# Optimization experiments

Measured on AMD Instinct MI355X. Metric: run time of the kernel, lower is better.

## Reference

```python
"""One inference step of a hybrid causal decoder trunk: DEPTH interleaved layers, two request groups, one set of weights.

Layer i (mixer = i mod 3, DeepNorm post-norm, alpha = (2*DEPTH)**0.25, macaron channel mixer):
  x <- LN(alpha*x + 0.5*SwiGLU_1(x))
  x <- LN(alpha*x + Mixer_{i mod 3}(x))
  x <- LN(alpha*x + 0.5*SwiGLU_2(x))
Mixer 0 (layers 0, 3): dilated sliding-window attention, 3 head groups with (window, dilation) =
  (128,1), (512,4), (2048,16); each query reads itself and the keys at distances d, 2d, ... <= window
  (129 keys per group); partial rotary (first quarter of head dims, theta 500000); the groups' outputs
  for head slot h are merged with weights proportional to their softmax denominators.
Mixer 1 (layer 1): gated DeltaNet (short causal conv on q/k/v, L2-normed q/k, per-head decay, delta rule, gated RMSNorm).
Mixer 2 (layer 2): Mamba-2 SSD (grouped B/C, causal conv on x/B/C, SiLU gate, grouped gated RMSNorm).

Inputs:
  x_prompt (BATCH, SEQ, D_MODEL), positions 0..SEQ-1 (fresh sequences, zero initial state)
  x_sample (DEC_BATCH, DEC_SEQ, D_MODEL), positions PAST_LEN..PAST_LEN+DEC_SEQ-1
  cache_a_kv_w{128,512,2048}: (N_A_LAYERS, DEC_BATCH, min(W, PAST_LEN), 2, A_HEADS, A_HEAD_DIM)
      rotated keys [.., 0] and values [.., 1] of the last min(W, PAST_LEN) positions, oldest first
  state_b_ssm  (N_B_LAYERS, DEC_BATCH, B_V_HEADS, B_HEAD_DIM, B_HEAD_DIM)   delta-rule matrix (key x value)
  state_b_conv (N_B_LAYERS, DEC_BATCH, B_CONV-1, B_CONV_DIM)                last pre-conv q/k/v rows
  state_c_ssm  (N_C_LAYERS, DEC_BATCH, C_HEADS, C_HEAD_DIM, C_D_STATE)      SSD state
  state_c_conv (N_C_LAYERS, DEC_BATCH, C_CONV-1, C_CONV_DIM)                last pre-conv x/B/C rows
Returns the tuple
  (y_prompt (BATCH, SEQ, D_MODEL), y_sample (DEC_BATCH, DEC_SEQ, D_MODEL),
   a128_p (N_A_LAYERS, BATCH, min(128,SEQ), 2, A_HEADS, A_HEAD_DIM), a128_s (N_A_LAYERS, DEC_BATCH, min(128,PAST_LEN), 2, A_HEADS, A_HEAD_DIM),
   a512_p, a512_s, a2048_p, a2048_s  (same layout with W = 512, 2048),
   b_ssm_p (N_B_LAYERS, BATCH, ...), b_ssm_s (N_B_LAYERS, DEC_BATCH, ...),
   b_conv_p, b_conv_s, c_ssm_p, c_ssm_s, c_conv_p, c_conv_s)  each in the layout of its state input.
"""
import math
import jax
import jax.numpy as jnp
from jax import lax

D_MODEL = 2048
BATCH = 2
SEQ = 4096
DEPTH = 4
DEC_BATCH = 8
DEC_SEQ = 4
PAST_LEN = 16384

N_MIXERS = 3
N_A_LAYERS = (DEPTH + 2) // 3
N_B_LAYERS = (DEPTH + 1) // 3
N_C_LAYERS = DEPTH // 3
DN_ALPHA = (2.0 * DEPTH) ** 0.25
DN_BETA = (8.0 * DEPTH) ** -0.25
LN_EPS = 1e-5
RMS_EPS = 1e-6
D_FF = 5632
CHUNK = 64

A_WINDOWS = (128, 512, 2048)
A_DILATIONS = (1, 4, 16)
A_GROUPS = 3
A_HEADS = 8
A_HEAD_DIM = 128
A_ROT_DIM = A_HEAD_DIM // 4
A_SPAN = 128
A_BLOCK = 128
ROPE_THETA = 500000.0
A_QKV = 3 * A_GROUPS * A_HEADS * A_HEAD_DIM

B_QK_HEADS = 16
B_V_HEADS = 32
B_HEAD_DIM = 128
B_CONV = 4
B_KEY_DIM = B_QK_HEADS * B_HEAD_DIM
B_VAL_DIM = B_V_HEADS * B_HEAD_DIM
B_CONV_DIM = 2 * B_KEY_DIM + B_VAL_DIM
B_IN = B_CONV_DIM + B_VAL_DIM + 2 * B_V_HEADS

C_D_INNER = 2 * D_MODEL
C_HEAD_DIM = 64
C_HEADS = C_D_INNER // C_HEAD_DIM
C_GROUPS = 8
C_D_STATE = 128
C_CONV = 4
C_CONV_DIM = C_D_INNER + 2 * C_GROUPS * C_D_STATE
C_IN = C_D_INNER + C_CONV_DIM + C_HEADS


F32 = jnp.float32


def layer_norm(x, g, b):
    xf = x.astype(F32)
    mu = jnp.mean(xf, -1, keepdims=True)
    xc = xf - mu
    var = jnp.mean(xc * xc, -1, keepdims=True)
    return (xc * lax.rsqrt(var + LN_EPS) * g.astype(F32) + b.astype(F32)).astype(x.dtype)


def post_norm(x, f, g, b):
    return layer_norm(DN_ALPHA * x + f, g, b)


def swiglu(x, w_gu, w_down):
    gate, up = jnp.split(x @ w_gu, 2, axis=-1)
    return (jax.nn.silu(gate) * up) @ w_down


def causal_conv(u, prev, w):
    K = w.shape[0]
    T = u.shape[1]
    full = jnp.concatenate([prev.astype(u.dtype), u], axis=1)
    out = full[:, 0:T] * w[0]
    for j in range(1, K):
        out = out + full[:, j:j + T] * w[j]
    return out, full[:, T:]


def _pad_time(t, tp):
    return jnp.pad(t, [(0, 0), (0, tp - t.shape[1])] + [(0, 0)] * (t.ndim - 2))


def _chunk(t, c):
    bn, tp = t.shape[:2]
    return jnp.moveaxis(t.reshape(bn, tp // c, c, *t.shape[2:]), 1, 0)


def rope_partial(x, pos):
    half = A_ROT_DIM // 2
    inv_freq = ROPE_THETA ** (-jnp.arange(half, dtype=F32) / half)
    ang = pos.astype(F32)[:, None] * inv_freq[None, :]
    cos = jnp.cos(ang)[:, None, :]
    sin = jnp.sin(ang)[:, None, :]
    xr = x[..., :A_ROT_DIM].astype(F32)
    x1, x2 = xr[..., :half], xr[..., half:]
    rot = jnp.concatenate([x1 * cos - x2 * sin, x2 * cos + x1 * sin], -1).astype(x.dtype)
    return jnp.concatenate([rot, x[..., A_ROT_DIM:]], -1)


def a_project(x, pos, w_qkv):
    bn, t, _ = x.shape
    qkv = (x @ w_qkv).reshape(bn, t, 3, A_GROUPS * A_HEADS, A_HEAD_DIM)
    q = rope_partial(qkv[:, :, 0], pos)
    k = rope_partial(qkv[:, :, 1], pos)
    v = qkv[:, :, 2]
    split = lambda z: z.reshape(bn, t, A_GROUPS, A_HEADS, A_HEAD_DIM)
    return split(q), split(k), split(v)


def _attend(s, mask):
    s = jnp.where(mask, s, -jnp.inf)
    m = jnp.max(s, -1, keepdims=True)
    p = jnp.exp(s - m)
    l = jnp.sum(p, -1, keepdims=True)
    return p / l, (m + jnp.log(l))[..., 0]


def dilated_group_prompt(q, k, v, dil):
    bn, t, h, dh = q.shape
    period = dil * A_BLOCK
    tp = -(-t // period) * period
    L = tp // dil
    nb = L // A_BLOCK

    def by_stride(z):
        z = _pad_time(z, tp).reshape(bn, L, dil, h, dh).transpose(0, 2, 1, 3, 4)
        return z.reshape(bn, dil, nb, A_BLOCK, h, dh)

    def with_prev(z):
        prev = jnp.pad(z, ((0, 0), (0, 0), (1, 0), (0, 0), (0, 0), (0, 0)))[:, :, :-1]
        return jnp.concatenate([prev, z], axis=3)

    qb = by_stride(q)
    kk = with_prev(by_stride(k))
    vv = with_prev(by_stride(v))
    s = jnp.einsum('brnqhd,brnkhd->brnhqk', qb, kk, preferred_element_type=F32) * (A_HEAD_DIM ** -0.5)
    qi = jnp.arange(A_BLOCK)[:, None]
    ki = jnp.arange(2 * A_BLOCK)[None, :]
    dist = A_BLOCK + qi - ki
    band = (dist >= 0) & (dist <= A_SPAN)
    has_prev = (jnp.arange(nb) > 0)[:, None, None] | (ki >= A_BLOCK)[None]
    mask = (band[None] & has_prev)[:, None]
    p, lse = _attend(s, mask)
    o = jnp.einsum('brnhqk,brnkhd->brnqhd', p, vv.astype(F32))
    o = o.reshape(bn, dil, L, h, dh).transpose(0, 2, 1, 3, 4).reshape(bn, tp, h, dh)[:, :t]
    lse = lse.transpose(0, 1, 2, 4, 3).reshape(bn, dil, L, h).transpose(0, 2, 1, 3).reshape(bn, tp, h)[:, :t]
    return o, lse


def dilated_group_sample(q, k_all, v_all, dil):
    t = q.shape[1]
    wb = k_all.shape[1] - t
    idx = wb + jnp.arange(t)[:, None] - dil * jnp.arange(A_SPAN + 1)[None, :]
    valid = idx >= 0
    idx = jnp.maximum(idx, 0)
    kg = k_all[:, idx]
    vg = v_all[:, idx]
    s = jnp.einsum('bthd,btkhd->bhtk', q, kg, preferred_element_type=F32) * (A_HEAD_DIM ** -0.5)
    p, lse = _attend(s, valid[None, None])
    o = jnp.einsum('bhtk,btkhd->bthd', p, vg.astype(F32))
    return o, lse.transpose(0, 2, 1)


def a_merge(outs, lses, w_o, dtype):
    o = jnp.stack(outs)
    wts = jax.nn.softmax(jnp.stack(lses), axis=0)
    o = jnp.einsum('gbthd,gbth->bthd', o, wts)
    bn, t = o.shape[:2]
    return o.reshape(bn, t, A_HEADS * A_HEAD_DIM).astype(dtype) @ w_o


def mixer_a_prompt(x, w_qkv, w_o):
    t = x.shape[1]
    q, k, v = a_project(x, jnp.arange(t), w_qkv)
    outs, lses, rows = [], [], []
    for g in range(A_GROUPS):
        o, lse = dilated_group_prompt(q[:, :, g], k[:, :, g], v[:, :, g], A_DILATIONS[g])
        outs.append(o)
        lses.append(lse)
        keep = min(A_WINDOWS[g], t)
        rows.append(jnp.stack([k[:, t - keep:, g], v[:, t - keep:, g]], axis=2))
    return a_merge(outs, lses, w_o, x.dtype), rows


def mixer_a_sample(x, bufs, w_qkv, w_o):
    t = x.shape[1]
    q, k, v = a_project(x, PAST_LEN + jnp.arange(t), w_qkv)
    outs, lses, rows = [], [], []
    for g in range(A_GROUPS):
        buf = bufs[g]
        wb = buf.shape[1]
        k_all = jnp.concatenate([buf[:, :, 0], k[:, :, g].astype(buf.dtype)], axis=1)
        v_all = jnp.concatenate([buf[:, :, 1], v[:, :, g].astype(buf.dtype)], axis=1)
        o, lse = dilated_group_sample(q[:, :, g], k_all, v_all, A_DILATIONS[g])
        outs.append(o)
        lses.append(lse)
        rows.append(jnp.stack([k_all, v_all], axis=2)[:, t:t + wb])
    return a_merge(outs, lses, w_o, x.dtype), rows


def l2norm(z):
    zf = z.astype(F32)
    return zf * lax.rsqrt(jnp.sum(zf * zf, -1, keepdims=True) + 1e-6)


def gated_delta_chunked(q, k, v, g, beta, s0):
    bn, t, h, dk = q.shape
    c = min(CHUNK, t)
    tp = -(-t // c) * c
    q = q * dk ** -0.5
    xs = [_chunk(_pad_time(z, tp), c) for z in (q, k, v, g, beta)]
    xs[3] = jnp.cumsum(xs[3], axis=2)
    ii = jnp.arange(c)[:, None]
    jj = jnp.arange(c)[None, :]
    incl = ii >= jj
    strict = ii > jj
    eye = jnp.eye(c, dtype=F32)

    def step(S, inp):
        q_c, k_c, v_c, g_c, b_c = inp
        gh = g_c.transpose(0, 2, 1)
        decay = jnp.exp(jnp.where(incl, gh[..., :, None] - gh[..., None, :], -jnp.inf))
        kb = k_c * b_c[..., None]
        lmat = jnp.where(strict, jnp.einsum('bihd,bjhd->bhij', kb, k_c) * decay, 0.0)
        rhs = jnp.concatenate([v_c * b_c[..., None], kb * jnp.exp(g_c)[..., None]], -1).transpose(0, 2, 1, 3)
        sol = lax.linalg.triangular_solve(lmat + eye, rhs, left_side=True, lower=True, unit_diagonal=True)
        dv = v_c.shape[-1]
        u, w = sol[..., :dv], sol[..., dv:]
        v_new = u - jnp.einsum('bhcd,bhde->bhce', w, S)
        qk = jnp.where(incl, jnp.einsum('bihd,bjhd->bhij', q_c, k_c) * decay, 0.0)
        o = (jnp.einsum('bihd,bhde->bihe', q_c * jnp.exp(g_c)[..., None], S)
             + jnp.einsum('bhij,bhje->bihe', qk, v_new))
        k_dec = k_c * jnp.exp(g_c[:, -1:] - g_c)[..., None]
        S = S * jnp.exp(gh[..., -1])[..., None, None] + jnp.einsum('bchd,bhce->bhde', k_dec, v_new)
        return S, o

    S, o = lax.scan(step, s0, tuple(xs))
    o = jnp.moveaxis(o, 0, 1).reshape(bn, tp, h, -1)[:, :t]
    return o, S


def mixer_b(x, s0, conv0, w_in, conv_w, a_log, dt_bias, norm_w, w_out):
    bn, t, _ = x.shape
    qkv, z, b_raw, a_raw = jnp.split(x @ w_in, [B_CONV_DIM, B_CONV_DIM + B_VAL_DIM,
                                                B_CONV_DIM + B_VAL_DIM + B_V_HEADS], axis=-1)
    qkv, conv_new = causal_conv(qkv, conv0, conv_w)
    qkv = jax.nn.silu(qkv)
    q, k, v = jnp.split(qkv, [B_KEY_DIM, 2 * B_KEY_DIM], axis=-1)
    rep = B_V_HEADS // B_QK_HEADS
    q = jnp.repeat(l2norm(q.reshape(bn, t, B_QK_HEADS, B_HEAD_DIM)), rep, axis=2)
    k = jnp.repeat(l2norm(k.reshape(bn, t, B_QK_HEADS, B_HEAD_DIM)), rep, axis=2)
    v = v.reshape(bn, t, B_V_HEADS, B_HEAD_DIM).astype(F32)
    beta = jax.nn.sigmoid(b_raw.astype(F32))
    g = -jnp.exp(a_log.astype(F32)) * jax.nn.softplus(a_raw.astype(F32) + dt_bias.astype(F32))
    o, s_new = gated_delta_chunked(q, k, v, g, beta, s0.astype(F32))
    o = o * lax.rsqrt(jnp.mean(o * o, -1, keepdims=True) + RMS_EPS) * norm_w.astype(F32)
    o = o * jax.nn.silu(z.reshape(bn, t, B_V_HEADS, B_HEAD_DIM).astype(F32))
    y = o.reshape(bn, t, B_VAL_DIM).astype(x.dtype) @ w_out
    return y, s_new, conv_new


def ssd_chunked(x, dt, a, bm, cm, h0):
    bn, t = x.shape[:2]
    c = min(CHUNK, t)
    tp = -(-t // c) * c
    la = dt * a
    xs = [_chunk(_pad_time(z, tp), c) for z in (x, dt, la, bm, cm)]
    xs[2] = jnp.cumsum(xs[2], axis=2)
    tri = (jnp.arange(c)[:, None] >= jnp.arange(c)[None, :])[None, :, :, None, None]

    def step(h, inp):
        x_c, dt_c, acs, b_c, c_c = inp
        decay = jnp.exp(jnp.where(tri, acs[:, :, None] - acs[:, None, :], -jnp.inf))
        cb = jnp.einsum('bign,bjgn->bijg', c_c, b_c)
        y = jnp.einsum('bijg,bijgh,bjghp->bighp', cb, decay, dt_c[..., None] * x_c)
        y = y + jnp.einsum('bign,bghpn->bighp', c_c, h) * jnp.exp(acs)[..., None]
        w_end = jnp.exp(acs[:, -1:] - acs) * dt_c
        h = (h * jnp.exp(acs[:, -1])[..., None, None]
             + jnp.einsum('bjgn,bjghp->bghpn', b_c, w_end[..., None] * x_c))
        return h, y

    h, y = lax.scan(step, h0, tuple(xs))
    y = jnp.moveaxis(y, 0, 1).reshape(bn, tp, *x.shape[2:])[:, :t]
    return y, h


def mixer_c(x, h0, conv0, w_in, conv_w, conv_b, dt_bias, a_log, d_skip, norm_w, w_out):
    bn, t, _ = x.shape
    hg = C_HEADS // C_GROUPS
    z, xbc, dt = jnp.split(x @ w_in, [C_D_INNER, C_D_INNER + C_CONV_DIM], axis=-1)
    xbc, conv_new = causal_conv(xbc, conv0, conv_w)
    xbc = jax.nn.silu(xbc + conv_b)
    xs, bm, cm = jnp.split(xbc, [C_D_INNER, C_D_INNER + C_GROUPS * C_D_STATE], axis=-1)
    xs = xs.reshape(bn, t, C_GROUPS, hg, C_HEAD_DIM).astype(F32)
    bm = bm.reshape(bn, t, C_GROUPS, C_D_STATE).astype(F32)
    cm = cm.reshape(bn, t, C_GROUPS, C_D_STATE).astype(F32)
    dt = jax.nn.softplus(dt.astype(F32) + dt_bias.astype(F32)).reshape(bn, t, C_GROUPS, hg)
    a = -jnp.exp(a_log.astype(F32)).reshape(C_GROUPS, hg)
    h0 = h0.astype(F32).reshape(bn, C_GROUPS, hg, C_HEAD_DIM, C_D_STATE)
    y, h_new = ssd_chunked(xs, dt, a, bm, cm, h0)
    y = y + d_skip.astype(F32).reshape(C_GROUPS, hg)[..., None] * xs
    y = y.reshape(bn, t, C_D_INNER) * jax.nn.silu(z.astype(F32))
    yg = y.reshape(bn, t, C_GROUPS, C_D_INNER // C_GROUPS)
    yg = yg * lax.rsqrt(jnp.mean(yg * yg, -1, keepdims=True) + RMS_EPS)
    y = yg.reshape(bn, t, C_D_INNER) * norm_w.astype(F32)
    out = y.astype(x.dtype) @ w_out
    return out, h_new.reshape(bn, C_HEADS, C_HEAD_DIM, C_D_STATE), conv_new


def setup_inputs(seed: int = 0) -> dict:
    key = jax.random.key(seed)
    ks = list(jax.random.split(key, 40))

    def nrm(shape, scale):
        return scale * jax.random.normal(ks.pop(), shape, F32)

    def dt_bias(shape):
        u = jax.random.uniform(ks.pop(), shape, F32)
        dt = jnp.exp(u * (math.log(0.1) - math.log(0.001)) + math.log(0.001))
        return dt + jnp.log(-jnp.expm1(-dt))

    def a_log(shape):
        return jnp.log(jax.random.uniform(ks.pop(), shape, F32, 1.0, 16.0))

    d = D_MODEL
    inp = {}
    inp['x_prompt'] = nrm((BATCH, SEQ, d), 1.0)
    inp['x_sample'] = nrm((DEC_BATCH, DEC_SEQ, d), 1.0)
    for w in A_WINDOWS:
        inp['cache_a_kv_w%d' % w] = nrm((N_A_LAYERS, DEC_BATCH, min(w, PAST_LEN), 2, A_HEADS, A_HEAD_DIM), 1.0)
    inp['state_b_ssm'] = nrm((N_B_LAYERS, DEC_BATCH, B_V_HEADS, B_HEAD_DIM, B_HEAD_DIM), 0.1)
    inp['state_b_conv'] = nrm((N_B_LAYERS, DEC_BATCH, B_CONV - 1, B_CONV_DIM), 1.0)
    inp['state_c_ssm'] = nrm((N_C_LAYERS, DEC_BATCH, C_HEADS, C_HEAD_DIM, C_D_STATE), 0.1)
    inp['state_c_conv'] = nrm((N_C_LAYERS, DEC_BATCH, C_CONV - 1, C_CONV_DIM), 1.0)
    inp['ln_g'] = 1.0 + nrm((DEPTH, 3, d), 0.02)
    inp['ln_b'] = nrm((DEPTH, 3, d), 0.02)
    inp['ffn1_w_gu'] = nrm((DEPTH, d, 2 * D_FF), d ** -0.5)
    inp['ffn1_w_down'] = nrm((DEPTH, D_FF, d), DN_BETA * D_FF ** -0.5)
    inp['ffn2_w_gu'] = nrm((DEPTH, d, 2 * D_FF), d ** -0.5)
    inp['ffn2_w_down'] = nrm((DEPTH, D_FF, d), DN_BETA * D_FF ** -0.5)
    inp['a_w_qkv'] = nrm((N_A_LAYERS, d, A_QKV), d ** -0.5)
    inp['a_w_o'] = nrm((N_A_LAYERS, A_HEADS * A_HEAD_DIM, d), DN_BETA * (A_HEADS * A_HEAD_DIM) ** -0.5)
    inp['b_w_in'] = nrm((N_B_LAYERS, d, B_IN), d ** -0.5)
    inp['b_conv_w'] = nrm((N_B_LAYERS, B_CONV, B_CONV_DIM), B_CONV ** -0.5)
    inp['b_a_log'] = a_log((N_B_LAYERS, B_V_HEADS))
    inp['b_dt_bias'] = dt_bias((N_B_LAYERS, B_V_HEADS))
    inp['b_norm_w'] = 1.0 + nrm((N_B_LAYERS, B_HEAD_DIM), 0.02)
    inp['b_w_out'] = nrm((N_B_LAYERS, B_VAL_DIM, d), DN_BETA * B_VAL_DIM ** -0.5)
    inp['c_w_in'] = nrm((N_C_LAYERS, d, C_IN), d ** -0.5)
    inp['c_conv_w'] = nrm((N_C_LAYERS, C_CONV, C_CONV_DIM), C_CONV ** -0.5)
    inp['c_conv_b'] = nrm((N_C_LAYERS, C_CONV_DIM), 0.02)
    inp['c_dt_bias'] = dt_bias((N_C_LAYERS, C_HEADS))
    inp['c_a_log'] = a_log((N_C_LAYERS, C_HEADS))
    inp['c_d'] = 1.0 + nrm((N_C_LAYERS, C_HEADS), 0.1)
    inp['c_norm_w'] = 1.0 + nrm((N_C_LAYERS, C_D_INNER), 0.02)
    inp['c_w_out'] = nrm((N_C_LAYERS, C_D_INNER, d), DN_BETA * C_D_INNER ** -0.5)
    return inp


def reference(x_prompt, x_sample, cache_a_kv_w128, cache_a_kv_w512, cache_a_kv_w2048,
              state_b_ssm, state_b_conv, state_c_ssm, state_c_conv,
              ln_g, ln_b, ffn1_w_gu, ffn1_w_down, ffn2_w_gu, ffn2_w_down,
              a_w_qkv, a_w_o,
              b_w_in, b_conv_w, b_a_log, b_dt_bias, b_norm_w, b_w_out,
              c_w_in, c_conv_w, c_conv_b, c_dt_bias, c_a_log, c_d, c_norm_w, c_w_out):
    a_bufs = (cache_a_kv_w128, cache_a_kv_w512, cache_a_kv_w2048)
    out_dtype = x_prompt.dtype
    xp, xs = x_prompt, x_sample
    bp = xp.shape[0]
    a_p = [[] for _ in range(A_GROUPS)]
    a_s = [[] for _ in range(A_GROUPS)]
    b_ssm_p, b_ssm_s, b_conv_p, b_conv_s = [], [], [], []
    c_ssm_p, c_ssm_s, c_conv_p, c_conv_s = [], [], [], []
    for i in range(DEPTH):
        kind, j = i % N_MIXERS, i // N_MIXERS
        xp = post_norm(xp, 0.5 * swiglu(xp, ffn1_w_gu[i], ffn1_w_down[i]), ln_g[i, 0], ln_b[i, 0])
        xs = post_norm(xs, 0.5 * swiglu(xs, ffn1_w_gu[i], ffn1_w_down[i]), ln_g[i, 0], ln_b[i, 0])
        if kind == 0:
            mp, rows_p = mixer_a_prompt(xp, a_w_qkv[j], a_w_o[j])
            ms, rows_s = mixer_a_sample(xs, [buf[j] for buf in a_bufs], a_w_qkv[j], a_w_o[j])
            for g in range(A_GROUPS):
                a_p[g].append(rows_p[g])
                a_s[g].append(rows_s[g])
        elif kind == 1:
            s0 = jnp.zeros((bp, B_V_HEADS, B_HEAD_DIM, B_HEAD_DIM), F32)
            cv0 = jnp.zeros((bp, B_CONV - 1, B_CONV_DIM), xp.dtype)
            mp, sp, cp = mixer_b(xp, s0, cv0, b_w_in[j], b_conv_w[j], b_a_log[j], b_dt_bias[j], b_norm_w[j], b_w_out[j])
            ms, ss, cs = mixer_b(xs, state_b_ssm[j], state_b_conv[j], b_w_in[j], b_conv_w[j], b_a_log[j],
                                 b_dt_bias[j], b_norm_w[j], b_w_out[j])
            b_ssm_p.append(sp)
            b_ssm_s.append(ss)
            b_conv_p.append(cp)
            b_conv_s.append(cs)
        else:
            h0 = jnp.zeros((bp, C_HEADS, C_HEAD_DIM, C_D_STATE), F32)
            cv0 = jnp.zeros((bp, C_CONV - 1, C_CONV_DIM), xp.dtype)
            mp, hp, cp = mixer_c(xp, h0, cv0, c_w_in[j], c_conv_w[j], c_conv_b[j], c_dt_bias[j], c_a_log[j],
                                 c_d[j], c_norm_w[j], c_w_out[j])
            ms, hs, cs = mixer_c(xs, state_c_ssm[j], state_c_conv[j], c_w_in[j], c_conv_w[j], c_conv_b[j],
                                 c_dt_bias[j], c_a_log[j], c_d[j], c_norm_w[j], c_w_out[j])
            c_ssm_p.append(hp)
            c_ssm_s.append(hs)
            c_conv_p.append(cp)
            c_conv_s.append(cs)
        xp = post_norm(xp, mp, ln_g[i, 1], ln_b[i, 1])
        xs = post_norm(xs, ms, ln_g[i, 1], ln_b[i, 1])
        xp = post_norm(xp, 0.5 * swiglu(xp, ffn2_w_gu[i], ffn2_w_down[i]), ln_g[i, 2], ln_b[i, 2])
        xs = post_norm(xs, 0.5 * swiglu(xs, ffn2_w_gu[i], ffn2_w_down[i]), ln_g[i, 2], ln_b[i, 2])

    st = lambda lst: jnp.stack(lst).astype(out_dtype)
    return (xp, xs,
            st(a_p[0]), st(a_s[0]), st(a_p[1]), st(a_s[1]), st(a_p[2]), st(a_s[2]),
            st(b_ssm_p), st(b_ssm_s), st(b_conv_p), st(b_conv_s),
            st(c_ssm_p), st(c_ssm_s), st(c_conv_p), st(c_conv_s))
```

## Files before the change

### kernel.hip

```cpp
#include <hip/hip_runtime.h>
#include <cstdio>
#include <cstdint>
#ifndef MK_MULTI
#define MK_MULTI 0
#endif
#define DUP_PH -1
namespace pg8 {
#define PG8_LAS __attribute__((address_space(3)))
typedef unsigned short bf16_t;
typedef short bf16x8 __attribute__((ext_vector_type(8)));
typedef float f32x4 __attribute__((ext_vector_type(4)));
typedef unsigned u32x4 __attribute__((ext_vector_type(4)));
constexpr int BM = 256, BK = 64, HALF = 128, HTB = HALF * BK * 2  , STAGE_BYTES = 8 * HTB, NXCD = 8, WGM = 8;

__host__ __device__ __forceinline__ int lds_byte(int r, int c) { const int st = (r >> 4) * 2 + (c >> 5), rr = r & 15, cc = c & 31, ob = rr * 64 + cc * 2; return st * 1024 + (ob ^ (((ob >> 9) & 1) << 5)); }
__host__ __device__ __forceinline__ void stage_rc(int b, int& R, int& C) { const int st = b / 1024, sb = b % 1024, swz = sb ^ (((sb >> 9) & 1) << 5); R = (st >> 1) * 16 + swz / 64; C = (st & 1) * 32 + (swz % 64) / 2; }
__host__ __device__ __forceinline__ int perm32(int rho) { const int n = rho >> 4, i = rho & 15; return 8 * (i >> 2) + 4 * n + (i & 3); }

struct Unit { int pm, pn; };
struct Gemm { const bf16_t* A; const bf16_t* Bt; int M, N, K; };

struct StaticOrder {
    int nM, nN, nwg, G, c;
    __host__ __device__ void init(int M, int N, int G_, int c_) { nM = M / BM; nN = N / BM; nwg = nM * nN; G = G_; c = c_; }
    __host__ __device__ bool next(int i, Unit& u) const {
        const long L = (long)i * G + c; if (L >= nwg) return false;
        int wgid = (int)L; { const int q = nwg / NXCD, r = nwg % NXCD, xcd = wgid % NXCD, off = wgid / NXCD; wgid = (xcd < r ? xcd * (q + 1) : r * (q + 1) + (xcd - r) * q) + off; }
        const int nig = WGM * nN, gid = wgid / nig, fm = gid * WGM, gsz = (nM - fm) < WGM ? (nM - fm) : WGM;
        u.pm = fm + ((wgid % nig) % gsz); u.pn = (wgid % nig) / gsz; return true;
    }
    __device__ __forceinline__ void a_ready(const Unit&) const {}
    __device__ __forceinline__ void done(const Unit&) const {}
};


template <class Epi, class Sched, bool ALIGN_EPI = false, bool SP2 = false>
__device__ __forceinline__ void gemm_phase(PG8_LAS unsigned char* lds, const Gemm g, const Sched& S, const Epi& E, const int tid) {
    const int wid = __builtin_amdgcn_readfirstlane(tid >> 6), lane = tid & 63, wr = wid >> 2, wc = wid & 3, fr = lane & 15, fq = lane >> 4;
    const int K = g.K, nt = K / BK;
    unsigned voffA[2], voffB[2];
#pragma unroll
    for (int i = 0; i < 2; ++i) { int R, C; stage_rc(tid * 16 + i * 8192, R, C); const int Rb = Epi::PERM ? ((R & ~31) + perm32(R & 31)) : R;
        voffA[i] = (unsigned)(R * K + C) * 2u; voffB[i] = (unsigned)(Rb * K + C) * 2u; }
    const size_t kstep = (size_t)(BK * 2);
    const size_t hstep = (size_t)HALF * K * 2;
    const size_t tstep = 2 * hstep;
    const unsigned ldsw = (unsigned)wid * 1024u;
    const int aoff = lds_byte(wr * 64 + fr, fq * 8), boff = lds_byte(wc * 32 + fr, fq * 8);
#define PG8_SA(b, h) (((b) * 2 + (h)) * HTB)
#define PG8_SB(b, h) ((4 + (b) * 2 + (h)) * HTB)
#define PG8_STAGE(bufoff, gbase, voff) do { _Pragma("unroll") for (int _i = 0; _i < 2; ++_i) \
        __builtin_amdgcn_global_load_lds((const unsigned*)((const char*)(gbase) + (voff)[_i]), (PG8_LAS unsigned*)(lds + (bufoff) + ldsw + _i * 8192), 16, 0, 0); } while (0)
#define PG8_LDA(dst, b, h) do { _Pragma("unroll") for (int m = 0; m < 4; ++m) _Pragma("unroll") for (int k = 0; k < 2; ++k) dst[m][k] = *(const PG8_LAS bf16x8*)(lds + PG8_SA(b, h) + aoff + m * 2048 + k * 1024); } while (0)
#define PG8_LDB(dst, b, h) do { _Pragma("unroll") for (int n = 0; n < 2; ++n) _Pragma("unroll") for (int k = 0; k < 2; ++k) dst[n][k] = *(const PG8_LAS bf16x8*)(lds + PG8_SB(b, h) + boff + n * 2048 + k * 1024); } while (0)
#define PG8_MMA(ai, bj, At, Bt) do { __builtin_amdgcn_s_setprio(1); _Pragma("unroll") for (int m = 0; m < 4; ++m) _Pragma("unroll") for (int n = 0; n < 2; ++n) _Pragma("unroll") for (int k = 0; k < 2; ++k) \
        acc[ai][bj][m][n] = __builtin_amdgcn_mfma_f32_16x16x32_bf16(Bt[n][k], At[m][k], acc[ai][bj][m][n], 0, 0, 0); __builtin_amdgcn_s_setprio(0); } while (0)
#define PG8_WAIT_V(n) asm volatile("s_waitcnt vmcnt(" #n ")" ::: "memory")
#define PG8_WAIT_L(n) asm volatile("s_waitcnt lgkmcnt(" #n ")" ::: "memory")
#define PG8_BAR __builtin_amdgcn_s_barrier()
#define PG8_SCHED __builtin_amdgcn_sched_barrier(0)
    Unit cur, nxt; int ui = 0;
    if (!S.next(0, cur)) return;
    f32x4 acc[2][2][4][2];
#pragma unroll
    for (int a = 0; a < 2; ++a)
#pragma unroll
        for (int b = 0; b < 2; ++b)
#pragma unroll
            for (int m = 0; m < 4; ++m)
#pragma unroll
                for (int n = 0; n < 2; ++n) acc[a][b][m][n] = (f32x4){0.f, 0.f, 0.f, 0.f};
    bf16x8 At[4][2], B0[2][2], B1[2][2];
    const char* cA = (const char*)g.A + (size_t)cur.pm * tstep; const char* cB = (const char*)g.Bt + (size_t)cur.pn * tstep;
    S.a_ready(cur);
    if constexpr (SP2) {
        PG8_STAGE(PG8_SB(0, 0), cB, voffB); PG8_STAGE(PG8_SB(0, 1), cB + hstep, voffB); PG8_STAGE(PG8_SA(0, 0), cA, voffA); PG8_STAGE(PG8_SA(0, 1), cA + hstep, voffA);
        if (wr == 1) PG8_BAR;
        PG8_WAIT_V(2); PG8_BAR;
        PG8_STAGE(PG8_SB(1, 0), cB + kstep, voffB); PG8_STAGE(PG8_SA(1, 0), cA + kstep, voffA); PG8_STAGE(PG8_SB(1, 1), cB + hstep + kstep, voffB);
        PG8_WAIT_V(6); PG8_BAR;
    } else {
        PG8_STAGE(PG8_SB(0, 0), cB, voffB); PG8_STAGE(PG8_SA(0, 0), cA, voffA); PG8_STAGE(PG8_SB(0, 1), cB + hstep, voffB); PG8_STAGE(PG8_SA(0, 1), cA + hstep, voffA);
        if (wr == 1) PG8_BAR;
        PG8_WAIT_V(4); PG8_BAR;
        PG8_STAGE(PG8_SB(1, 0), cB + kstep, voffB); PG8_STAGE(PG8_SA(1, 0), cA + kstep, voffA); PG8_STAGE(PG8_SB(1, 1), cB + hstep + kstep, voffB);
        PG8_WAIT_V(6); PG8_BAR;
    }
    for (;;) {
        const bool has_next = S.next(ui + 1, nxt);
        const char* nA = has_next ? (const char*)g.A + (size_t)nxt.pm * tstep : cA; const char* nB = has_next ? (const char*)g.Bt + (size_t)nxt.pn * tstep : cB;
        for (int t = 0; t < nt; t += 2) {
            const bool last = (t == nt - 2);
            const char* a1 = cA + (size_t)(t + 1) * kstep;
            const char* a2 = last ? nA : cA + (size_t)(t + 2) * kstep; const char* b2 = last ? nB : cB + (size_t)(t + 2) * kstep;
            const char* a3 = a2 + kstep; const char* b3 = b2 + kstep;
            if (last && has_next) S.a_ready(nxt);
            if constexpr (SP2) {
            PG8_LDB(B0, 0, 0); PG8_LDB(B1, 0, 1); PG8_SCHED; PG8_LDA(At, 0, 0); PG8_STAGE(PG8_SA(1, 1), a1 + hstep, voffA);
            PG8_WAIT_V(8); PG8_WAIT_L(0); PG8_BAR; PG8_MMA(0, 0, At, B0); PG8_MMA(0, 1, At, B1); PG8_BAR; PG8_SCHED;
            PG8_LDA(At, 0, 1); PG8_STAGE(PG8_SB(0, 0), b2, voffB); PG8_STAGE(PG8_SB(0, 1), b2 + hstep, voffB); PG8_STAGE(PG8_SA(0, 0), a2, voffA);
            PG8_WAIT_V(8); PG8_WAIT_L(0); PG8_BAR; PG8_MMA(1, 0, At, B0); PG8_MMA(1, 1, At, B1); PG8_BAR; PG8_SCHED;
            PG8_LDB(B0, 1, 0); PG8_LDB(B1, 1, 1); PG8_SCHED; PG8_LDA(At, 1, 0); PG8_STAGE(PG8_SA(0, 1), a2 + hstep, voffA);
            PG8_WAIT_V(8); PG8_WAIT_L(0); PG8_BAR; PG8_MMA(0, 0, At, B0); PG8_MMA(0, 1, At, B1); PG8_BAR; PG8_SCHED;
            PG8_LDA(At, 1, 1); PG8_STAGE(PG8_SB(1, 0), b3, voffB); PG8_STAGE(PG8_SB(1, 1), b3 + hstep, voffB); PG8_STAGE(PG8_SA(1, 0), a3, voffA);
            PG8_WAIT_V(8); PG8_WAIT_L(0); PG8_BAR; PG8_MMA(1, 0, At, B0); PG8_MMA(1, 1, At, B1); PG8_BAR; PG8_SCHED;
            } else {
            PG8_LDB(B0, 0, 0); PG8_SCHED; PG8_LDA(At, 0, 0); PG8_STAGE(PG8_SA(1, 1), a1 + hstep, voffA);
            PG8_WAIT_L(8); PG8_BAR; PG8_WAIT_L(0); PG8_MMA(0, 0, At, B0); PG8_BAR; PG8_SCHED;
            PG8_LDB(B1, 0, 1); PG8_STAGE(PG8_SB(0, 0), b2, voffB);
            PG8_BAR; PG8_WAIT_L(0); PG8_MMA(0, 1, At, B1); PG8_BAR;
            PG8_LDA(At, 0, 1); PG8_STAGE(PG8_SA(0, 0), a2, voffA);
            PG8_BAR; PG8_WAIT_L(0); PG8_MMA(1, 0, At, B0); PG8_BAR; PG8_SCHED;
            PG8_STAGE(PG8_SB(0, 1), b2 + hstep, voffB);
            PG8_WAIT_V(6); PG8_BAR; PG8_MMA(1, 1, At, B1); PG8_BAR;
            PG8_LDB(B0, 1, 0); PG8_SCHED; PG8_LDA(At, 1, 0); PG8_STAGE(PG8_SA(0, 1), a2 + hstep, voffA);
            PG8_WAIT_L(8); PG8_BAR; PG8_WAIT_L(0); PG8_MMA(0, 0, At, B0); PG8_BAR; PG8_SCHED;
            PG8_LDB(B1, 1, 1); PG8_STAGE(PG8_SB(1, 0), b3, voffB);
            PG8_BAR; PG8_WAIT_L(0); PG8_MMA(0, 1, At, B1); PG8_BAR;
            PG8_LDA(At, 1, 1); PG8_STAGE(PG8_SA(1, 0), a3, voffA);
            PG8_BAR; PG8_WAIT_L(0); PG8_MMA(1, 0, At, B0); PG8_BAR; PG8_SCHED;
            PG8_STAGE(PG8_SB(1, 1), b3 + hstep, voffB);
            PG8_WAIT_V(6); PG8_BAR; PG8_MMA(1, 1, At, B1); PG8_BAR;
            }
        }
        if constexpr (ALIGN_EPI) { if (wr == 0) PG8_BAR; }
        if constexpr (!Epi::AFTER_DRAIN) { E(acc, cur, wr, wc, fr, fq); S.done(cur); }
        if (!has_next) break;
#pragma unroll
        for (int a = 0; a < 2; ++a)
#pragma unroll
            for (int b = 0; b < 2; ++b)
#pragma unroll
                for (int m = 0; m < 4; ++m)
#pragma unroll
                    for (int n = 0; n < 2; ++n) acc[a][b][m][n] = (f32x4){0.f, 0.f, 0.f, 0.f};
        cur = nxt; cA = nA; cB = nB; ++ui;
        if constexpr (ALIGN_EPI) { if (wr == 1) PG8_BAR; }
    }
    PG8_WAIT_V(0);
    if constexpr (!ALIGN_EPI) { if (wr == 0) PG8_BAR; }
    PG8_BAR;
    if constexpr (Epi::AFTER_DRAIN) { E.fused(acc, cur, wr, wc, fr, fq, lds, wid, lane); S.done(cur); }
#undef PG8_SA
#undef PG8_SB
#undef PG8_STAGE
#undef PG8_LDA
#undef PG8_LDB
#undef PG8_MMA
#undef PG8_WAIT_V
#undef PG8_WAIT_L
#undef PG8_BAR
#undef PG8_SCHED
}
}
#define GAS __attribute__((address_space(1)))
#define LAS __attribute__((address_space(3)))
typedef unsigned short bf16;
typedef unsigned char uchar;
typedef float f32x4 __attribute__((ext_vector_type(4)));
typedef float f32x2 __attribute__((ext_vector_type(2)));
typedef float f32x16 __attribute__((ext_vector_type(16)));
typedef short bf16x8 __attribute__((ext_vector_type(8)));
typedef short s16x4 __attribute__((ext_vector_type(4)));
typedef unsigned u32x4 __attribute__((ext_vector_type(4)));
typedef unsigned u32x2 __attribute__((ext_vector_type(2)));
typedef __bf16 hbf16x2 __attribute__((ext_vector_type(2)));
#define DI __device__ __forceinline__

DI unsigned pk2(float a, float b) { f32x2 v = {a, b}; hbf16x2 r = __builtin_convertvector(v, hbf16x2); return __builtin_bit_cast(unsigned, r); }
DI float bf2f(unsigned short b) { return __uint_as_float(((unsigned)b) << 16); }
DI float bflo(unsigned u) { return __uint_as_float(u << 16); }
DI float bfhi(unsigned u) { return __uint_as_float(u & 0xffff0000u); }
DI u32x2 pk4(f32x4 v) { u32x2 r; r.x = pk2(v[0], v[1]); r.y = pk2(v[2], v[3]); return r; }
DI float wave_sum(float v) {
#pragma unroll
    for (int o = 1; o < 64; o <<= 1) v += __shfl_xor(v, o);
    return v;
}
DI float wave_max(float v) {
#pragma unroll
    for (int o = 1; o < 64; o <<= 1) v = fmaxf(v, __shfl_xor(v, o));
    return v;
}
DI float silu_f(float x) { return x / (1.f + __expf(-x)); }
DI float sigmoid_f(float x) { return 1.f / (1.f + __expf(-x)); }
DI float softplus_f(float x) { return x > 20.f ? x : log1pf(__expf(x)); }
DI int crow(int r, int h) { return (r & 3) + 8 * (r >> 2) + 4 * h; }
template <class T> DI T ldg(const void* base, unsigned off) { return *(const T*)((const char*)base + off); }
template <class T> DI void stg(void* base, unsigned off, T v) { *(T*)((char*)base + off) = v; }

constexpr int DM = 2048, TP = 4096, NBP = 2, MP = NBP * TP, MS = 32, MALL = MP + MS, DFF = 5632, NGU = 2 * DFF;
constexpr int AQKV = 9216, BIN = 12352, BINM = 12288, CIN = 10304, CINM = 10240;
constexpr float DN_ALPHA = 1.6817928305074290f;
constexpr float LN_EPS = 1e-5f, RMS_EPS = 1e-6f;
constexpr int PASTLEN = 16384;

constexpr size_t O_YP = 0, O_YS = O_YP + (size_t)MP * DM, O_A128P = O_YS + (size_t)MS * DM,
    O_A128S = O_A128P + 1048576, O_A512P = O_A128S + 4194304, O_A512S = O_A512P + 4194304, O_A2048P = O_A512S + 16777216,
    O_A2048S = O_A2048P + 16777216, O_BSSMP = O_A2048S + 67108864, O_BSSMS = O_BSSMP + 1048576, O_BCONVP = O_BSSMS + 4194304,
    O_BCONVS = O_BCONVP + 49152, O_CSSMP = O_BCONVS + 196608, O_CSSMS = O_CSSMP + 1048576, O_CCONVP = O_CSSMS + 4194304,
    O_CCONVS = O_CCONVP + 36864, O_END = O_CCONVS + 147456;

constexpr size_t MiB = 1u << 20;
constexpr size_t WS_CTL = 0, CTL_ZERO_BYTES = 1 * MiB;
constexpr size_t WS_ROPE = 1 * MiB;
constexpr size_t WS_ZS = 2 * MiB, ZS_ONE = (size_t)MS * DM * 4;
constexpr size_t WS_W = 8 * MiB;
constexpr size_t GU_BYTES = (size_t)NGU * DM * 2, DN_BYTES = (size_t)DM * DFF * 2, FFN_BYTES = GU_BYTES + DN_BYTES;
constexpr size_t WS_WA = WS_W + 8 * FFN_BYTES, AQ_BYTES = (size_t)AQKV * DM * 2, AO_BYTES = (size_t)DM * 1024 * 2, A_BYTES = AQ_BYTES + AO_BYTES;
constexpr size_t WS_WB = WS_WA + 2 * A_BYTES, BI_BYTES = (size_t)BIN * DM * 2, BO_BYTES = (size_t)DM * 4096 * 2;
constexpr size_t WS_WC = WS_WB + BI_BYTES + BO_BYTES, CI_BYTES = (size_t)CIN * DM * 2, CO_BYTES = BO_BYTES;
constexpr size_t WS_XB = WS_WC + CI_BYTES + CO_BYTES;
constexpr size_t WS_ZP = WS_XB + (size_t)MALL * DM * 2;
constexpr size_t WS_H = WS_ZP + (size_t)MP * DM * 4;
constexpr size_t WS_MIX = WS_H + (size_t)MALL * DFF * 2;
constexpr size_t MA_QKV = WS_MIX, MA_QKVS = MA_QKV + (size_t)MP * AQKV * 2, MA_OG = MA_QKVS + (size_t)MS * AQKV * 4,
    MA_LSE = MA_OG + (size_t)3 * MP * 1024 * 2, MA_O = MA_LSE + (size_t)3 * MP * 8 * 4, MA_END = MA_O + (size_t)MALL * 1024 * 2;
constexpr size_t MB_PB = WS_MIX, MB_EB = MB_PB + (size_t)MP * BINM * 2, MB_PBS = MB_EB + (size_t)MP * 64 * 4, MB_WG = MB_PBS + (size_t)MS * BIN * 4,
    MB_UG = MB_WG + (size_t)MP * 32 * 128 * 2, MB_QG = MB_UG + (size_t)MP * 32 * 128 * 2, MB_KG = MB_QG + (size_t)MP * 16 * 128 * 2,
    MB_QKG = MB_KG + (size_t)MP * 16 * 128 * 2, MB_GCG = MB_QKG + (size_t)2 * 32 * 64 * 64 * 64 * 2, MB_YB = MB_GCG + (size_t)MP * 32 * 4,
    MB_END = MB_YB + (size_t)MALL * 4096 * 2;
constexpr size_t MC_PC = WS_MIX, MC_EC = MC_PC + (size_t)MP * CINM * 2, MC_PCS = MC_EC + (size_t)MP * 64 * 4, MC_SS = MC_PCS + (size_t)MS * CIN * 4,
    MC_YC = MC_SS + (size_t)MP * 64 * 4, MC_ACS = MC_YC + (size_t)MALL * 4096 * 2, MC_XBC = MC_ACS + (size_t)MP * 64 * 4, MC_END = MC_XBC + (size_t)MP * 6144 * 2;
constexpr size_t WS_END = (MB_END > MA_END ? (MB_END > MC_END ? MB_END : MC_END) : (MA_END > MC_END ? MA_END : MC_END));
static_assert(MA_QKVS % 256 == 0 && MA_OG % 256 == 0 && MA_O % 256 == 0 && MB_EB % 256 == 0 && MB_WG % 256 == 0 && MB_YB % 256 == 0 && MC_YC % 256 == 0 && WS_MIX % 256 == 0, "alignment");

constexpr int CW_BAR = 4096;
constexpr int SCR_BYTES = 143360, MISC_OFF = SCR_BYTES, LDS_BYTES = 147456;
constexpr int NWAVES = 8;

struct WDesc { const float* src; bf16* dst; int K, N, mode, item0; };
constexpr int NWD = 24;
struct Args { const float* in[31]; float* out; unsigned char* ws; WDesc wd[NWD]; int slot[6][2]; int nitems; int pad; };

struct Frame {
    LAS uchar* lds;
    int tid, lane, wave, G, gw, NGW, bid;
};
#define XB_TMO      128
#define XB_XCNT(j)  (256  + 64 * (j))
#define XB_XSUB(j)  (1280 + 64 * (j))
#define XB_XGEN(j)  (2304 + 64 * (j))
#define XB_TOP      3328
#define XB_TOPGEN   3392
#define XCD_BAR_WORDS 3456
#define XB_SPIN_CAP (1u << 18)

__device__ __forceinline__ unsigned xb_ld(unsigned* p)              { return __hip_atomic_load(p, __ATOMIC_RELAXED, __HIP_MEMORY_SCOPE_AGENT); }
__device__ __forceinline__ unsigned xb_add(unsigned* p, unsigned v) { return __hip_atomic_fetch_add(p, v, __ATOMIC_RELAXED, __HIP_MEMORY_SCOPE_AGENT); }
__device__ __forceinline__ unsigned xb_xcc_id() { return (unsigned)__builtin_amdgcn_s_getreg((3 << 11) | 20) & 0xFu; }
#define XB_SPIN(cond, bar) do { unsigned _sp = 0; while (cond) { __builtin_amdgcn_s_sleep(1); \
    if ((++_sp & 255u) == 0u) { if (xb_ld(&(bar)[XB_TMO])) break; if (_sp > XB_SPIN_CAP) { atomicAdd(&(bar)[XB_TMO], 1u); break; } } } } while (0)

struct XcdBarrier {
    unsigned* bar; unsigned x;
    volatile LAS unsigned* st;
};

__device__ __forceinline__ XcdBarrier xcd_barrier_post(unsigned* bar, volatile LAS unsigned* st) {
    XcdBarrier b; b.bar = bar; b.x = xb_xcc_id(); b.st = st;
    if (threadIdx.x == 0) (void)xb_add(&bar[XB_XCNT(b.x)], 1u);
    return b;
}
__device__ __forceinline__ void xcd_barrier_complete(unsigned* bar, unsigned x, unsigned& nloc, unsigned& nx) {
    const unsigned G = gridDim.x * gridDim.y * gridDim.z;
    unsigned sum, cnt, mine, sp = 0u;
    for (;;) {
        sum = 0u; cnt = 0u; mine = 0u;
#pragma unroll
        for (unsigned j = 0; j < 16; ++j) { const unsigned c = xb_ld(&bar[XB_XCNT(j)]); sum += c; cnt += (c > 0u) ? 1u : 0u; mine = (j == x) ? c : mine; }
        if (sum == G) break;
        __builtin_amdgcn_s_sleep(1);
        if ((++sp & 255u) == 0u) { if (xb_ld(&bar[XB_TMO])) break; if (sp > XB_SPIN_CAP) { atomicAdd(&bar[XB_TMO], 1u); break; } }
    }
    nloc = mine > 0u ? mine : 1u; nx = cnt > 0u ? cnt : 1u;
}

__device__ __forceinline__ void xcd_barrier(const XcdBarrier& b) {
    asm volatile("s_waitcnt vmcnt(0)" ::: "memory");
    __syncthreads();
    if (threadIdx.x == 0) {
        unsigned* bar = b.bar;
        __builtin_amdgcn_s_waitcnt(0);
        unsigned nloc = b.st[0], nx = b.st[1];
        if (nloc == 0u) { xcd_barrier_complete(bar, b.x, nloc, nx); b.st[0] = nloc; b.st[1] = nx; }
        const unsigned old = xb_add(&bar[XB_XSUB(b.x)], 1u);
        const unsigned gen = old / nloc;
        if (old + 1u == (gen + 1u) * nloc) {
            __builtin_amdgcn_fence(__ATOMIC_RELEASE, "agent");
            asm volatile("s_waitcnt vmcnt(0)" ::: "memory");
            const unsigned og = xb_add(&bar[XB_TOP], 1u);
            const unsigned tg = og / nx;
            if (og + 1u == (tg + 1u) * nx) xb_add(&bar[XB_TOPGEN], 1u);
            else XB_SPIN(xb_ld(&bar[XB_TOPGEN]) == tg, bar);
            __builtin_amdgcn_fence(__ATOMIC_ACQUIRE, "agent");
            xb_add(&bar[XB_XGEN(b.x)], 1u);
            asm volatile("s_waitcnt vmcnt(0)" ::: "memory");
        } else {
            XB_SPIN(xb_ld(&bar[XB_XGEN(b.x)]) == gen, bar);
            __builtin_amdgcn_fence(__ATOMIC_ACQUIRE, "agent");
            asm volatile("s_waitcnt vmcnt(0)" ::: "memory");
        }
    }
    __syncthreads();
}
struct FSwiglu {
    bf16* H;
    DI void operator()(int row, int col, f32x4 lo, f32x4 hi) const {
        f32x4 r;
#pragma unroll
        for (int e = 0; e < 4; ++e) r[e] = silu_f(lo[e]) * hi[e];
        *(u32x2*)(H + (size_t)row * DFF + ((col >> 5) << 4) + (col & 15)) = pk4(r);
    }
};
struct FResid {
    const float* X; float* Z; long zrow_off; float s; int atomic, add_x;
    DI void operator()(int row, int col, f32x4 lo, f32x4 hi) const {
        const float* xp = X + (size_t)row * DM + col;
        float* zp = Z + ((long)row - zrow_off) * DM + col;
        f32x4 a = lo * s, b = hi * s;
        if (add_x) { a += *(const f32x4*)xp * DN_ALPHA; b += *(const f32x4*)(xp + 16) * DN_ALPHA; }
        if (atomic) {
#pragma unroll
            for (int e = 0; e < 4; ++e) { atomicAdd(zp + e, a[e]); atomicAdd(zp + 16 + e, b[e]); }
        } else { *(f32x4*)zp = a; *(f32x4*)(zp + 16) = b; }
    }
};
struct FBf16 {
    bf16* P; int ld;
    DI void operator()(int row, int col, f32x4 lo, f32x4 hi) const {
        bf16* p = P + (size_t)row * ld + col;
        *(u32x2*)p = pk4(lo); *(u32x2*)(p + 16) = pk4(hi);
    }
};
struct FF32 {
    float* P; int ld, row_off, col_off;
    DI void operator()(int row, int col, f32x4 lo, f32x4 hi) const {
        float* p = P + (size_t)(row - row_off) * ld + (col - col_off);
        *(f32x4*)p = lo; *(f32x4*)(p + 16) = hi;
    }
};
struct FQkv {
    bf16* QKV; float* QKVS; const float* rope; float* out; int j;
    DI void operator()(int row, int col, f32x4 lo, f32x4 hi) const {
        const int s = col / 3072, rem = col - s * 3072, g = rem >> 10, hh = (rem >> 7) & 7, d = rem & 127;
        const bool smp = row >= MP;
        const int pidx = smp ? TP + ((row - MP) & 3) : (row & (TP - 1));
        if (s < 2 && d < 16) {
            const f32x4 c = *(const f32x4*)(rope + (size_t)pidx * 32 + d), sn = *(const f32x4*)(rope + (size_t)pidx * 32 + 16 + d);
            const f32x4 x1 = lo, x2 = hi;
            lo = x1 * c - x2 * sn; hi = x2 * c + x1 * sn;
        }
        const int keep = 128 << (2 * g);
        if (!smp) {
            bf16* p = QKV + (size_t)row * AQKV + col;
            *(u32x2*)p = pk4(lo); *(u32x2*)(p + 16) = pk4(hi);
            if (s >= 1) {
                const int t = row & (TP - 1), b = row >> 12;
                if (t >= TP - keep) {
                    float* dst = out + (g == 0 ? O_A128P : g == 1 ? O_A512P : O_A2048P) + ((((size_t)(j * NBP + b) * keep + (t - (TP - keep))) * 2 + (s - 1)) * 8 + hh) * 128 + d;
                    *(f32x4*)dst = lo; *(f32x4*)(dst + 16) = hi;
                }
            }
        } else {
            const int r = row - MP, b = r >> 2, t = r & 3;
            float* p = QKVS + (size_t)r * AQKV + col;
            *(f32x4*)p = lo; *(f32x4*)(p + 16) = hi;
            if (s >= 1) {
                float* dst = out + (g == 0 ? O_A128S : g == 1 ? O_A512S : O_A2048S) + ((((size_t)(j * 8 + b) * keep + (keep - 4 + t)) * 2 + (s - 1)) * 8 + hh) * 128 + d;
                *(f32x4*)dst = lo; *(f32x4*)(dst + 16) = hi;
            }
        }
    }
};
template <class F> struct EpiWrap {
    static constexpr bool PERM = false, AFTER_DRAIN = false;
    F f;
    DI void operator()(const pg8::f32x4 (&acc)[2][2][4][2], const pg8::Unit& u, int wr, int wc, int fr, int fq) const {
#pragma unroll
        for (int ai = 0; ai < 2; ++ai)
#pragma unroll
            for (int m = 0; m < 4; ++m) {
                const int row = u.pm * 256 + ai * 128 + wr * 64 + m * 16 + fr;
#pragma unroll
                for (int bj = 0; bj < 2; ++bj) f(row, u.pn * 256 + bj * 128 + wc * 32 + 4 * fq, acc[ai][bj][m][0], acc[ai][bj][m][1]);
            }
    }
};

template <int NF, class F>
DI void skinny_unit(const Frame& Fr, const bf16* A, int lda, int row0, const bf16* Wt, int K, int f0, int kbeg, int klen, const F& f) {
    const int lane = Fr.lane, w = Fr.wave, r = lane & 31, h = lane >> 5;
    const int kw = klen >> 3, k0 = kbeg + w * kw;
    f32x16 acc[NF];
#pragma unroll
    for (int nf = 0; nf < NF; ++nf)
#pragma unroll
        for (int i = 0; i < 16; ++i) acc[nf][i] = 0.f;
    const bf16* ap = A + (size_t)(row0 + r) * lda + k0 + 8 * h;
    const bf16* wp = Wt + (size_t)(f0 + r) * K + k0 + 8 * h;
#pragma unroll 4
    for (int k = 0; k < kw; k += 16) {
        const bf16x8 b = *(const bf16x8*)(ap + k);
#pragma unroll
        for (int nf = 0; nf < NF; ++nf) {
            const bf16x8 a = *(const bf16x8*)(wp + (size_t)nf * 32 * K + k);
            acc[nf] = __builtin_amdgcn_mfma_f32_32x32x16_bf16(a, b, acc[nf], 0, 0, 0);
        }
    }
    LAS float* red = (LAS float*)Fr.lds;
#pragma unroll
    for (int nf = 0; nf < NF; ++nf)
#pragma unroll
        for (int i = 0; i < 16; ++i) red[((w * NF + nf) * 16 + i) * 64 + lane] = acc[nf][i];
    __syncthreads();
    if (w < 2 * NF) {
        const int nf = w >> 1, g = w & 1;
        f32x4 lo = {0.f, 0.f, 0.f, 0.f}, hi = {0.f, 0.f, 0.f, 0.f};
#pragma unroll
        for (int ww = 0; ww < 8; ++ww)
#pragma unroll
            for (int e = 0; e < 4; ++e) {
                lo[e] += red[((ww * NF + nf) * 16 + 4 * g + e) * 64 + lane];
                hi[e] += red[((ww * NF + nf) * 16 + 4 * g + 8 + e) * 64 + lane];
            }
        f(row0 + r, f0 + 32 * nf + 8 * g + 4 * h, lo, hi);
    }
    __syncthreads();
}
#define MFMA32(a, b, c) __builtin_amdgcn_mfma_f32_32x32x16_bf16((a), (b), (c), 0, 0, 0)
DI s16x4 lds_tr(LAS const uchar* p) { return __builtin_amdgcn_ds_read_tr16_b64_v4i16((LAS s16x4*)p); }
DI bf16x8 frag_xk(LAS const uchar* base, int ld, int x0, int k0, int lane) {
    return *(LAS const bf16x8*)(base + (x0 + (lane & 31)) * ld + (k0 + 8 * (lane >> 5)) * 2);
}
DI bf16x8 frag_kx(LAS const uchar* base, int ld, int x0, int k0, int lane) {
    const int h = lane >> 5, blk = (lane >> 4) & 1, q = (lane & 15) >> 2, p = lane & 3;
    LAS const uchar* a = base + (k0 + 8 * h + q) * ld + (x0 + 16 * blk + 4 * p) * 2;
    const s16x4 lo = lds_tr(a), hi = lds_tr(a + 4 * ld);
    return __builtin_shufflevector(lo, hi, 0, 1, 2, 3, 4, 5, 6, 7);
}
DI bf16x8 frag_kx_perm(LAS const uchar* base, int ld, int x0, int k0, int lane) {
    const int h = lane >> 5, blk = (lane >> 4) & 1, q = (lane & 15) >> 2, p = lane & 3;
    LAS const uchar* a = base + (k0 + 4 * h + q) * ld + (x0 + 16 * blk + 4 * p) * 2;
    const s16x4 lo = lds_tr(a), hi = lds_tr(a + 8 * ld);
    return __builtin_shufflevector(lo, hi, 0, 1, 2, 3, 4, 5, 6, 7);
}
DI bf16x8 pack_step(const f32x16& x, int s) {
    u32x4 p;
    p.x = pk2(x[8 * s + 0], x[8 * s + 1]); p.y = pk2(x[8 * s + 2], x[8 * s + 3]); p.z = pk2(x[8 * s + 4], x[8 * s + 5]); p.w = pk2(x[8 * s + 6], x[8 * s + 7]);
    return __builtin_bit_cast(bf16x8, p);
}
DI f32x16 zero16() { f32x16 z;
#pragma unroll
    for (int i = 0; i < 16; ++i) z[i] = 0.f; return z; }
template <bool A_KX, bool B_KX>
DI f32x16 mm_tile(f32x16 acc, LAS const uchar* A, int lda, int am0, LAS const uchar* B, int ldb, int bn0, int ksteps, int lane) {
#pragma unroll 4
    for (int s = 0; s < ksteps; ++s) {
        const bf16x8 a = A_KX ? frag_kx(A, lda, am0, 16 * s, lane) : frag_xk(A, lda, am0, 16 * s, lane);
        const bf16x8 b = B_KX ? frag_kx(B, ldb, bn0, 16 * s, lane) : frag_xk(B, ldb, bn0, 16 * s, lane);
        acc = MFMA32(a, b, acc);
    }
    return acc;
}

DI void tr_item(const WDesc& d, int item, LAS float* scr, int lane) {
    const int nnt = d.N >> 6, kt = item / nnt, nt = item - kt * nnt, k0 = kt << 6, n0 = nt << 6;
    const float* src = d.src + (size_t)k0 * d.N + n0 + 4 * (lane & 15);
#pragma unroll 8
    for (int i = 0; i < 16; ++i) {
        const int kk = 4 * i + (lane >> 4);
        const f32x4 v = *(const f32x4*)(src + (size_t)kk * d.N);
        LAS float* s = scr + kk * 65 + 4 * (lane & 15);
        s[0] = v[0]; s[1] = v[1]; s[2] = v[2]; s[3] = v[3];
    }
    asm volatile("s_waitcnt lgkmcnt(0)" ::: "memory");
    const int c = lane & 7;
#pragma unroll
    for (int j = 0; j < 8; ++j) {
        const int n = (lane >> 3) + 8 * j;
        LAS const float* s = scr + (8 * c) * 65 + n;
        u32x4 o; o.x = pk2(s[0], s[65]); o.y = pk2(s[2 * 65], s[3 * 65]); o.z = pk2(s[4 * 65], s[5 * 65]); o.w = pk2(s[6 * 65], s[7 * 65]);
        const int ns = n0 + n;
        int drow = ns;
        if (d.mode == 1) { const int jj = ns < DFF ? ns : ns - DFF; drow = ((jj >> 4) << 5) + (ns < DFF ? 0 : 16) + (jj & 15); }
        *(u32x4*)(d.dst + (size_t)drow * d.K + k0 + 8 * c) = o;
    }
    asm volatile("s_waitcnt lgkmcnt(0)" ::: "memory");
}
DI void convert_items(const Frame& F, const Args& a, int i0, int i1, int gw, int ngw) {
    LAS float* scr = (LAS float*)(F.lds + F.wave * 16640);
    for (int it = i0 + gw; it < i1; it += ngw) {
        int m = 0;
#pragma unroll 1
        for (int q = 1; q < NWD; ++q) if (it >= a.wd[q].item0) m = q;
        tr_item(a.wd[m], it - a.wd[m].item0, scr, F.lane);
    }
}
constexpr int CC_PER0 = 124 * 512, CC_PER1 = 508 * 512, CC_PER2 = 2044 * 512, CC_T0 = 16 * CC_PER0, CC_T1 = CC_T0 + 16 * CC_PER1, CC_TOT = CC_T1 + 16 * CC_PER2;
DI void cache_copy(const Args& a, int f0, int f1, int gt, int nt) {
    for (int i = f0 + gt; i < f1; i += nt) {
        const int g = i < CC_T0 ? 0 : i < CC_T1 ? 1 : 2;
        const int li = i - (g == 0 ? 0 : g == 1 ? CC_T0 : CC_T1), per = g == 0 ? CC_PER0 : g == 1 ? CC_PER1 : CC_PER2, wb = 128 << (2 * g);
        const int blk = li / per, o = li - blk * per;
        const float* src = g == 0 ? a.in[2] : g == 1 ? a.in[3] : a.in[4];
        float* dst = a.out + (g == 0 ? O_A128S : g == 1 ? O_A512S : O_A2048S);
        const size_t base = (size_t)blk * wb * 2048;
        *(f32x4*)(dst + base + (size_t)o * 4) = *(const f32x4*)(src + base + 8192 + (size_t)o * 4);
    }
}
DI void bg_slot(const Frame& F, const Args& a, int k, int first) {
    if (F.bid < first || F.G <= first) return;
    convert_items(F, a, a.slot[k][0], a.slot[k][1], (F.bid - first) * NWAVES + F.wave, (F.G - first) * NWAVES);
}
DI void prologue(const Frame& F, const Args& a) {
    uchar* ws = a.ws;
    convert_items(F, a, a.slot[0][0], a.slot[0][1], F.gw, F.NGW);
    const int gt = F.gw * 64 + F.lane, NT = F.NGW * 64;
    {
        float* rope = (float*)(ws + WS_ROPE);
        for (int i = gt; i < 4100 * 16; i += NT) {
            const int pidx = i >> 4, f = i & 15;
            const int pos = pidx < TP ? pidx : PASTLEN + (pidx - TP);
            const float inv = (float)exp2(-(double)f * (18.931568569324174 / 16.0));
            const float ang = (float)pos * inv;
            const double rev = (double)ang * 0.15915494309189535;
            const float fr = (float)(rev - floor(rev));
            rope[(size_t)pidx * 32 + f] = __builtin_amdgcn_cosf(fr);
            rope[(size_t)pidx * 32 + 16 + f] = __builtin_amdgcn_sinf(fr);
        }
    }
    { f32x4* z = (f32x4*)(ws + WS_ZS); const f32x4 zz = {0.f, 0.f, 0.f, 0.f}; for (int i = gt; i < (int)(12 * ZS_ONE / 16); i += NT) z[i] = zz; }
    {
        float* X = a.out; bf16* XB = (bf16*)(ws + WS_XB);
        for (int i = gt; i < MALL * DM / 4; i += NT) {
            const size_t e = (size_t)i * 4;
            const f32x4 v = e < (size_t)MP * DM ? *(const f32x4*)(a.in[0] + e) : *(const f32x4*)(a.in[1] + (e - (size_t)MP * DM));
            *(f32x4*)(X + e) = v; *(u32x2*)(XB + e) = pk4(v);
        }
    }
}

DI void ln_phase(const Frame& F, const float* Zp, const float* Zs, const float* g, const float* b, float* X, bf16* XB) {
    f32x4 gv[8], bv[8];
#pragma unroll
    for (int j = 0; j < 8; ++j) { gv[j] = *(const f32x4*)(g + 4 * F.lane + 256 * j); bv[j] = *(const f32x4*)(b + 4 * F.lane + 256 * j); }
    for (int row = F.gw; row < MALL; row += F.NGW) {
        const float* z = row < MP ? Zp + (size_t)row * DM : Zs + (size_t)(row - MP) * DM;
        f32x4 v[8]; float s = 0.f;
#pragma unroll
        for (int j = 0; j < 8; ++j) { v[j] = *(const f32x4*)(z + 4 * F.lane + 256 * j); s += (v[j][0] + v[j][1]) + (v[j][2] + v[j][3]); }
        const float mean = wave_sum(s) * (1.f / DM); float s2 = 0.f;
#pragma unroll
        for (int j = 0; j < 8; ++j) { v[j] = v[j] - mean; s2 += (v[j][0] * v[j][0] + v[j][1] * v[j][1]) + (v[j][2] * v[j][2] + v[j][3] * v[j][3]); }
        const float rstd = 1.f / sqrtf(wave_sum(s2) * (1.f / DM) + LN_EPS);
        float* xo = X + (size_t)row * DM + 4 * F.lane; bf16* xb = XB + (size_t)row * DM + 4 * F.lane;
#pragma unroll
        for (int j = 0; j < 8; ++j) { const f32x4 y = v[j] * rstd * gv[j] + bv[j]; *(f32x4*)(xo + 256 * j) = y; *(u32x2*)(xb + 256 * j) = pk4(y); }
    }
}
DI void attn_prompt_unit(const Frame& F, int u, const bf16* QKV, bf16* OG, float* LSE, bf16* O) {
    const int b = u >> 6, hd = (u >> 3) & 7, ck = u & 7;
    const int lane = F.lane, w = F.wave, qi = lane & 31, h = lane >> 5;
    constexpr int LDV = 272;
    LAS uchar* Vl = F.lds + w * (32 * LDV);
    const float SC = 0.08838834764831845f * 1.4426950408889634f;
    for (int it = 0; it < 6; ++it) {
        const int tl = w + 8 * it, g = tl >> 4, idx = tl & 15;
        const int dil = 1 << (2 * g);
        int r, Lb;
        if (g == 0) { r = 0; Lb = ck * 512 + 32 * idx; } else if (g == 1) { r = idx & 3; Lb = ck * 128 + 32 * (idx >> 2); } else { r = idx; Lb = ck * 32; }
        const int rowb = b * TP;
        const int colQ = g * 1024 + hd * 128, colK = 3072 + colQ, colV = 6144 + colQ;
        bf16x8 qf[8];
        {
            const unsigned qo = (unsigned)(((rowb + r + dil * (Lb + qi)) * AQKV + colQ + 8 * h) * 2);
#pragma unroll
            for (int s = 0; s < 8; ++s) qf[s] = ldg<bf16x8>(QKV, qo + 32 * s);
        }
        f32x16 st[5];
#pragma unroll
        for (int kb = 0; kb < 5; ++kb) {
            int Lk = Lb - 128 + 32 * kb + qi; if (Lk < 0) Lk = 0;
            const unsigned ko = (unsigned)(((rowb + r + dil * Lk) * AQKV + colK + 8 * h) * 2);
            f32x16 acc = zero16();
#pragma unroll
            for (int s = 0; s < 8; ++s) { const bf16x8 kf = ldg<bf16x8>(QKV, ko + 32 * s); acc = MFMA32(kf, qf[s], acc); }
            st[kb] = acc;
        }
        float m = -INFINITY;
        {
            int lo = qi; if (128 - Lb > lo) lo = 128 - Lb;
            const int a0 = 4 * h - lo, b0 = 128 + qi - 4 * h;
#pragma unroll
            for (int kb = 0; kb < 5; ++kb)
#pragma unroll
                for (int i = 0; i < 16; ++i) {
                    const int cst = 32 * kb + (i & 3) + 8 * (i >> 2);
                    const unsigned msk = (unsigned)(((a0 + cst) | (b0 - cst)) >> 31);
                    const unsigned xb = __float_as_uint(st[kb][i] * SC);
                    const float sv = __uint_as_float((xb & ~msk) | (0xff800000u & msk));
                    st[kb][i] = sv; m = fmaxf(m, sv);
                }
        }
        m = fmaxf(m, __shfl_xor(m, 32));
        float l = 0.f;
#pragma unroll
        for (int kb = 0; kb < 5; ++kb)
#pragma unroll
            for (int i = 0; i < 16; ++i) { const float p = exp2f(st[kb][i] - m); st[kb][i] = p; l += p; }
        l += __shfl_xor(l, 32);
        f32x16 ot[4];
#pragma unroll
        for (int c = 0; c < 4; ++c) ot[c] = zero16();
#pragma unroll
        for (int kb = 0; kb < 5; ++kb) {
#pragma unroll
            for (int i = 0; i < 8; ++i) {
                const int cid = lane + 64 * i, key = cid >> 4, ch = cid & 15;
                int Lk = Lb - 128 + 32 * kb + key; if (Lk < 0) Lk = 0;
                const u32x4 v = ldg<u32x4>(QKV, (unsigned)(((rowb + r + dil * Lk) * AQKV + colV + 8 * ch) * 2));
                *(LAS u32x4*)(Vl + key * LDV + ch * 16) = v;
            }
#pragma unroll
            for (int s = 0; s < 2; ++s) {
                const bf16x8 pb = pack_step(st[kb], s);
#pragma unroll
                for (int c = 0; c < 4; ++c) { const bf16x8 af = frag_kx_perm(Vl, LDV, 32 * c, 16 * s, lane); ot[c] = MFMA32(af, pb, ot[c]); }
            }
        }
        const float rl = 1.f / l;
        const int orow = rowb + r + dil * (Lb + qi);
        const unsigned oo = (unsigned)((((g * MP + orow) * 1024) + hd * 128 + 4 * h) * 2);
#pragma unroll
        for (int c = 0; c < 4; ++c)
#pragma unroll
            for (int gq = 0; gq < 4; ++gq) {
                f32x4 v = {ot[c][4 * gq] * rl, ot[c][4 * gq + 1] * rl, ot[c][4 * gq + 2] * rl, ot[c][4 * gq + 3] * rl};
                stg<u32x2>(OG, oo + (32 * c + 8 * gq) * 2, pk4(v));
            }
        if (h == 0) stg<float>(LSE, (unsigned)(((g * MP + orow) * 8 + hd) * 4), (m + log2f(l)) * 0.6931471805599453f);
    }
    asm volatile("s_waitcnt vmcnt(0)" ::: "memory");
    __syncthreads();
    __builtin_amdgcn_fence(__ATOMIC_ACQUIRE, "agent");
    const int l16 = F.tid & 15;
#pragma unroll 2
    for (int it = 0; it < 16; ++it) {
        const int tok = ck * 512 + (F.tid >> 4) + 32 * it;
        const int row = b * TP + tok;
        const float l0 = ldg<float>(LSE, (unsigned)((row * 8 + hd) * 4)), l1 = ldg<float>(LSE, (unsigned)(((MP + row) * 8 + hd) * 4)), l2 = ldg<float>(LSE, (unsigned)(((2 * MP + row) * 8 + hd) * 4));
        const float mx = fmaxf(l0, fmaxf(l1, l2));
        float w0 = __expf(l0 - mx), w1 = __expf(l1 - mx), w2 = __expf(l2 - mx);
        const float ws = 1.f / (w0 + w1 + w2); w0 *= ws; w1 *= ws; w2 *= ws;
        const unsigned off = (unsigned)((row * 1024 + hd * 128 + 8 * l16) * 2);
        const u32x4 a0 = ldg<u32x4>(OG, off), a1 = ldg<u32x4>(OG, off + MP * 1024 * 2), a2 = ldg<u32x4>(OG, off + 2 * MP * 1024 * 2);
        u32x4 o;
#pragma unroll
        for (int e = 0; e < 4; ++e)
            o[e] = pk2(w0 * bflo(a0[e]) + w1 * bflo(a1[e]) + w2 * bflo(a2[e]), w0 * bfhi(a0[e]) + w1 * bfhi(a1[e]) + w2 * bfhi(a2[e]));
        stg<u32x4>(O, off, o);
    }
    __syncthreads();
}

DI void attn_sample_unit(const Frame& F, int su, const float* QKVS, const float* cache0, const float* cache1, const float* cache2, int j, bf16* O) {
    const int b = su >> 5, hd = (su >> 2) & 7, t = su & 3;
    const int lane = F.lane, w = F.wave, l32 = lane & 31, hw = lane >> 5;
    LAS float* sc = (LAS float*)F.lds;
    LAS float* part = (LAS float*)(F.lds + 4096);
    if (w < 6) {
        const int g = w >> 1, half = w & 1, dil = 1 << (2 * g), wb = 128 << (2 * g);
        const int j0 = half * 65, cnt = half ? 64 : 65;
        const float* cg = (g == 0 ? cache0 : g == 1 ? cache1 : cache2) + ((size_t)(j * 8 + b) * wb) * 2048 + hd * 128 + 4 * l32;
        const float* qn = QKVS + (size_t)(b * 4) * AQKV + g * 1024 + hd * 128 + 4 * l32;
        const f32x4 q4 = *(const f32x4*)(qn + (size_t)t * AQKV);
#pragma unroll 4
        for (int it = 0; it < 33; ++it) {
            const int jl = 2 * it + hw;
            float s = 0.f;
            if (jl < cnt) {
                const int idx = wb + t - dil * (j0 + jl);
                const float* kp = idx >= wb ? qn + (size_t)(idx - wb) * AQKV + 3072 : cg + (size_t)idx * 2048;
                const f32x4 k4 = *(const f32x4*)kp;
                s = q4[0] * k4[0] + q4[1] * k4[1] + q4[2] * k4[2] + q4[3] * k4[3];
            }
#pragma unroll
            for (int o = 1; o < 32; o <<= 1) s += __shfl_xor(s, o);
            if (l32 == 0 && jl < cnt) sc[w * 80 + jl] = s * 0.08838834764831845f;
        }
        asm volatile("s_waitcnt lgkmcnt(0)" ::: "memory");
        float m = lane < cnt ? sc[w * 80 + lane] : -INFINITY;
        if (lane == 0 && cnt == 65) m = fmaxf(m, sc[w * 80 + 64]);
        m = wave_max(m);
        float lsum = 0.f; f32x4 acc = {0.f, 0.f, 0.f, 0.f};
#pragma unroll 4
        for (int it = 0; it < 33; ++it) {
            const int jl = 2 * it + hw;
            if (jl < cnt) {
                const int idx = wb + t - dil * (j0 + jl);
                const float* vp = idx >= wb ? qn + (size_t)(idx - wb) * AQKV + 6144 : cg + (size_t)idx * 2048 + 1024;
                const f32x4 v4 = *(const f32x4*)vp;
                const float p = __expf(sc[w * 80 + jl] - m);
                lsum += p; acc += v4 * p;
            }
        }
        lsum += __shfl_xor(lsum, 32);
#pragma unroll
        for (int e = 0; e < 4; ++e) acc[e] += __shfl_xor(acc[e], 32);
        if (lane == 0) { part[w * 136] = m; part[w * 136 + 1] = lsum; }
        if (lane < 32) *(LAS f32x4*)(part + w * 136 + 8 + 4 * l32) = acc;
    }
    __syncthreads();
    if (w == 0 && lane < 32) {
        float M = -INFINITY;
#pragma unroll
        for (int ww = 0; ww < 6; ++ww) M = fmaxf(M, part[ww * 136]);
        float L = 0.f; f32x4 o = {0.f, 0.f, 0.f, 0.f};
#pragma unroll
        for (int ww = 0; ww < 6; ++ww) { const float e = __expf(part[ww * 136] - M); L += part[ww * 136 + 1] * e; o += *(LAS const f32x4*)(part + ww * 136 + 8 + 4 * l32) * e; }
        o = o * (1.f / L);
        *(u32x2*)(O + (size_t)(MP + b * 4 + t) * 1024 + hd * 128 + 4 * l32) = pk4(o);
    }
    __syncthreads();
}
struct BPtrs {
    const bf16* PB; const float* EB; const float* PBS; bf16 *WG, *UG, *QG, *KG, *QKG; float* GCG; bf16* YB;
    const float *conv_w, *a_log, *dt_bias, *norm_w, *ssm0, *conv0;
    float *ssm_p, *ssm_s, *conv_p, *conv_s;
};
DI void bprep_unit(const Frame& F, int pu, const BPtrs& P) {
    const int b = pu >> 10, n = (pu >> 4) & 63, hq = pu & 15;
    int lane = F.lane, tid = F.tid; asm volatile("" : "+v"(lane), "+v"(tid));
    const int w = F.wave, t0 = n * 64;
    constexpr int LD = 272, LDT = 144;
    LAS uchar* Kl = F.lds; LAS uchar* V0l = F.lds + 17408; LAS uchar* V1l = F.lds + 34816; LAS uchar* Ql = F.lds + 52224;
    LAS float* Gkk = (LAS float*)(F.lds + 69632); LAS float* Gqk = (LAS float*)(F.lds + 86016);
    LAS float* LT = (LAS float*)(F.lds + 102400);
    LAS uchar* Tb = F.lds + 52224;
    LAS float* betaL = (LAS float*)(F.lds + 135168); LAS float* gcL = betaL + 128; LAS float* egL = gcL + 128;
    for (int it = 0; it < 8; ++it) {
        const int task = w + 8 * it, mt = task >> 4, rg = task & 15;
        const int i = 4 * rg + (lane >> 4), ch = lane & 15, t = t0 + i;
        const int cb = mt == 0 ? hq * 128 : mt == 1 ? 2048 + hq * 128 : 4096 + (2 * hq + (mt - 2)) * 128;
        const int col = cb + 8 * ch;
        float y[8];
#pragma unroll
        for (int e = 0; e < 8; ++e) y[e] = 0.f;
#pragma unroll
        for (int jj = 0; jj < 4; ++jj) {
            const int tt = t - 3 + jj;
            u32x4 x = {0u, 0u, 0u, 0u};
            if (tt >= 0) x = ldg<u32x4>(P.PB, (unsigned)(((b * TP + tt) * BINM + col) * 2));
            const f32x4 w0 = ldg<f32x4>(P.conv_w, (unsigned)((jj * 8192 + col) * 4)), w1 = ldg<f32x4>(P.conv_w, (unsigned)((jj * 8192 + col + 4) * 4));
            y[0] += bflo(x[0]) * w0[0]; y[1] += bfhi(x[0]) * w0[1]; y[2] += bflo(x[1]) * w0[2]; y[3] += bfhi(x[1]) * w0[3];
            y[4] += bflo(x[2]) * w1[0]; y[5] += bfhi(x[2]) * w1[1]; y[6] += bflo(x[3]) * w1[2]; y[7] += bfhi(x[3]) * w1[3];
        }
        float ss = 0.f;
#pragma unroll
        for (int e = 0; e < 8; ++e) { y[e] = silu_f(y[e]); ss += y[e] * y[e]; }
        if (mt < 2) {
#pragma unroll
            for (int o = 1; o < 16; o <<= 1) ss += __shfl_xor(ss, o);
            const float rn = rsqrtf(ss + 1e-6f) * (mt == 0 ? 0.08838834764831845f : 1.f);
#pragma unroll
            for (int e = 0; e < 8; ++e) y[e] *= rn;
        }
        u32x4 o; o.x = pk2(y[0], y[1]); o.y = pk2(y[2], y[3]); o.z = pk2(y[4], y[5]); o.w = pk2(y[6], y[7]);
        LAS uchar* dst = mt == 0 ? Ql : mt == 1 ? Kl : mt == 2 ? V0l : V1l;
        *(LAS u32x4*)(dst + i * LD + ch * 16) = o;
        if (mt == 0) stg<u32x4>(P.QG, (unsigned)((((b * 16 + hq) * TP + t) * 128 + 8 * ch) * 2), o);
        if (mt == 1) stg<u32x4>(P.KG, (unsigned)((((b * 16 + hq) * TP + t) * 128 + 8 * ch) * 2), o);
    }
    __syncthreads();
    {
        const int which = w >> 2, ti = (w >> 1) & 1, tj = w & 1;
        f32x16 acc = mm_tile<false, false>(zero16(), which ? Ql : Kl, LD, 32 * ti, Kl, LD, 32 * tj, 8, lane);
        LAS float* G = which ? Gqk : Gkk;
#pragma unroll
        for (int i = 0; i < 16; ++i) G[(32 * ti + crow(i, lane >> 5)) * 64 + 32 * tj + (lane & 31)] = acc[i];
    }
    if (w < 2) {
        const int hv = 2 * hq + w, t = t0 + lane;
        const float braw = ldg<float>(P.EB, (unsigned)(((b * TP + t) * 64 + hv) * 4)), araw = ldg<float>(P.EB, (unsigned)(((b * TP + t) * 64 + 32 + hv) * 4));
        const float beta = sigmoid_f(braw);
        float gc = -__expf(P.a_log[hv]) * softplus_f(araw + P.dt_bias[hv]);
#pragma unroll
        for (int o = 1; o < 64; o <<= 1) { const float v = __shfl_up(gc, o); if (lane >= o) gc += v; }
        betaL[w * 64 + lane] = beta; gcL[w * 64 + lane] = gc; egL[w * 64 + lane] = __expf(gc);
        stg<float>(P.GCG, (unsigned)(((b * 32 + hv) * TP + t) * 4), gc);
    }
    __syncthreads();
#pragma unroll 1
    for (int hvl = 0; hvl < 2; ++hvl) {
        const int hv = 2 * hq + hvl;
        for (int idx = tid; idx < 4096; idx += 512) {
            const int r = idx >> 6, c = idx & 63;
            const float gj = gcL[hvl * 64 + c], gr = gcL[hvl * 64 + r];
            LT[(hvl * 64 + r) * 64 + c] = (c > r) ? betaL[hvl * 64 + c] * Gkk[c * 64 + r] * __expf(gj - gr) : 0.f;
            const float qv = (r >= c) ? Gqk[r * 64 + c] * __expf(gr - gj) : 0.f;
            stg<bf16>(P.QKG, (unsigned)((((((b * 32 + hv) * 64 + n) * 64 + r) * 64) + c) * 2), (bf16)(pk2(qv, 0.f) & 0xffffu));
        }
    }
    __syncthreads();
    asm volatile("" : "+v"(lane), "+v"(tid));
    if (w < 2) {
        float t[64];
#pragma unroll
        for (int c = 0; c < 64; ++c) t[c] = 0.f;
        unsigned lt_a = (unsigned)(size_t)(LT + w * 4096), be_a = (unsigned)(size_t)(betaL + w * 64), eg_a = (unsigned)(size_t)(egL + w * 64);
        asm volatile("" : "+v"(lt_a), "+v"(be_a), "+v"(eg_a));
        LAS const float* lt = (LAS const float*)(size_t)lt_a; LAS const float* bel = (LAS const float*)(size_t)be_a; LAS const float* egl = (LAS const float*)(size_t)eg_a;
#pragma unroll
        for (int c = 63; c >= 0; --c) {
            asm volatile("" ::: "memory");
            float acc = (lane == c) ? 1.f : 0.f;
#pragma unroll
            for (int jb = (c + 1) >> 2; jb < 16; ++jb) {
                const f32x4 l4 = *(LAS const f32x4*)(lt + c * 64 + 4 * jb);
                acc -= t[4 * jb] * l4[0]; acc -= t[4 * jb + 1] * l4[1]; acc -= t[4 * jb + 2] * l4[2]; acc -= t[4 * jb + 3] * l4[3];
            }
            asm volatile("" : "+v"(acc) :: "memory");
            t[c] = acc;
        }
        LAS uchar* tb0 = Tb + (w * 2 + 0) * (64 * LDT) + lane * LDT; LAS uchar* tb1 = Tb + (w * 2 + 1) * (64 * LDT) + lane * LDT;
#pragma unroll
        for (int q = 0; q < 8; ++q) {
            float a[8], c2[8];
            const f32x4 b0 = *(LAS const f32x4*)(bel + 8 * q), b1 = *(LAS const f32x4*)(bel + 8 * q + 4), e0 = *(LAS const f32x4*)(egl + 8 * q), e1 = *(LAS const f32x4*)(egl + 8 * q + 4);
#pragma unroll
            for (int e = 0; e < 4; ++e) { a[e] = t[8 * q + e] * b0[e]; c2[e] = a[e] * e0[e]; a[4 + e] = t[8 * q + 4 + e] * b1[e]; c2[4 + e] = a[4 + e] * e1[e]; }
            u32x4 o0, o1; o0.x = pk2(a[0], a[1]); o0.y = pk2(a[2], a[3]); o0.z = pk2(a[4], a[5]); o0.w = pk2(a[6], a[7]);
            o1.x = pk2(c2[0], c2[1]); o1.y = pk2(c2[2], c2[3]); o1.z = pk2(c2[4], c2[5]); o1.w = pk2(c2[6], c2[7]);
            *(LAS u32x4*)(tb0 + 16 * q) = o0; *(LAS u32x4*)(tb1 + 16 * q) = o1;
        }
    }
    __syncthreads();
    asm volatile("" : "+v"(lane), "+v"(tid));
    {
        const int hvl = w >> 2, hv = 2 * hq + hvl;
#pragma unroll 1
        for (int tt = 0; tt < 4; ++tt) {
            const int id = (w & 3) * 4 + tt, which = id >> 3, ti = (id >> 2) & 1, c = id & 3;
            f32x16 acc = mm_tile<false, true>(zero16(), Tb + (hvl * 2 + which) * (64 * LDT), LDT, 32 * ti, which ? Kl : (hvl ? V1l : V0l), LD, 32 * c, 4, lane);
            bf16* dstb = which ? P.WG : P.UG;
            const unsigned dof = (unsigned)(((((b * 32 + hv) * TP + t0 + 32 * ti + 4 * (lane >> 5)) * 128) + 32 * c + (lane & 31)) * 2);
#pragma unroll
            for (int i = 0; i < 16; ++i) stg<bf16>(dstb, dof + ((i & 3) + 8 * (i >> 2)) * 256, (bf16)(pk2(acc[i], 0.f) & 0xffffu));
        }
    }
    __syncthreads();
}
DI void bchain_unit(const Frame& F, int cu, const BPtrs& P) {
    const int b = cu >> 5, hv = cu & 31, hq = hv >> 1;
    const int lane = F.lane, w = F.wave, tid_ = F.tid, tid = tid_, h = lane >> 5, l32 = lane & 31;
    constexpr int LD = 272, LDQ = 144, LDO = 528;
    LAS uchar* Wl = F.lds; LAS uchar* Ql = F.lds + 17408; LAS uchar* Kl = F.lds + 34816; LAS uchar* QKl = F.lds + 52224;
    LAS uchar* Sb = F.lds + 61440; LAS uchar* VNl = F.lds + 96256; LAS uchar* VNd = F.lds + 113664;
    LAS float* gcL = (LAS float*)(F.lds + 131072); LAS float* egL = gcL + 64;
    LAS uchar* Ol = F.lds;
    const bf16* wg = P.WG + ((size_t)b * 32 + hv) * TP * 128; const bf16* ug = P.UG + ((size_t)b * 32 + hv) * TP * 128;
    const bf16* qg = P.QG + ((size_t)b * 16 + hq) * TP * 128; const bf16* kg = P.KG + ((size_t)b * 16 + hq) * TP * 128;
    const bf16* qkg = P.QKG + ((size_t)b * 32 + hv) * 64 * 4096; const float* gcg = P.GCG + ((size_t)b * 32 + hv) * TP;
    const int kb = w & 3, c0 = 2 * (w >> 2);
    f32x16 S0 = zero16(), S1 = zero16();
    for (int i = tid; i < 128 * LD / 4; i += 512) ((LAS unsigned*)Sb)[i] = 0u;
    const int ti = w >> 2, tc = w & 3;
    u32x4 pw[2], pq[2], pk[2], pqk; float pg = 0.f;
    {
#pragma unroll
        for (int k = 0; k < 2; ++k) { const unsigned go = (unsigned)((tid + 512 * k) * 16); pw[k] = ldg<u32x4>(wg, go); pq[k] = ldg<u32x4>(qg, go); pk[k] = ldg<u32x4>(kg, go); }
        pqk = ldg<u32x4>(qkg, (unsigned)(tid * 16));
        if (tid < 64) pg = ldg<float>(gcg, (unsigned)(tid * 4));
    }
#pragma unroll 1
    for (int n = 0; n < 64; ++n) {
        const int t0 = n * 64;
        int tid = tid_; asm volatile("" : "+v"(tid));
        const int lane = tid & 63, h = lane >> 5, l32 = lane & 31;
#pragma unroll
        for (int k = 0; k < 2; ++k) {
            const int cid = tid + 512 * k, r = cid >> 4, ch = cid & 15;
            *(LAS u32x4*)(Wl + r * LD + ch * 16) = pw[k]; *(LAS u32x4*)(Ql + r * LD + ch * 16) = pq[k]; *(LAS u32x4*)(Kl + r * LD + ch * 16) = pk[k];
        }
        { const int r = tid >> 3, ch = tid & 7; *(LAS u32x4*)(QKl + r * LDQ + ch * 16) = pqk; }
        if (tid < 64) { gcL[tid] = pg; egL[tid] = __expf(pg); }
        __syncthreads();
        if (n < 63) {
            const unsigned nx = (unsigned)((t0 + 64) * 256);
#pragma unroll
            for (int k = 0; k < 2; ++k) { const unsigned go = nx + (unsigned)((tid + 512 * k) * 16); pw[k] = ldg<u32x4>(wg, go); pq[k] = ldg<u32x4>(qg, go); pk[k] = ldg<u32x4>(kg, go); }
            pqk = ldg<u32x4>(qkg, (unsigned)((n + 1) * 8192 + tid * 16));
            if (tid < 64) pg = ldg<float>(gcg, (unsigned)((t0 + 64 + tid) * 4));
        }
        const float glast = gcL[63];
        float uu[16];
        {
            const char* upb = (const char*)(ug + (size_t)(t0 + 32 * ti) * 128 + 32 * tc);
            const unsigned uo = (unsigned)((4 * h * 128 + l32) * 2);
#pragma unroll
            for (int i = 0; i < 16; ++i) uu[i] = bf2f(*(const bf16*)(upb + uo + (unsigned)(((i & 3) + 8 * (i >> 2)) * 256)));
        }
        f32x16 vn = mm_tile<false, true>(zero16(), Wl, LD, 32 * ti, Sb, LD, 32 * tc, 8, lane);
        {
#pragma unroll
            for (int i = 0; i < 16; ++i) {
                const int r = crow(i, h);
                const float v = uu[i] - vn[i];
                const float vd = v * __expf(glast - gcL[32 * ti + r]);
                *(LAS bf16*)(VNl + (32 * ti + r) * LD + (32 * tc + l32) * 2) = (bf16)(pk2(v, 0.f) & 0xffffu);
                *(LAS bf16*)(VNd + (32 * ti + r) * LD + (32 * tc + l32) * 2) = (bf16)(pk2(vd, 0.f) & 0xffffu);
            }
        }
        __syncthreads();
        f32x16 o = mm_tile<false, true>(zero16(), Ql, LD, 32 * ti, Sb, LD, 32 * tc, 8, lane);
#pragma unroll
        for (int i = 0; i < 16; ++i) o[i] *= egL[32 * ti + crow(i, h)];
        o = mm_tile<false, true>(o, QKl, LDQ, 32 * ti, VNl, LD, 32 * tc, 4, lane);
        {
            const float el = __expf(glast);
#pragma unroll
            for (int i = 0; i < 16; ++i) { S0[i] *= el; S1[i] *= el; }
            S0 = mm_tile<true, true>(S0, Kl, LD, 32 * kb, VNd, LD, 32 * c0, 4, lane);
            S1 = mm_tile<true, true>(S1, Kl, LD, 32 * kb, VNd, LD, 32 * (c0 + 1), 4, lane);
        }
        u32x4 z0, z1;
        {
            const int r = tid >> 3, part = tid & 7;
            const char* zp = (const char*)(P.PB + ((size_t)b * TP + t0) * BINM + 8192 + hv * 128) + (unsigned)((r * BINM + 16 * part) * 2);
            z0 = *(const u32x4*)zp; z1 = *(const u32x4*)(zp + 16);
        }
        __syncthreads();
#pragma unroll
        for (int i = 0; i < 16; ++i) {
            const int r = 32 * kb + crow(i, h);
            *(LAS bf16*)(Sb + r * LD + (32 * c0 + l32) * 2) = (bf16)(pk2(S0[i], 0.f) & 0xffffu);
            *(LAS bf16*)(Sb + r * LD + (32 * (c0 + 1) + l32) * 2) = (bf16)(pk2(S1[i], 0.f) & 0xffffu);
            *(LAS float*)(Ol + (32 * ti + crow(i, h)) * LDO + (32 * tc + l32) * 4) = o[i];
        }
        __syncthreads();
        {
            const int r = tid >> 3, part = tid & 7;
            float ov[16]; float ss = 0.f;
#pragma unroll
            for (int q = 0; q < 4; ++q) { const f32x4 v = *(LAS const f32x4*)(Ol + r * LDO + (16 * part + 4 * q) * 4); ov[4 * q] = v[0]; ov[4 * q + 1] = v[1]; ov[4 * q + 2] = v[2]; ov[4 * q + 3] = v[3]; }
#pragma unroll
            for (int e = 0; e < 16; ++e) ss += ov[e] * ov[e];
            ss += __shfl_xor(ss, 1); ss += __shfl_xor(ss, 2); ss += __shfl_xor(ss, 4);
            const float rstd = rsqrtf(ss * (1.f / 128.f) + RMS_EPS);
            float nw[16];
#pragma unroll
            for (int q = 0; q < 4; ++q) { const f32x4 nv = ldg<f32x4>(P.norm_w, (unsigned)((16 * part + 4 * q) * 4)); nw[4 * q] = nv[0]; nw[4 * q + 1] = nv[1]; nw[4 * q + 2] = nv[2]; nw[4 * q + 3] = nv[3]; }
            u32x4 y0, y1;
#pragma unroll
            for (int e = 0; e < 4; ++e) {
                y0[e] = pk2(ov[2 * e] * rstd * nw[2 * e] * silu_f(bflo(z0[e])), ov[2 * e + 1] * rstd * nw[2 * e + 1] * silu_f(bfhi(z0[e])));
                y1[e] = pk2(ov[8 + 2 * e] * rstd * nw[8 + 2 * e] * silu_f(bflo(z1[e])), ov[8 + 2 * e + 1] * rstd * nw[8 + 2 * e + 1] * silu_f(bfhi(z1[e])));
            }
            char* yp = (char*)(P.YB + ((size_t)b * TP + t0) * 4096 + hv * 128) + (unsigned)((r * 4096 + 16 * part) * 2);
            *(u32x4*)yp = y0; *(u32x4*)(yp + 16) = y1;
        }
        __syncthreads();
    }
    {
        float* sp = P.ssm_p + ((size_t)b * 32 + hv) * 16384;
#pragma unroll
        for (int i = 0; i < 16; ++i) {
            const int r = 32 * kb + crow(i, h);
            sp[r * 128 + 32 * c0 + l32] = S0[i]; sp[r * 128 + 32 * (c0 + 1) + l32] = S1[i];
        }
    }
    __syncthreads();
}

DI void bsample_unit(const Frame& F, int su, const BPtrs& P) {
    const int b = su >> 5, hv = su & 31, hq = hv >> 1;
    const int tid = F.tid, lane = F.lane, w = F.wave, dv = tid & 127, qd = tid >> 7;
    LAS float* raw = (LAS float*)F.lds;
    LAS float* qv = raw + 1536; LAS float* kv = qv + 512; LAS float* vv = kv + 512;
    LAS float* part = vv + 512;
    LAS float* ov = part + 512;
    LAS float* scal = ov + 512;
    float s[32];
    {
        const float* s0 = P.ssm0 + ((size_t)b * 32 + hv) * 16384 + (32 * qd) * 128 + dv;
#pragma unroll
        for (int i = 0; i < 32; ++i) s[i] = s0[i * 128];
    }
    if (tid < 384) {
        const int which = tid >> 7, d = tid & 127;
        const int col = which == 0 ? hq * 128 + d : which == 1 ? 2048 + hq * 128 + d : 4096 + hv * 128 + d;
        float full[7];
#pragma unroll
        for (int r = 0; r < 3; ++r) full[r] = P.conv0[((size_t)b * 3 + r) * 8192 + col];
#pragma unroll
        for (int t = 0; t < 4; ++t) full[3 + t] = P.PBS[(size_t)(b * 4 + t) * BIN + col];
        const float w0 = P.conv_w[col], w1 = P.conv_w[8192 + col], w2 = P.conv_w[2 * 8192 + col], w3 = P.conv_w[3 * 8192 + col];
#pragma unroll
        for (int t = 0; t < 4; ++t) raw[(which * 4 + t) * 128 + d] = silu_f(full[t] * w0 + full[t + 1] * w1 + full[t + 2] * w2 + full[t + 3] * w3);
#pragma unroll
        for (int r = 0; r < 3; ++r) P.conv_s[((size_t)b * 3 + r) * 8192 + col] = full[4 + r];
    }
    if (tid < 4) {
        const float braw = P.PBS[(size_t)(b * 4 + tid) * BIN + 12288 + hv], araw = P.PBS[(size_t)(b * 4 + tid) * BIN + 12320 + hv];
        scal[tid] = sigmoid_f(braw); scal[4 + tid] = __expf(-__expf(P.a_log[hv]) * softplus_f(araw + P.dt_bias[hv]));
    }
    __syncthreads();
    {
        const int which = w >> 2, t = w & 3;
        const float a0 = raw[(which * 4 + t) * 128 + lane], a1 = raw[(which * 4 + t) * 128 + 64 + lane];
        const float rn = rsqrtf(wave_sum(a0 * a0 + a1 * a1) + 1e-6f) * (which == 0 ? 0.08838834764831845f : 1.f);
        LAS float* dst = which == 0 ? qv : kv;
        dst[t * 128 + lane] = a0 * rn; dst[t * 128 + 64 + lane] = a1 * rn;
        vv[tid] = raw[1024 + tid];
    }
    __syncthreads();
    for (int t = 0; t < 4; ++t) {
        const float beta = scal[t], eg = scal[4 + t];
        float p = 0.f;
#pragma unroll
        for (int i = 0; i < 32; ++i) p += kv[t * 128 + 32 * qd + i] * s[i];
        part[qd * 128 + dv] = p;
        __syncthreads();
        const float kS = (part[dv] + part[128 + dv]) + (part[256 + dv] + part[384 + dv]);
        const float vt = vv[t * 128 + dv];
        float po = 0.f;
#pragma unroll
        for (int i = 0; i < 32; ++i) {
            const float kk = kv[t * 128 + 32 * qd + i];
            s[i] = eg * (s[i] - beta * kk * kS) + beta * kk * vt;
            po += s[i] * qv[t * 128 + 32 * qd + i];
        }
        __syncthreads();
        part[qd * 128 + dv] = po;
        __syncthreads();
        if (qd == 0) ov[t * 128 + dv] = (part[dv] + part[128 + dv]) + (part[256 + dv] + part[384 + dv]);
        __syncthreads();
    }
    if (w < 4) {
        const int t = w;
        const float o0 = ov[t * 128 + lane], o1 = ov[t * 128 + 64 + lane];
        const float rstd = rsqrtf(wave_sum(o0 * o0 + o1 * o1) * (1.f / 128.f) + RMS_EPS);
        const float* zp = P.PBS + (size_t)(b * 4 + t) * BIN + 8192 + hv * 128;
        bf16* yp = P.YB + (size_t)(MP + b * 4 + t) * 4096 + hv * 128;
        yp[lane] = (bf16)(pk2(o0 * rstd * P.norm_w[lane] * silu_f(zp[lane]), 0.f) & 0xffffu);
        yp[64 + lane] = (bf16)(pk2(o1 * rstd * P.norm_w[64 + lane] * silu_f(zp[64 + lane]), 0.f) & 0xffffu);
    }
    {
        float* so = P.ssm_s + ((size_t)b * 32 + hv) * 16384 + (32 * qd) * 128 + dv;
#pragma unroll
        for (int i = 0; i < 32; ++i) so[i * 128] = s[i];
    }
    __syncthreads();
}
struct CPtrs {
    const bf16* PC; const float* EC; const float* PCS; float* DT; float* ACS; bf16* XBC; bf16* YC;
    const float *conv_w, *conv_b, *dt_bias, *a_log, *dskip, *norm_w, *ssm0, *conv0;
    float *ssm_p, *ssm_s, *conv_p, *conv_s;
};
DI void cpre_phase(const Frame& F, const CPtrs& P) {
    const int lane = F.lane;
    for (int it = F.gw; it < 1536 + 128; it += F.NGW) {
        if (it < 1536) {
            const int b = it / 768, cg = (it / 64) % 12, rb = it & 63, cc = cg * 512 + 8 * lane, t0 = rb * 64;
            float wt[4][8], bs[8];
#pragma unroll
            for (int jj = 0; jj < 4; ++jj) { const f32x4 w0 = ldg<f32x4>(P.conv_w, (unsigned)((jj * 6144 + cc) * 4)), w1 = ldg<f32x4>(P.conv_w, (unsigned)((jj * 6144 + cc + 4) * 4));
                wt[jj][0] = w0[0]; wt[jj][1] = w0[1]; wt[jj][2] = w0[2]; wt[jj][3] = w0[3]; wt[jj][4] = w1[0]; wt[jj][5] = w1[1]; wt[jj][6] = w1[2]; wt[jj][7] = w1[3]; }
            { const f32x4 b0 = ldg<f32x4>(P.conv_b, (unsigned)(cc * 4)), b1 = ldg<f32x4>(P.conv_b, (unsigned)((cc + 4) * 4)); bs[0] = b0[0]; bs[1] = b0[1]; bs[2] = b0[2]; bs[3] = b0[3]; bs[4] = b1[0]; bs[5] = b1[1]; bs[6] = b1[2]; bs[7] = b1[3]; }
            const unsigned src0 = (unsigned)(((b * TP + t0) * CINM + 4096 + cc) * 2), dst0 = (unsigned)(((b * TP + t0) * 6144 + cc) * 2);
            u32x4 r[11];
#pragma unroll
            for (int q = 0; q < 3; ++q) { r[q] = (u32x4){0u, 0u, 0u, 0u}; if (t0 > 0) r[q] = ldg<u32x4>(P.PC, src0 - (unsigned)((3 - q) * CINM * 2)); }
#pragma unroll 1
            for (int blk = 0; blk < 8; ++blk) {
#pragma unroll
                for (int q = 0; q < 8; ++q) r[3 + q] = ldg<u32x4>(P.PC, src0 + (unsigned)((blk * 8 + q) * CINM * 2));
#pragma unroll
                for (int q = 0; q < 8; ++q) {
                    float y[8];
#pragma unroll
                    for (int e = 0; e < 8; ++e) y[e] = bs[e];
#pragma unroll
                    for (int jj = 0; jj < 4; ++jj) {
                        const u32x4 x = r[q + jj];
                        y[0] += bflo(x[0]) * wt[jj][0]; y[1] += bfhi(x[0]) * wt[jj][1]; y[2] += bflo(x[1]) * wt[jj][2]; y[3] += bfhi(x[1]) * wt[jj][3];
                        y[4] += bflo(x[2]) * wt[jj][4]; y[5] += bfhi(x[2]) * wt[jj][5]; y[6] += bflo(x[3]) * wt[jj][6]; y[7] += bfhi(x[3]) * wt[jj][7];
                    }
#pragma unroll
                    for (int e = 0; e < 8; ++e) y[e] = silu_f(y[e]);
                    u32x4 o; o.x = pk2(y[0], y[1]); o.y = pk2(y[2], y[3]); o.z = pk2(y[4], y[5]); o.w = pk2(y[6], y[7]);
                    stg<u32x4>(P.XBC, dst0 + (unsigned)((blk * 8 + q) * 6144 * 2), o);
                }
                r[0] = r[8]; r[1] = r[9]; r[2] = r[10];
            }
        } else {
            const int id = it - 1536, b = id >> 6, n = id & 63;
            const float a = -__expf(P.a_log[lane]), db = P.dt_bias[lane];
            float acc = 0.f;
            const unsigned o0 = (unsigned)(((b * TP + n * 64) * 64 + lane) * 4);
#pragma unroll 8
            for (int t = 0; t < 64; ++t) {
                const float dt = softplus_f(ldg<float>(P.EC, o0 + t * 256) + db);
                acc += dt * a;
                stg<float>(P.DT, o0 + t * 256, dt); stg<float>(P.ACS, o0 + t * 256, acc);
            }
        }
    }
}
DI void cchain_unit(const Frame& F, int cu, const CPtrs& P) {
    const int b = cu >> 6, hd = cu & 63, g = hd >> 3;
    const int lane = F.lane, w = F.wave, tid = F.tid, h = lane >> 5, l32 = lane & 31;
    constexpr int LDX = 144, LDB = 272, LDY = 272;
    LAS uchar* Xl = F.lds; LAS uchar* XDl = F.lds + 9216; LAS uchar* XWl = F.lds + 18432;
    LAS uchar* Bl = F.lds + 27648; LAS uchar* Cl = F.lds + 45056;
    LAS uchar* Gl = F.lds + 62464;
    LAS uchar* Hl = F.lds + 71680;
    LAS uchar* Yl = F.lds + 89088;
    LAS float* dtL = (LAS float*)(F.lds + 106496);
    LAS float* acsL = dtL + 128;
    const int nb = w & 3, pb = w >> 2;
    f32x16 hst = zero16();
    for (int i = tid; i < 64 * LDB / 4; i += 512) ((LAS unsigned*)Hl)[i] = 0u;
    unsigned soff[5]; int srow[5], sch[5];
#pragma unroll
    for (int it = 0; it < 5; ++it) {
        const int id = tid + 512 * it, i = id / 40, ch = id - i * 40;
        const int c8 = ch < 8 ? hd * 64 + 8 * ch : ch < 24 ? 4096 + g * 128 + 8 * (ch - 8) : 5120 + g * 128 + 8 * (ch - 24);
        srow[it] = i; sch[it] = ch; soff[it] = (unsigned)(((b * TP + i) * 6144 + c8) * 2);
    }
    u32x4 pre[5];
#pragma unroll
    for (int it = 0; it < 5; ++it) pre[it] = ldg<u32x4>(P.XBC, soff[it]);
    const unsigned sc0 = (unsigned)(((b * TP) * 64 + hd) * 4);
    if (w == 7) { dtL[lane] = ldg<float>(P.DT, sc0 + lane * 256); acsL[lane] = ldg<float>(P.ACS, sc0 + lane * 256); }
    const float dsk = P.dskip[hd];
    __syncthreads();
#pragma unroll 1
    for (int n = 0; n < 64; ++n) {
        const int t0 = n * 64, cur = n & 1;
        LAS const float* dtc = dtL + cur * 64; LAS const float* acs = acsL + cur * 64;
        const float alast = acs[63];
#pragma unroll
        for (int it = 0; it < 5; ++it) {
            const int i = srow[it], ch = sch[it]; const u32x4 o = pre[it];
            if (ch < 8) {
                const float d1 = dtc[i], d2 = d1 * __expf(alast - acs[i]);
                u32x4 o1, o2;
#pragma unroll
                for (int e = 0; e < 4; ++e) { const float lo = bflo(o[e]), hi = bfhi(o[e]); o1[e] = pk2(lo * d1, hi * d1); o2[e] = pk2(lo * d2, hi * d2); }
                *(LAS u32x4*)(Xl + i * LDX + ch * 16) = o; *(LAS u32x4*)(XDl + i * LDX + ch * 16) = o1; *(LAS u32x4*)(XWl + i * LDX + ch * 16) = o2;
            } else if (ch < 24) *(LAS u32x4*)(Bl + i * LDB + (ch - 8) * 16) = o;
            else *(LAS u32x4*)(Cl + i * LDB + (ch - 24) * 16) = o;
        }
        __syncthreads();
        if (n < 63) {
#pragma unroll
            for (int it = 0; it < 5; ++it) pre[it] = ldg<u32x4>(P.XBC, soff[it] + (unsigned)((t0 + 64) * 6144 * 2));
        }
        f32x16 yacc = zero16();
        const int ti = (w >> 1) & 1, tq = w & 1;
        if (w >= 4) {
            if (!(ti == 0 && tq == 1)) {
                f32x16 cbt = mm_tile<false, false>(zero16(), Cl, LDB, 32 * ti, Bl, LDB, 32 * tq, 8, lane);
                const int j = 32 * tq + l32; const float aj = acs[j];
#pragma unroll
                for (int r = 0; r < 16; ++r) {
                    const int i = 32 * ti + crow(r, h);
                    const float v = (i >= j) ? cbt[r] * __expf(acs[i] - aj) : 0.f;
                    *(LAS bf16*)(Gl + i * LDX + j * 2) = (bf16)(pk2(v, 0.f) & 0xffffu);
                }
            } else {
#pragma unroll
                for (int r = 0; r < 16; ++r) *(LAS bf16*)(Gl + crow(r, h) * LDX + (32 + l32) * 2) = (bf16)0;
            }
        } else {
            yacc = mm_tile<false, false>(yacc, Cl, LDB, 32 * ti, Hl, LDB, 32 * tq, 8, lane);
#pragma unroll
            for (int r = 0; r < 16; ++r) yacc[r] *= __expf(acs[32 * ti + crow(r, h)]);
        }
        __syncthreads();
        if (w < 4) {
            yacc = mm_tile<false, true>(yacc, Gl, LDX, 32 * ti, XDl, LDX, 32 * tq, 4, lane);
#pragma unroll
            for (int r = 0; r < 16; ++r) *(LAS float*)(Yl + (32 * ti + crow(r, h)) * LDY + (32 * tq + l32) * 4) = yacc[r];
        }
        {
            const float el = __expf(alast);
#pragma unroll
            for (int r = 0; r < 16; ++r) hst[r] *= el;
            hst = mm_tile<true, true>(hst, Bl, LDB, 32 * nb, XWl, LDX, 32 * pb, 4, lane);
        }
        __syncthreads();
#pragma unroll
        for (int q = 0; q < 4; ++q) {
            f32x4 v = {hst[4 * q], hst[4 * q + 1], hst[4 * q + 2], hst[4 * q + 3]};
            *(LAS u32x2*)(Hl + (32 * pb + l32) * LDB + (32 * nb + 8 * q + 4 * h) * 2) = pk4(v);
        }
        if (w == 7 && n < 63) { dtL[(cur ^ 1) * 64 + lane] = ldg<float>(P.DT, sc0 + (unsigned)((t0 + 64 + lane) * 256)); acsL[(cur ^ 1) * 64 + lane] = ldg<float>(P.ACS, sc0 + (unsigned)((t0 + 64 + lane) * 256)); }
        {
            const int i = tid >> 3, part = tid & 7;
            const f32x4 ya = *(LAS const f32x4*)(Yl + i * LDY + (8 * part) * 4), yb = *(LAS const f32x4*)(Yl + i * LDY + (8 * part + 4) * 4);
            const u32x4 xv = *(LAS const u32x4*)(Xl + i * LDX + part * 16);
            u32x4 o;
            o.x = pk2(ya[0] + dsk * bflo(xv[0]), ya[1] + dsk * bfhi(xv[0])); o.y = pk2(ya[2] + dsk * bflo(xv[1]), ya[3] + dsk * bfhi(xv[1]));
            o.z = pk2(yb[0] + dsk * bflo(xv[2]), yb[1] + dsk * bfhi(xv[2])); o.w = pk2(yb[2] + dsk * bflo(xv[3]), yb[3] + dsk * bfhi(xv[3]));
            stg<u32x4>(P.YC, (unsigned)((((b * TP + t0 + i) * 4096) + hd * 64 + 8 * part) * 2), o);
        }
        __syncthreads();
    }
    {
        float* sp = P.ssm_p + (((size_t)b * 64 + hd) * 64 + 32 * pb + l32) * 128 + 32 * nb + 4 * h;
#pragma unroll
        for (int q = 0; q < 4; ++q) { f32x4 v = {hst[4 * q], hst[4 * q + 1], hst[4 * q + 2], hst[4 * q + 3]}; *(f32x4*)(sp + 8 * q) = v; }
    }
    __syncthreads();
}

DI void csample_unit(const Frame& F, int su, const CPtrs& P) {
    const int b = su >> 3, g = su & 7;
    const int tid = F.tid, lane = F.lane, w = F.wave, hd = g * 8 + w;
    LAS float* xs = (LAS float*)F.lds;
    LAS float* Bs = xs + 2048; LAS float* Cs = Bs + 512;
    LAS float* ys = Cs + 512;
    for (int c = tid; c < 768; c += 512) {
        const int cc = c < 512 ? g * 512 + c : c < 640 ? 4096 + g * 128 + (c - 512) : 5120 + g * 128 + (c - 640);
        float full[7];
#pragma unroll
        for (int r = 0; r < 3; ++r) full[r] = P.conv0[((size_t)b * 3 + r) * 6144 + cc];
#pragma unroll
        for (int t = 0; t < 4; ++t) full[3 + t] = P.PCS[(size_t)(b * 4 + t) * CIN + 4096 + cc];
        const float w0 = P.conv_w[cc], w1 = P.conv_w[6144 + cc], w2 = P.conv_w[2 * 6144 + cc], w3 = P.conv_w[3 * 6144 + cc], cb = P.conv_b[cc];
#pragma unroll
        for (int t = 0; t < 4; ++t) {
            const float v = silu_f(full[t] * w0 + full[t + 1] * w1 + full[t + 2] * w2 + full[t + 3] * w3 + cb);
            if (c < 512) xs[t * 512 + c]= v; else if (c < 640) Bs[t * 128 + (c - 512)] = v; else Cs[t * 128 + (c - 640)] = v;
        }
#pragma unroll
        for (int r = 0; r < 3; ++r) P.conv_s[((size_t)b * 3 + r) * 6144 + cc] = full[4 + r];
    }
    __syncthreads();
    float dt[4], dA[4];
    {
        const float a = -__expf(P.a_log[hd]), db = P.dt_bias[hd];
#pragma unroll
        for (int t = 0; t < 4; ++t) { dt[t] = softplus_f(P.PCS[(size_t)(b * 4 + t) * CIN + 10240 + hd] + db); dA[t] = __expf(dt[t] * a); }
    }
    const float dsk = P.dskip[hd];
#pragma unroll 1
    for (int ph = 0; ph < 2; ++ph) {
        float hs[32][2];
        const float* h0 = P.ssm0 + (((size_t)b * 64 + hd) * 64 + 32 * ph) * 128 + lane;
#pragma unroll
        for (int pi = 0; pi < 32; ++pi) { hs[pi][0] = h0[pi * 128]; hs[pi][1] = h0[pi * 128 + 64]; }
#pragma unroll 1
        for (int t = 0; t < 4; ++t) {
            const float b0 = Bs[t * 128 + lane], b1 = Bs[t * 128 + 64 + lane], c0 = Cs[t * 128 + lane], c1 = Cs[t * 128 + 64 + lane];
#pragma unroll
            for (int pi = 0; pi < 32; ++pi) {
                const float x = xs[t * 512 + w * 64 + 32 * ph + pi], dx = dt[t] * x;
                hs[pi][0] = hs[pi][0] * dA[t] + dx * b0; hs[pi][1] = hs[pi][1] * dA[t] + dx * b1;
                const float yv = wave_sum(hs[pi][0] * c0 + hs[pi][1] * c1);
                if (lane == 0) ys[t * 512 + w * 64 + 32 * ph + pi] = yv + dsk * x;
            }
        }
        float* ho = P.ssm_s + (((size_t)b * 64 + hd) * 64 + 32 * ph) * 128 + lane;
#pragma unroll
        for (int pi = 0; pi < 32; ++pi) { ho[pi * 128] = hs[pi][0]; ho[pi * 128 + 64] = hs[pi][1]; }
    }
    __syncthreads();
    if (w < 4) {
        const int t = w;
        const float* zp = P.PCS + (size_t)(b * 4 + t) * CIN + g * 512 + 8 * lane;
        float y[8]; float ss = 0.f;
#pragma unroll
        for (int e = 0; e < 8; ++e) { y[e] = ys[t * 512 + 8 * lane + e] * silu_f(zp[e]); ss += y[e] * y[e]; }
        const float rstd = rsqrtf(wave_sum(ss) * (1.f / 512.f) + RMS_EPS);
        const float* nw = P.norm_w + g * 512 + 8 * lane;
        u32x4 o; o.x = pk2(y[0] * rstd * nw[0], y[1] * rstd * nw[1]); o.y = pk2(y[2] * rstd * nw[2], y[3] * rstd * nw[3]);
        o.z = pk2(y[4] * rstd * nw[4], y[5] * rstd * nw[5]); o.w = pk2(y[6] * rstd * nw[6], y[7] * rstd * nw[7]);
        *(u32x4*)(P.YC + (size_t)(MP + b * 4 + t) * 4096 + g * 512 + 8 * lane) = o;
    }
    __syncthreads();
}
DI void cnorm_phase(const Frame& F, const CPtrs& P) {
    for (int row = F.gw; row < MP; row += F.NGW) {
#pragma unroll
        for (int k = 0; k < 8; ++k) {
            const int ch = 8 * (F.lane + 64 * k);
            const u32x4 v = ldg<u32x4>(P.YC, (unsigned)((row * 4096 + ch) * 2)), z = ldg<u32x4>(P.PC, (unsigned)((row * CINM + ch) * 2));
            const f32x4 n0 = ldg<f32x4>(P.norm_w, (unsigned)(ch * 4)), n1 = ldg<f32x4>(P.norm_w, (unsigned)((ch + 4) * 4));
            float y[8]; float ss = 0.f;
#pragma unroll
            for (int e = 0; e < 4; ++e) { y[2 * e] = bflo(v[e]) * silu_f(bflo(z[e])); y[2 * e + 1] = bfhi(v[e]) * silu_f(bfhi(z[e])); ss += y[2 * e] * y[2 * e] + y[2 * e + 1] * y[2 * e + 1]; }
            const float rstd = rsqrtf(wave_sum(ss) * (1.f / 512.f) + RMS_EPS);
            u32x4 o; o.x = pk2(y[0] * rstd * n0[0], y[1] * rstd * n0[1]); o.y = pk2(y[2] * rstd * n0[2], y[3] * rstd * n0[3]);
            o.z = pk2(y[4] * rstd * n1[0], y[5] * rstd * n1[1]); o.w = pk2(y[6] * rstd * n1[2], y[7] * rstd * n1[3]);
            stg<u32x4>(P.YC, (unsigned)((row * 4096 + ch) * 2), o);
        }
    }
}
template <class Fn>
DI void run_gemm(const Frame& F, const bf16* A, const bf16* Bt, int N, int K, const Fn& f) {
    pg8::Gemm g{A, Bt, MP, N, K}; pg8::StaticOrder S; S.init(MP, N, F.G, F.bid);
    EpiWrap<Fn> E{f};
    pg8::gemm_phase<EpiWrap<Fn>, pg8::StaticOrder, true, true>(F.lds, g, S, E, F.tid);
}
#define SKINNY_LOOP(u, count) for (int u = (F.G - 1 - F.bid); u < (count); u += F.G)
#define SIDE_LOOP(u, count, nres) for (int _ns = (F.G > (nres) ? F.G - (nres) : F.G), u = ((F.G - 1 - F.bid) < _ns ? (F.G - 1 - F.bid) : (count)); u < (count); u += _ns)

enum { PH_PRO = 0, PH_GU, PH_DN, PH_LN, PH_AQKV, PH_ATT, PH_AO, PH_BIN, PH_BPREP, PH_BCHAIN, PH_BOUT, PH_CIN, PH_CCHAIN, PH_CNORM, PH_COUT, PH_CPRE, PH_N };

DI void fill_b(BPtrs& P, const Args& args) {
    uchar* ws = args.ws;
    P.PB = (const bf16*)(ws + MB_PB); P.EB = (const float*)(ws + MB_EB); P.PBS = (const float*)(ws + MB_PBS);
    P.WG = (bf16*)(ws + MB_WG); P.UG = (bf16*)(ws + MB_UG); P.QG = (bf16*)(ws + MB_QG); P.KG = (bf16*)(ws + MB_KG); P.QKG = (bf16*)(ws + MB_QKG);
    P.GCG = (float*)(ws + MB_GCG); P.YB = (bf16*)(ws + MB_YB);
    P.conv_w = args.in[18]; P.a_log = args.in[19]; P.dt_bias = args.in[20]; P.norm_w = args.in[21]; P.ssm0 = args.in[5]; P.conv0 = args.in[6];
    P.ssm_p = args.out + O_BSSMP; P.ssm_s = args.out + O_BSSMS; P.conv_p = args.out + O_BCONVP; P.conv_s = args.out + O_BCONVS;
}
DI void fill_c(CPtrs& P, const Args& args) {
    uchar* ws = args.ws;
    P.PC = (const bf16*)(ws + MC_PC); P.EC = (const float*)(ws + MC_EC); P.PCS = (const float*)(ws + MC_PCS); P.DT = (float*)(ws + MC_SS); P.ACS = (float*)(ws + MC_ACS); P.XBC = (bf16*)(ws + MC_XBC); P.YC = (bf16*)(ws + MC_YC);
    P.conv_w = args.in[24]; P.conv_b = args.in[25]; P.dt_bias = args.in[26]; P.a_log = args.in[27]; P.dskip = args.in[28]; P.norm_w = args.in[29];
    P.ssm0 = args.in[7]; P.conv0 = args.in[8];
    P.ssm_p = args.out + O_CSSMP; P.ssm_s = args.out + O_CSSMS; P.conv_p = args.out + O_CCONVP; P.conv_s = args.out + O_CCONVS;
}
template <int PH>
DI void phase_body(const Frame& F, const Args& args, int hl, int zsi, int j) {
    uchar* ws = args.ws;
    float* X = args.out; bf16* XB = (bf16*)(ws + WS_XB); float* ZP = (float*)(ws + WS_ZP); bf16* HB = (bf16*)(ws + WS_H);
    float* ZS = (float*)(ws + WS_ZS + (size_t)zsi * ZS_ONE);
    if constexpr (PH == PH_PRO) prologue(F, args);
    if constexpr (PH == PH_GU) {
        const bf16* Wgu = (const bf16*)(ws + WS_W + (size_t)hl * FFN_BYTES);
        FSwiglu f{HB}; run_gemm(F, XB, Wgu, NGU, DM, f);
        SIDE_LOOP(u, NGU / 64, 128) skinny_unit<2>(F, XB, DM, MP, Wgu, DM, 64 * u, 0, DM, f);
        if (hl == 1) bg_slot(F, args, 2, 128);
        if (hl == 2) bg_slot(F, args, 3, 128);
    }
    if constexpr (PH == PH_DN) {
        const bf16* Wdn = (const bf16*)(ws + WS_W + (size_t)hl * FFN_BYTES + GU_BYTES);
        FResid f{X, ZP, 0, 0.5f, 0, 1}; run_gemm(F, HB, Wdn, DM, DFF, f);
        SKINNY_LOOP(u, 256) { const int ft = u >> 2, ks = u & 3; FResid fs{X, ZS, MP, 0.5f, 1, ks == 0}; skinny_unit<1>(F, HB, DFF, MP, Wdn, DFF, 32 * ft, ks * (DFF / 4), DFF / 4, fs); }
    }
    if constexpr (PH == PH_LN) ln_phase(F, ZP, ZS, args.in[9] + (size_t)zsi * DM, args.in[10] + (size_t)zsi * DM, X, XB);
    if constexpr (PH == PH_AQKV || PH == PH_ATT || PH == PH_AO) {
        const bf16* Wq = (const bf16*)(ws + WS_WA + (size_t)j * A_BYTES); const bf16* Wo = (const bf16*)(ws + WS_WA + (size_t)j * A_BYTES + AQ_BYTES);
        bf16* QKV = (bf16*)(ws + MA_QKV); float* QKVS = (float*)(ws + MA_QKVS); bf16* OG = (bf16*)(ws + MA_OG); float* LSE = (float*)(ws + MA_LSE); bf16* OA = (bf16*)(ws + MA_O);
        if constexpr (PH == PH_AQKV) {
            FQkv f; f.QKV = QKV; f.QKVS = QKVS; f.rope = (const float*)(ws + WS_ROPE); f.j = j;
            f.out = args.out;
            run_gemm(F, XB, Wq, AQKV, DM, f);
            SIDE_LOOP(u, AQKV / 64, 128) skinny_unit<2>(F, XB, DM, MP, Wq, DM, 64 * u, 0, DM, f);
        }
        if constexpr (PH == PH_ATT) {
            for (int u = F.bid; u < 128; u += F.G) attn_prompt_unit(F, u, QKV, OG, LSE, OA);
            SIDE_LOOP(u, 256, 128) attn_sample_unit(F, u, QKVS, args.in[2], args.in[3], args.in[4], j, OA);
            if (j == 0) bg_slot(F, args, 1, 128);
        }
        if constexpr (PH == PH_AO) {
            FResid f{X, ZP, 0, 1.f, 0, 1}; run_gemm(F, OA, Wo, DM, 1024, f);
            SKINNY_LOOP(u, 256) { const int ft = u >> 2, ks = u & 3; FResid fs{X, ZS, MP, 1.f, 1, ks == 0}; skinny_unit<1>(F, OA, 1024, MP, Wo, 1024, 32 * ft, ks * 256, 256, fs); }
        }
    }
    if constexpr (PH == PH_BIN || PH == PH_BPREP || PH == PH_BCHAIN || PH == PH_BOUT) {
        const bf16* Wi = (const bf16*)(ws + WS_WB); const bf16* Wo = (const bf16*)(ws + WS_WB + BI_BYTES);
        BPtrs P; fill_b(P, args);
        if constexpr (PH == PH_BIN) {
            FBf16 f{(bf16*)(ws + MB_PB), BINM}; run_gemm(F, XB, Wi, BINM, DM, f);
            FF32 fe{(float*)(ws + MB_EB), 64, 0, BINM};
            SKINNY_LOOP(u, 256) skinny_unit<2>(F, XB, DM, 32 * u, Wi, DM, BINM, 0, DM, fe);
            FF32 fs{(float*)(ws + MB_PBS), BIN, MP, 0};
            SKINNY_LOOP(u, BIN / 64) skinny_unit<2>(F, XB, DM, MP, Wi, DM, 64 * u, 0, DM, fs);
        }
        if constexpr (PH == PH_BPREP) {
            for (int u = F.bid; u < 2048; u += F.G) bprep_unit(F, u, P);
            for (int i = F.gw * 64 + F.lane; i < 2 * 3 * 8192; i += F.NGW * 64) { const int b = i / 24576, r = (i / 8192) % 3, c = i & 8191; P.conv_p[i] = bf2f(P.PB[((size_t)b * TP + TP - 3 + r) * BINM + c]); }
        }
        if constexpr (PH == PH_BCHAIN) {
            for (int u = F.bid; u < 64; u += F.G) bchain_unit(F, u, P);
            SIDE_LOOP(u, 256, 64) bsample_unit(F, u, P);
            bg_slot(F, args, 4, 64);
            if (F.bid >= 64 && F.G > 64) cache_copy(args, 0, args.slot[5][0], (F.bid - 64) * 512 + F.tid, (F.G - 64) * 512);
        }
        if constexpr (PH == PH_BOUT) {
            FResid f{X, ZP, 0, 1.f, 0, 1}; run_gemm(F, P.YB, Wo, DM, 4096, f);
            SKINNY_LOOP(u, 256) { const int ft = u >> 2, ks = u & 3; FResid fs{X, ZS, MP, 1.f, 1, ks == 0}; skinny_unit<1>(F, P.YB, 4096, MP, Wo, 4096, 32 * ft, ks * 1024, 1024, fs); }
        }
    }
    if constexpr (PH == PH_CIN || PH == PH_CCHAIN || PH == PH_CNORM || PH == PH_COUT || PH == PH_CPRE) {
        const bf16* Wi = (const bf16*)(ws + WS_WC); const bf16* Wo = (const bf16*)(ws + WS_WC + CI_BYTES);
        CPtrs P; fill_c(P, args);
        if constexpr (PH == PH_CIN) {
            FBf16 f{(bf16*)(ws + MC_PC), CINM}; run_gemm(F, XB, Wi, CINM, DM, f);
            FF32 fe{(float*)(ws + MC_EC), 64, 0, CINM};
            SKINNY_LOOP(u, 256) skinny_unit<2>(F, XB, DM, 32 * u, Wi, DM, CINM, 0, DM, fe);
            FF32 fs{(float*)(ws + MC_PCS), CIN, MP, 0};
            SKINNY_LOOP(u, CIN / 64) skinny_unit<2>(F, XB, DM, MP, Wi, DM, 64 * u, 0, DM, fs);
        }
        if constexpr (PH == PH_CCHAIN) {
            for (int u = F.bid; u < 128; u += F.G) cchain_unit(F, u, P);
            SIDE_LOOP(u, 64, 128) csample_unit(F, u, P);
            if (F.bid >= 128 && F.G > 128) cache_copy(args, args.slot[5][0], CC_TOT, (F.bid - 128) * 512 + F.tid, (F.G - 128) * 512);
            for (int i = F.gw * 64 + F.lane; i < 2 * 3 * 6144; i += F.NGW * 64) { const int b = i / 18432, r = (i / 6144) % 3, c = i % 6144; P.conv_p[i] = bf2f(P.PC[((size_t)b * TP + TP - 3 + r) * CINM + 4096 + c]); }
        }
        if constexpr (PH == PH_CPRE) cpre_phase(F, P);
        if constexpr (PH == PH_CNORM) cnorm_phase(F, P);
        if constexpr (PH == PH_COUT) {
            FResid f{X, ZP, 0, 1.f, 0, 1}; run_gemm(F, P.YC, Wo, DM, 4096, f);
            SKINNY_LOOP(u, 256) { const int ft = u >> 2, ks = u & 3; FResid fs{X, ZS, MP, 1.f, 1, ks == 0}; skinny_unit<1>(F, P.YC, 4096, MP, Wo, 4096, 32 * ft, ks * 1024, 1024, fs); }
        }
    }
}
DI void make_frame(Frame& F, unsigned char* lds_raw) {
    F.lds = (LAS uchar*)lds_raw;
    F.tid = threadIdx.x; F.lane = F.tid & 63; F.wave = __builtin_amdgcn_readfirstlane(F.tid >> 6);
    F.G = gridDim.x; F.bid = blockIdx.x; F.gw = F.bid * NWAVES + F.wave; F.NGW = F.G * NWAVES;
}
#if MK_MULTI
template <int PH>
__global__ void __launch_bounds__(NWAVES * 64, 2) mk_phase(Args args, int hl, int zsi, int j) {
    extern __shared__ __attribute__((aligned(16))) unsigned char lds_raw[];
    Frame F; make_frame(F, lds_raw);
    phase_body<PH>(F, args, hl, zsi, j);
}
#endif

static void fill_args(Args& a, void* const* d_in, void* d_out, void* d_ws) {
    for (int i = 0; i < 31; ++i) a.in[i] = (const float*)d_in[i];
    a.out = (float*)d_out; a.ws = (unsigned char*)d_ws;
    unsigned char* ws = (unsigned char*)d_ws;
    int nd = 0, items = 0;
    auto add = [&](const float* src, size_t dst_off, int K, int N, int mode) { a.wd[nd].src = src; a.wd[nd].dst = (bf16*)(ws + dst_off); a.wd[nd].K = K; a.wd[nd].N = N; a.wd[nd].mode = mode; a.wd[nd].item0 = items; items += (K / 64) * (N / 64); ++nd; };
    auto ffn = [&](int hl) { const int L = hl >> 1, wh = hl & 1;
        add(a.in[wh ? 13 : 11] + (size_t)L * DM * NGU, WS_W + (size_t)hl * FFN_BYTES, DM, NGU, 1);
        add(a.in[wh ? 14 : 12] + (size_t)L * DFF * DM, WS_W + (size_t)hl * FFN_BYTES + GU_BYTES, DFF, DM, 0); };
    auto mixa = [&](int j) { add(a.in[15] + (size_t)j * DM * AQKV, WS_WA + (size_t)j * A_BYTES, DM, AQKV, 0); add(a.in[16] + (size_t)j * 1024 * DM, WS_WA + (size_t)j * A_BYTES + AQ_BYTES, 1024, DM, 0); };
    a.slot[0][0] = items; ffn(0); mixa(0); a.slot[0][1] = items;
    a.slot[1][0] = items; ffn(1); ffn(2); a.slot[1][1] = items;
    a.slot[2][0] = items; add(a.in[17], WS_WB, DM, BIN, 0); a.slot[2][1] = items;
    a.slot[3][0] = items; add(a.in[22], WS_WB + BI_BYTES, 4096, DM, 0); a.slot[3][1] = items;
    a.slot[4][0] = items; ffn(3); ffn(4); add(a.in[23], WS_WC, DM, CIN, 0); add(a.in[30], WS_WC + CI_BYTES, 4096, DM, 0); ffn(5); ffn(6); mixa(1); ffn(7); a.slot[4][1] = items;
    a.slot[5][0] = (int)(0.40 * CC_TOT); a.slot[5][1] = CC_TOT;
    a.nitems = items; a.pad = 0;
}
#if MK_MULTI
template <int PH> static void launch_phase(const Args& a, int grid, hipStream_t stream, int hl, int zsi, int j) {
    static bool attr = false;
    if (!attr) { (void)hipFuncSetAttribute((const void*)mk_phase<PH>, hipFuncAttributeMaxDynamicSharedMemorySize, LDS_BYTES); attr = true; }
    hipLaunchKernelGGL(mk_phase<PH>, dim3(grid), dim3(NWAVES * 64), LDS_BYTES, stream, a, hl, zsi, j);
}
extern "C" void kernel_launch(void* const* d_in, const int* in_sizes, int n_in, void* d_out, int out_size, void* d_ws, size_t ws_size, hipStream_t stream) {
    static int grid = 0;
    if (grid == 0) {
        if (n_in != 31 || (size_t)out_size != O_END || ws_size < WS_END) {
            fprintf(stderr, "kernel_launch: expected 31 inputs, out %zu floats, ws >= %zu bytes; got n_in %d out %d ws %zu; nothing launched\n", (size_t)O_END, (size_t)WS_END, n_in, out_size, ws_size);
            grid = -1; return;
        }
        int dev = 0, cus = 0;
        if (hipGetDevice(&dev) != hipSuccess || hipDeviceGetAttribute(&cus, hipDeviceAttributeMultiprocessorCount, dev) != hipSuccess) { grid = -1; return; }
        grid = cus;
    }
    if (grid < 0) return;
    Args a{}; fill_args(a, d_in, d_out, d_ws);
    launch_phase<PH_PRO>(a, grid, stream, 0, 0, 0);
    for (int hl = 0; hl < 8; ++hl) {
        const int layer = hl >> 1, which = hl & 1, zf = 3 * layer + 2 * which, zm = 3 * layer + 1;
        launch_phase<PH_GU>(a, grid, stream, hl, zf, 0);
        launch_phase<PH_DN>(a, grid, stream, hl, zf, 0);
        launch_phase<PH_LN>(a, grid, stream, hl, zf, 0);
        if (which == 1) continue;
        if (layer == 0 || layer == 3) {
            const int j = layer == 0 ? 0 : 1;
            launch_phase<PH_AQKV>(a, grid, stream, hl, zm, j); launch_phase<PH_ATT>(a, grid, stream, hl, zm, j); launch_phase<PH_AO>(a, grid, stream, hl, zm, j);
        } else if (layer == 1) {
            launch_phase<PH_BIN>(a, grid, stream, hl, zm, 0); launch_phase<PH_BPREP>(a, grid, stream, hl, zm, 0); launch_phase<PH_BCHAIN>(a, grid, stream, hl, zm, 0); launch_phase<PH_BOUT>(a, grid, stream, hl, zm, 0);
        } else {
            launch_phase<PH_CIN>(a, grid, stream, hl, zm, 0); launch_phase<PH_CPRE>(a, grid, stream, hl, zm, 0); launch_phase<PH_CCHAIN>(a, grid, stream, hl, zm, 0); launch_phase<PH_CNORM>(a, grid, stream, hl, zm, 0); launch_phase<PH_COUT>(a, grid, stream, hl, zm, 0);
        }
        launch_phase<PH_LN>(a, grid, stream, hl, zm, 0);
    }
    const hipError_t le = hipPeekAtLastError();
    if (le != hipSuccess) fprintf(stderr, "kernel_launch: launch failed: %s\n", hipGetErrorName(le));
}
#endif
#if !MK_MULTI
DI void launder_frame(Frame& F) {
    int t_ = F.tid, l_ = F.lane, w_ = F.wave, g_ = F.G, b_ = F.bid; unsigned la_ = (unsigned)(size_t)F.lds;
    asm volatile("" : "+v"(t_), "+v"(l_)); asm volatile("" : "+s"(w_), "+s"(g_), "+s"(b_), "+s"(la_));
    F.tid = t_; F.lane = l_; F.wave = w_; F.G = g_; F.bid = b_; F.gw = b_ * NWAVES + w_; F.NGW = g_ * NWAVES; F.lds = (LAS uchar*)(size_t)la_;
}
__global__ void __launch_bounds__(NWAVES * 64, 2) mk_fwd(Args args) {
    extern __shared__ __attribute__((aligned(16))) unsigned char lds_raw[];
    Frame F; make_frame(F, lds_raw);
    volatile LAS unsigned* MISC = (volatile LAS unsigned*)(F.lds + MISC_OFF);
    for (int u = F.tid; u < (LDS_BYTES - MISC_OFF) / 4; u += NWAVES * 64) ((LAS unsigned*)(F.lds + MISC_OFF))[u] = 0u;
    __syncthreads();
    XcdBarrier bar = xcd_barrier_post((unsigned*)(args.ws + WS_CTL) + CW_BAR, MISC + 8);
#ifndef DUP_PH
#define DUP_PH -1
#endif
#define RUN1(PH, hl, zsi, j) do { asm volatile("; MARK_PHASE %0 %1" :: "i"(PH), "i"(zsi)); launder_frame(F); phase_body<PH>(F, args, hl, zsi, j); xcd_barrier(bar); } while (0)
#define RUN(PH, hl, zsi, j) do { RUN1(PH, hl, zsi, j); if (PH == DUP_PH) RUN1(PH, hl, zsi, j); } while (0)
#define FFN(hl, zsi) RUN(PH_GU, hl, zsi, 0); RUN(PH_DN, hl, zsi, 0); RUN(PH_LN, hl, zsi, 0)
#define MIXA(zsi, j) RUN(PH_AQKV, 0, zsi, j); RUN(PH_ATT, 0, zsi, j); RUN(PH_AO, 0, zsi, j); RUN(PH_LN, 0, zsi, 0)
#define MIXB(zsi) RUN(PH_BIN, 0, zsi, 0); RUN(PH_BPREP, 0, zsi, 0); RUN(PH_BCHAIN, 0, zsi, 0); RUN(PH_BOUT, 0, zsi, 0); RUN(PH_LN, 0, zsi, 0)
#define MIXC(zsi) RUN(PH_CIN, 0, zsi, 0); RUN(PH_CPRE, 0, zsi, 0); RUN(PH_CCHAIN, 0, zsi, 0); RUN(PH_CNORM, 0, zsi, 0); RUN(PH_COUT, 0, zsi, 0); RUN(PH_LN, 0, zsi, 0)
    RUN(PH_PRO, 0, 0, 0);
    FFN(0, 0); MIXA(1, 0); FFN(1, 2);
    FFN(2, 3); MIXB(4);    FFN(3, 5);
    FFN(4, 6); MIXC(7);    FFN(5, 8);
    FFN(6, 9); MIXA(10, 1); FFN(7, 11);
}
extern "C" void kernel_launch(void* const* d_in, const int* in_sizes, int n_in, void* d_out, int out_size, void* d_ws, size_t ws_size, hipStream_t stream) {
    static int grid = 0;
    if (grid == 0) {
        if (n_in != 31 || (size_t)out_size != O_END || ws_size < WS_END) {
            fprintf(stderr, "kernel_launch: expected 31 inputs, out %zu floats, ws >= %zu bytes; got n_in %d out %d ws %zu; nothing launched\n", (size_t)O_END, (size_t)WS_END, n_in, out_size, ws_size);
            grid = -1; return;
        }
        int dev = 0, cus = 0, per_cu = 0;
        if (hipGetDevice(&dev) != hipSuccess || hipDeviceGetAttribute(&cus, hipDeviceAttributeMultiprocessorCount, dev) != hipSuccess) { grid = -1; return; }
        if (hipFuncSetAttribute((const void*)mk_fwd, hipFuncAttributeMaxDynamicSharedMemorySize, LDS_BYTES) != hipSuccess) { fprintf(stderr, "kernel_launch: hipFuncSetAttribute failed\n"); grid = -1; return; }
        if (hipOccupancyMaxActiveBlocksPerMultiprocessor(&per_cu, (const void*)mk_fwd, NWAVES * 64, LDS_BYTES) != hipSuccess || per_cu < 1)
            fprintf(stderr, "kernel_launch: note: occupancy query reports %d workgroups per CU\n", per_cu);
        (void)hipGetLastError();
        grid = cus;
    }
    if (grid < 0) return;
    if (hipMemsetAsync((char*)d_ws + WS_CTL, 0, CTL_ZERO_BYTES, stream) != hipSuccess) { fprintf(stderr, "kernel_launch: memset failed\n"); return; }
    Args a{}; fill_args(a, d_in, d_out, d_ws);
    hipLaunchKernelGGL(mk_fwd, dim3(grid), dim3(NWAVES * 64), LDS_BYTES, stream, a);
    const hipError_t le = hipPeekAtLastError();
    if (le != hipSuccess) fprintf(stderr, "kernel_launch: launch failed: %s\n", hipGetErrorName(le));
}
#endif
```

Measured before the change: 8.052 ms.

## Split DeltaNet chain output into separate phase, redistribute cache copies and attention units

The DeltaNet chain no longer computes outputs inline. It writes per-chunk states and corrected values to global memory, and a new PH_BO phase computes outputs across 4096 units in parallel. Other changes: attention prompt work is split into finer chunks (256 units); the KV-cache copy is spread across several phases via fraction tables; the fp32 residual copy of x is dropped in favour of bf16; weight-prefetch slots are reordered; sigmoid and SiLU use a fast reciprocal; and a triangular solve gets multiple accumulators. This trades extra global traffic (a large state buffer) and one more barrier for more parallelism in the serial chain, and reading the residual from bf16 adds precision risk.

```diff
diff --git a/kernel.hip b/kernel.hip
--- a/kernel.hip
+++ b/kernel.hip
@@ -182,9 +182,10 @@
     for (int o = 1; o < 64; o <<= 1) v = fmaxf(v, __shfl_xor(v, o));
     return v;
 }
-DI float silu_f(float x) { return x / (1.f + __expf(-x)); }
-DI float sigmoid_f(float x) { return 1.f / (1.f + __expf(-x)); }
+DI float silu_f(float x) { return x * __builtin_amdgcn_rcpf(1.f + __expf(-x)); }
+DI float sigmoid_f(float x) { return __builtin_amdgcn_rcpf(1.f + __expf(-x)); }
 DI float softplus_f(float x) { return x > 20.f ? x : log1pf(__expf(x)); }
+#define LDS_BARRIER() do { asm volatile("s_waitcnt lgkmcnt(0)" ::: "memory"); __builtin_amdgcn_s_barrier(); asm volatile("" ::: "memory"); } while (0)
 DI int crow(int r, int h) { return (r & 3) + 8 * (r >> 2) + 4 * h; }
 template <class T> DI T ldg(const void* base, unsigned off) { return *(const T*)((const char*)base + off); }
 template <class T> DI void stg(void* base, unsigned off, T v) { *(T*)((char*)base + off) = v; }
@@ -219,7 +220,7 @@
 constexpr size_t MB_PB = WS_MIX, MB_EB = MB_PB + (size_t)MP * BINM * 2, MB_PBS = MB_EB + (size_t)MP * 64 * 4, MB_WG = MB_PBS + (size_t)MS * BIN * 4,
     MB_UG = MB_WG + (size_t)MP * 32 * 128 * 2, MB_QG = MB_UG + (size_t)MP * 32 * 128 * 2, MB_KG = MB_QG + (size_t)MP * 16 * 128 * 2,
     MB_QKG = MB_KG + (size_t)MP * 16 * 128 * 2, MB_GCG = MB_QKG + (size_t)2 * 32 * 64 * 64 * 64 * 2, MB_YB = MB_GCG + (size_t)MP * 32 * 4,
-    MB_END = MB_YB + (size_t)MALL * 4096 * 2;
+    MB_SG = MB_YB + (size_t)MALL * 4096 * 2, MB_VNG = MB_SG + (size_t)4096 * 16384 * 2, MB_END = MB_VNG + (size_t)MP * 32 * 128 * 2;
 constexpr size_t MC_PC = WS_MIX, MC_EC = MC_PC + (size_t)MP * CINM * 2, MC_PCS = MC_EC + (size_t)MP * 64 * 4, MC_SS = MC_PCS + (size_t)MS * CIN * 4,
     MC_YC = MC_SS + (size_t)MP * 64 * 4, MC_ACS = MC_YC + (size_t)MALL * 4096 * 2, MC_XBC = MC_ACS + (size_t)MP * 64 * 4, MC_END = MC_XBC + (size_t)MP * 6144 * 2;
 constexpr size_t WS_END = (MB_END > MA_END ? (MB_END > MC_END ? MB_END : MC_END) : (MA_END > MC_END ? MA_END : MC_END));
@@ -231,7 +232,7 @@
 
 struct WDesc { const float* src; bf16* dst; int K, N, mode, item0; };
 constexpr int NWD = 24;
-struct Args { const float* in[31]; float* out; unsigned char* ws; WDesc wd[NWD]; int slot[6][2]; int nitems; int pad; };
+struct Args { const float* in[31]; float* out; unsigned char* ws; WDesc wd[NWD]; int slot[6][2]; int cc[12]; int nitems; int pad; };
 
 struct Frame {
     LAS uchar* lds;
@@ -314,12 +315,15 @@
     }
 };
 struct FResid {
-    const float* X; float* Z; long zrow_off; float s; int atomic, add_x;
+    const bf16* XB; float* Z; long zrow_off; float s; int atomic, add_x;
     DI void operator()(int row, int col, f32x4 lo, f32x4 hi) const {
-        const float* xp = X + (size_t)row * DM + col;
         float* zp = Z + ((long)row - zrow_off) * DM + col;
         f32x4 a = lo * s, b = hi * s;
-        if (add_x) { a += *(const f32x4*)xp * DN_ALPHA; b += *(const f32x4*)(xp + 16) * DN_ALPHA; }
+        if (add_x) {
+            const u32x2 x0 = *(const u32x2*)(XB + (size_t)row * DM + col), x1 = *(const u32x2*)(XB + (size_t)row * DM + col + 16);
+            a[0] += bflo(x0.x) * DN_ALPHA; a[1] += bfhi(x0.x) * DN_ALPHA; a[2] += bflo(x0.y) * DN_ALPHA; a[3] += bfhi(x0.y) * DN_ALPHA;
+            b[0] += bflo(x1.x) * DN_ALPHA; b[1] += bfhi(x1.x) * DN_ALPHA; b[2] += bflo(x1.y) * DN_ALPHA; b[3] += bfhi(x1.y) * DN_ALPHA;
+        }
         if (atomic) {
 #pragma unroll
             for (int e = 0; e < 4; ++e) { atomicAdd(zp + e, a[e]); atomicAdd(zp + 16 + e, b[e]); }
@@ -532,16 +536,16 @@
     }
     { f32x4* z = (f32x4*)(ws + WS_ZS); const f32x4 zz = {0.f, 0.f, 0.f, 0.f}; for (int i = gt; i < (int)(12 * ZS_ONE / 16); i += NT) z[i] = zz; }
     {
-        float* X = a.out; bf16* XB = (bf16*)(ws + WS_XB);
+        bf16* XB = (bf16*)(ws + WS_XB);
         for (int i = gt; i < MALL * DM / 4; i += NT) {
             const size_t e = (size_t)i * 4;
             const f32x4 v = e < (size_t)MP * DM ? *(const f32x4*)(a.in[0] + e) : *(const f32x4*)(a.in[1] + (e - (size_t)MP * DM));
-            *(f32x4*)(X + e) = v; *(u32x2*)(XB + e) = pk4(v);
-        }
-    }
-}
-
-DI void ln_phase(const Frame& F, const float* Zp, const float* Zs, const float* g, const float* b, float* X, bf16* XB) {
+            *(u32x2*)(XB + e) = pk4(v);
+        }
+    }
+}
+
+DI void ln_phase(const Frame& F, const float* Zp, const float* Zs, const float* g, const float* b, float* Xf  , bf16* XB) {
     f32x4 gv[8], bv[8];
 #pragma unroll
     for (int j = 0; j < 8; ++j) { gv[j] = *(const f32x4*)(g + 4 * F.lane + 256 * j); bv[j] = *(const f32x4*)(b + 4 * F.lane + 256 * j); }
@@ -554,34 +558,35 @@
 #pragma unroll
         for (int j = 0; j < 8; ++j) { v[j] = v[j] - mean; s2 += (v[j][0] * v[j][0] + v[j][1] * v[j][1]) + (v[j][2] * v[j][2] + v[j][3] * v[j][3]); }
         const float rstd = 1.f / sqrtf(wave_sum(s2) * (1.f / DM) + LN_EPS);
-        float* xo = X + (size_t)row * DM + 4 * F.lane; bf16* xb = XB + (size_t)row * DM + 4 * F.lane;
-#pragma unroll
-        for (int j = 0; j < 8; ++j) { const f32x4 y = v[j] * rstd * gv[j] + bv[j]; *(f32x4*)(xo + 256 * j) = y; *(u32x2*)(xb + 256 * j) = pk4(y); }
+        bf16* xb = XB + (size_t)row * DM + 4 * F.lane;
+#pragma unroll
+        for (int j = 0; j < 8; ++j) { const f32x4 y = v[j] * rstd * gv[j] + bv[j]; *(u32x2*)(xb + 256 * j) = pk4(y); if (Xf) *(f32x4*)(Xf + (size_t)row * DM + 4 * F.lane + 256 * j) = y; }
     }
 }
 DI void attn_prompt_unit(const Frame& F, int u, const bf16* QKV, bf16* OG, float* LSE, bf16* O) {
-    const int b = u >> 6, hd = (u >> 3) & 7, ck = u & 7;
+    const int b = u >> 7, hd = (u >> 4) & 7, ck = u & 15;
     const int lane = F.lane, w = F.wave, qi = lane & 31, h = lane >> 5;
     constexpr int LDV = 272;
     LAS uchar* Vl = F.lds + w * (32 * LDV);
     const float SC = 0.08838834764831845f * 1.4426950408889634f;
-    for (int it = 0; it < 6; ++it) {
-        const int tl = w + 8 * it, g = tl >> 4, idx = tl & 15;
+    for (int it = 0; it < 4; ++it) {
+        const int tl = w + 8 * it, g = tl < 8 ? 0 : tl < 16 ? 1 : 2, idx = tl < 16 ? (tl & 7) : tl - 16;
         const int dil = 1 << (2 * g);
-        int r, Lb;
-        if (g == 0) { r = 0; Lb = ck * 512 + 32 * idx; } else if (g == 1) { r = idx & 3; Lb = ck * 128 + 32 * (idx >> 2); } else { r = idx; Lb = ck * 32; }
+        int r, Lb, nq = 32;
+        if (g == 0) { r = 0; Lb = ck * 256 + 32 * idx; } else if (g == 1) { r = idx & 3; Lb = ck * 64 + 32 * (idx >> 2); } else { r = idx; Lb = ck * 16; nq = 16; }
+        const int qv = qi < nq ? qi : nq - 1;
         const int rowb = b * TP;
         const int colQ = g * 1024 + hd * 128, colK = 3072 + colQ, colV = 6144 + colQ;
         bf16x8 qf[8];
         {
-            const unsigned qo = (unsigned)(((rowb + r + dil * (Lb + qi)) * AQKV + colQ + 8 * h) * 2);
+            const unsigned qo = (unsigned)(((rowb + r + dil * (Lb + qv)) * AQKV + colQ + 8 * h) * 2);
 #pragma unroll
             for (int s = 0; s < 8; ++s) qf[s] = ldg<bf16x8>(QKV, qo + 32 * s);
         }
         f32x16 st[5];
 #pragma unroll
         for (int kb = 0; kb < 5; ++kb) {
-            int Lk = Lb - 128 + 32 * kb + qi; if (Lk < 0) Lk = 0;
+            int Lk = Lb - 128 + 32 * kb + qi; if (Lk < 0) Lk = 0; if (Lk > Lb + nq - 1) Lk = Lb + nq - 1;
             const unsigned ko = (unsigned)(((rowb + r + dil * Lk) * AQKV + colK + 8 * h) * 2);
             f32x16 acc = zero16();
 #pragma unroll
@@ -590,8 +595,8 @@
         }
         float m = -INFINITY;
         {
-            int lo = qi; if (128 - Lb > lo) lo = 128 - Lb;
-            const int a0 = 4 * h - lo, b0 = 128 + qi - 4 * h;
+            int lo = qv; if (128 - Lb > lo) lo = 128 - Lb;
+            const int a0 = 4 * h - lo, b0 = 128 + qv - 4 * h;
 #pragma unroll
             for (int kb = 0; kb < 5; ++kb)
 #pragma unroll
@@ -618,7 +623,7 @@
 #pragma unroll
             for (int i = 0; i < 8; ++i) {
                 const int cid = lane + 64 * i, key = cid >> 4, ch = cid & 15;
-                int Lk = Lb - 128 + 32 * kb + key; if (Lk < 0) Lk = 0;
+                int Lk = Lb - 128 + 32 * kb + key; if (Lk < 0) Lk = 0; if (Lk > Lb + nq - 1) Lk = Lb + nq - 1;
                 const u32x4 v = ldg<u32x4>(QKV, (unsigned)(((rowb + r + dil * Lk) * AQKV + colV + 8 * ch) * 2));
                 *(LAS u32x4*)(Vl + key * LDV + ch * 16) = v;
             }
@@ -630,7 +635,8 @@
             }
         }
         const float rl = 1.f / l;
-        const int orow = rowb + r + dil * (Lb + qi);
+        const int orow = rowb + r + dil * (Lb + qv);
+        if (qi < nq) {
         const unsigned oo = (unsigned)((((g * MP + orow) * 1024) + hd * 128 + 4 * h) * 2);
 #pragma unroll
         for (int c = 0; c < 4; ++c)
@@ -640,14 +646,15 @@
                 stg<u32x2>(OG, oo + (32 * c + 8 * gq) * 2, pk4(v));
             }
         if (h == 0) stg<float>(LSE, (unsigned)(((g * MP + orow) * 8 + hd) * 4), (m + log2f(l)) * 0.6931471805599453f);
+        }
     }
     asm volatile("s_waitcnt vmcnt(0)" ::: "memory");
     __syncthreads();
     __builtin_amdgcn_fence(__ATOMIC_ACQUIRE, "agent");
     const int l16 = F.tid & 15;
 #pragma unroll 2
-    for (int it = 0; it < 16; ++it) {
-        const int tok = ck * 512 + (F.tid >> 4) + 32 * it;
+    for (int it = 0; it < 8; ++it) {
+        const int tok = ck * 256 + (F.tid >> 4) + 32 * it;
         const int row = b * TP + tok;
         const float l0 = ldg<float>(LSE, (unsigned)((row * 8 + hd) * 4)), l1 = ldg<float>(LSE, (unsigned)(((MP + row) * 8 + hd) * 4)), l2 = ldg<float>(LSE, (unsigned)(((2 * MP + row) * 8 + hd) * 4));
         const float mx = fmaxf(l0, fmaxf(l1, l2));
@@ -675,7 +682,7 @@
         const float* cg = (g == 0 ? cache0 : g == 1 ? cache1 : cache2) + ((size_t)(j * 8 + b) * wb) * 2048 + hd * 128 + 4 * l32;
         const float* qn = QKVS + (size_t)(b * 4) * AQKV + g * 1024 + hd * 128 + 4 * l32;
         const f32x4 q4 = *(const f32x4*)(qn + (size_t)t * AQKV);
-#pragma unroll 4
+#pragma unroll 11
         for (int it = 0; it < 33; ++it) {
             const int jl = 2 * it + hw;
             float s = 0.f;
@@ -694,7 +701,7 @@
         if (lane == 0 && cnt == 65) m = fmaxf(m, sc[w * 80 + 64]);
         m = wave_max(m);
         float lsum = 0.f; f32x4 acc = {0.f, 0.f, 0.f, 0.f};
-#pragma unroll 4
+#pragma unroll 11
         for (int it = 0; it < 33; ++it) {
             const int jl = 2 * it + hw;
             if (jl < cnt) {
@@ -725,7 +732,7 @@
     __syncthreads();
 }
 struct BPtrs {
-    const bf16* PB; const float* EB; const float* PBS; bf16 *WG, *UG, *QG, *KG, *QKG; float* GCG; bf16* YB;
+    const bf16* PB; const float* EB; const float* PBS; bf16 *WG, *UG, *QG, *KG, *QKG; float* GCG; bf16* YB; bf16 *SG, *VNG;
     const float *conv_w, *a_log, *dt_bias, *norm_w, *ssm0, *conv0;
     float *ssm_p, *ssm_s, *conv_p, *conv_s;
 };
@@ -814,12 +821,13 @@
 #pragma unroll
         for (int c = 63; c >= 0; --c) {
             asm volatile("" ::: "memory");
-            float acc = (lane == c) ? 1.f : 0.f;
+            float a0 = (lane == c) ? 1.f : 0.f, a1 = 0.f, a2 = 0.f, a3 = 0.f;
 #pragma unroll
             for (int jb = (c + 1) >> 2; jb < 16; ++jb) {
                 const f32x4 l4 = *(LAS const f32x4*)(lt + c * 64 + 4 * jb);
-                acc -= t[4 * jb] * l4[0]; acc -= t[4 * jb + 1] * l4[1]; acc -= t[4 * jb + 2] * l4[2]; acc -= t[4 * jb + 3] * l4[3];
+                a0 -= t[4 * jb] * l4[0]; a1 -= t[4 * jb + 1] * l4[1]; a2 -= t[4 * jb + 2] * l4[2]; a3 -= t[4 * jb + 3] * l4[3];
             }
+            float acc = (a0 + a1) + (a2 + a3);
             asm volatile("" : "+v"(acc) :: "memory");
             t[c] = acc;
         }
@@ -854,23 +862,21 @@
 DI void bchain_unit(const Frame& F, int cu, const BPtrs& P) {
     const int b = cu >> 5, hv = cu & 31, hq = hv >> 1;
     const int lane = F.lane, w = F.wave, tid_ = F.tid, tid = tid_, h = lane >> 5, l32 = lane & 31;
-    constexpr int LD = 272, LDQ = 144, LDO = 528;
-    LAS uchar* Wl = F.lds; LAS uchar* Ql = F.lds + 17408; LAS uchar* Kl = F.lds + 34816; LAS uchar* QKl = F.lds + 52224;
-    LAS uchar* Sb = F.lds + 61440; LAS uchar* VNl = F.lds + 96256; LAS uchar* VNd = F.lds + 113664;
-    LAS float* gcL = (LAS float*)(F.lds + 131072); LAS float* egL = gcL + 64;
-    LAS uchar* Ol = F.lds;
+    constexpr int LD = 272, LDS_ = 320;
+    LAS uchar* Wl = F.lds; LAS uchar* Kl = F.lds + 17408;
+    LAS uchar* Sb = F.lds + 37888; LAS uchar* VNl = F.lds + 78848; LAS uchar* VNd = F.lds + 99328;
+    LAS float* gcL = (LAS float*)(F.lds + 119808);
     const bf16* wg = P.WG + ((size_t)b * 32 + hv) * TP * 128; const bf16* ug = P.UG + ((size_t)b * 32 + hv) * TP * 128;
-    const bf16* qg = P.QG + ((size_t)b * 16 + hq) * TP * 128; const bf16* kg = P.KG + ((size_t)b * 16 + hq) * TP * 128;
-    const bf16* qkg = P.QKG + ((size_t)b * 32 + hv) * 64 * 4096; const float* gcg = P.GCG + ((size_t)b * 32 + hv) * TP;
+    const bf16* kg = P.KG + ((size_t)b * 16 + hq) * TP * 128; const float* gcg = P.GCG + ((size_t)b * 32 + hv) * TP;
+    bf16* sg = P.SG + ((size_t)b * 32 + hv) * 64 * 16384; bf16* vng = P.VNG + ((size_t)b * 32 + hv) * TP * 128;
     const int kb = w & 3, c0 = 2 * (w >> 2);
     f32x16 S0 = zero16(), S1 = zero16();
-    for (int i = tid; i < 128 * LD / 4; i += 512) ((LAS unsigned*)Sb)[i] = 0u;
+    for (int i = tid; i < 128 * LDS_ / 4; i += 512) ((LAS unsigned*)Sb)[i] = 0u;
     const int ti = w >> 2, tc = w & 3;
-    u32x4 pw[2], pq[2], pk[2], pqk; float pg = 0.f;
+    u32x4 pw[2], pk[2]; float pg = 0.f;
     {
 #pragma unroll
-        for (int k = 0; k < 2; ++k) { const unsigned go = (unsigned)((tid + 512 * k) * 16); pw[k] = ldg<u32x4>(wg, go); pq[k] = ldg<u32x4>(qg, go); pk[k] = ldg<u32x4>(kg, go); }
-        pqk = ldg<u32x4>(qkg, (unsigned)(tid * 16));
+        for (int k = 0; k < 2; ++k) { const unsigned go = (unsigned)((tid + 512 * k) * 16); pw[k] = ldg<u32x4>(wg, go); pk[k] = ldg<u32x4>(kg, go); }
         if (tid < 64) pg = ldg<float>(gcg, (unsigned)(tid * 4));
     }
 #pragma unroll 1
@@ -881,16 +887,14 @@
 #pragma unroll
         for (int k = 0; k < 2; ++k) {
             const int cid = tid + 512 * k, r = cid >> 4, ch = cid & 15;
-            *(LAS u32x4*)(Wl + r * LD + ch * 16) = pw[k]; *(LAS u32x4*)(Ql + r * LD + ch * 16) = pq[k]; *(LAS u32x4*)(Kl + r * LD + ch * 16) = pk[k];
-        }
-        { const int r = tid >> 3, ch = tid & 7; *(LAS u32x4*)(QKl + r * LDQ + ch * 16) = pqk; }
-        if (tid < 64) { gcL[tid] = pg; egL[tid] = __expf(pg); }
-        __syncthreads();
+            *(LAS u32x4*)(Wl + r * LD + ch * 16) = pw[k]; *(LAS u32x4*)(Kl + r * LDS_ + ch * 16) = pk[k];
+        }
+        if (tid < 64) gcL[tid] = pg;
+        LDS_BARRIER();
         if (n < 63) {
             const unsigned nx = (unsigned)((t0 + 64) * 256);
 #pragma unroll
-            for (int k = 0; k < 2; ++k) { const unsigned go = nx + (unsigned)((tid + 512 * k) * 16); pw[k] = ldg<u32x4>(wg, go); pq[k] = ldg<u32x4>(qg, go); pk[k] = ldg<u32x4>(kg, go); }
-            pqk = ldg<u32x4>(qkg, (unsigned)((n + 1) * 8192 + tid * 16));
+            for (int k = 0; k < 2; ++k) { const unsigned go = nx + (unsigned)((tid + 512 * k) * 16); pw[k] = ldg<u32x4>(wg, go); pk[k] = ldg<u32x4>(kg, go); }
             if (tid < 64) pg = ldg<float>(gcg, (unsigned)((t0 + 64 + tid) * 4));
         }
         const float glast = gcL[63];
@@ -901,66 +905,36 @@
 #pragma unroll
             for (int i = 0; i < 16; ++i) uu[i] = bf2f(*(const bf16*)(upb + uo + (unsigned)(((i & 3) + 8 * (i >> 2)) * 256)));
         }
-        f32x16 vn = mm_tile<false, true>(zero16(), Wl, LD, 32 * ti, Sb, LD, 32 * tc, 8, lane);
+#pragma unroll
+        for (int k = 0; k < 4; ++k) { const int cid = tid + 512 * k, r = cid >> 4, ch = cid & 15; stg<u32x4>(sg, (unsigned)(n * 32768 + cid * 16), *(LAS const u32x4*)(Sb + r * LDS_ + ch * 16)); }
+        f32x16 vn = mm_tile<false, true>(zero16(), Wl, LD, 32 * ti, Sb, LDS_, 32 * tc, 8, lane);
         {
 #pragma unroll
             for (int i = 0; i < 16; ++i) {
                 const int r = crow(i, h);
                 const float v = uu[i] - vn[i];
                 const float vd = v * __expf(glast - gcL[32 * ti + r]);
-                *(LAS bf16*)(VNl + (32 * ti + r) * LD + (32 * tc + l32) * 2) = (bf16)(pk2(v, 0.f) & 0xffffu);
-                *(LAS bf16*)(VNd + (32 * ti + r) * LD + (32 * tc + l32) * 2) = (bf16)(pk2(vd, 0.f) & 0xffffu);
+                *(LAS bf16*)(VNl + (32 * ti + r) * LDS_ + (32 * tc + l32) * 2) = (bf16)(pk2(v, 0.f) & 0xffffu);
+                *(LAS bf16*)(VNd + (32 * ti + r) * LDS_ + (32 * tc + l32) * 2) = (bf16)(pk2(vd, 0.f) & 0xffffu);
             }
         }
-        __syncthreads();
-        f32x16 o = mm_tile<false, true>(zero16(), Ql, LD, 32 * ti, Sb, LD, 32 * tc, 8, lane);
-#pragma unroll
-        for (int i = 0; i < 16; ++i) o[i] *= egL[32 * ti + crow(i, h)];
-        o = mm_tile<false, true>(o, QKl, LDQ, 32 * ti, VNl, LD, 32 * tc, 4, lane);
+        LDS_BARRIER();
+#pragma unroll
+        for (int k = 0; k < 2; ++k) { const int cid = tid + 512 * k, r = cid >> 4, ch = cid & 15; stg<u32x4>(vng, (unsigned)(t0 * 256 + cid * 16), *(LAS const u32x4*)(VNl + r * LDS_ + ch * 16)); }
         {
             const float el = __expf(glast);
 #pragma unroll
             for (int i = 0; i < 16; ++i) { S0[i] *= el; S1[i] *= el; }
-            S0 = mm_tile<true, true>(S0, Kl, LD, 32 * kb, VNd, LD, 32 * c0, 4, lane);
-            S1 = mm_tile<true, true>(S1, Kl, LD, 32 * kb, VNd, LD, 32 * (c0 + 1), 4, lane);
-        }
-        u32x4 z0, z1;
-        {
-            const int r = tid >> 3, part = tid & 7;
-            const char* zp = (const char*)(P.PB + ((size_t)b * TP + t0) * BINM + 8192 + hv * 128) + (unsigned)((r * BINM + 16 * part) * 2);
-            z0 = *(const u32x4*)zp; z1 = *(const u32x4*)(zp + 16);
-        }
-        __syncthreads();
+            S0 = mm_tile<true, true>(S0, Kl, LDS_, 32 * kb, VNd, LDS_, 32 * c0, 4, lane);
+            S1 = mm_tile<true, true>(S1, Kl, LDS_, 32 * kb, VNd, LDS_, 32 * (c0 + 1), 4, lane);
+        }
+        LDS_BARRIER();
 #pragma unroll
         for (int i = 0; i < 16; ++i) {
             const int r = 32 * kb + crow(i, h);
-            *(LAS bf16*)(Sb + r * LD + (32 * c0 + l32) * 2) = (bf16)(pk2(S0[i], 0.f) & 0xffffu);
-            *(LAS bf16*)(Sb + r * LD + (32 * (c0 + 1) + l32) * 2) = (bf16)(pk2(S1[i], 0.f) & 0xffffu);
-            *(LAS float*)(Ol + (32 * ti + crow(i, h)) * LDO + (32 * tc + l32) * 4) = o[i];
-        }
-        __syncthreads();
-        {
-            const int r = tid >> 3, part = tid & 7;
-            float ov[16]; float ss = 0.f;
-#pragma unroll
-            for (int q = 0; q < 4; ++q) { const f32x4 v = *(LAS const f32x4*)(Ol + r * LDO + (16 * part + 4 * q) * 4); ov[4 * q] = v[0]; ov[4 * q + 1] = v[1]; ov[4 * q + 2] = v[2]; ov[4 * q + 3] = v[3]; }
-#pragma unroll
-            for (int e = 0; e < 16; ++e) ss += ov[e] * ov[e];
-            ss += __shfl_xor(ss, 1); ss += __shfl_xor(ss, 2); ss += __shfl_xor(ss, 4);
-            const float rstd = rsqrtf(ss * (1.f / 128.f) + RMS_EPS);
-            float nw[16];
-#pragma unroll
-            for (int q = 0; q < 4; ++q) { const f32x4 nv = ldg<f32x4>(P.norm_w, (unsigned)((16 * part + 4 * q) * 4)); nw[4 * q] = nv[0]; nw[4 * q + 1] = nv[1]; nw[4 * q + 2] = nv[2]; nw[4 * q + 3] = nv[3]; }
-            u32x4 y0, y1;
-#pragma unroll
-            for (int e = 0; e < 4; ++e) {
-                y0[e] = pk2(ov[2 * e] * rstd * nw[2 * e] * silu_f(bflo(z0[e])), ov[2 * e + 1] * rstd * nw[2 * e + 1] * silu_f(bfhi(z0[e])));
-                y1[e] = pk2(ov[8 + 2 * e] * rstd * nw[8 + 2 * e] * silu_f(bflo(z1[e])), ov[8 + 2 * e + 1] * rstd * nw[8 + 2 * e + 1] * silu_f(bfhi(z1[e])));
-            }
-            char* yp = (char*)(P.YB + ((size_t)b * TP + t0) * 4096 + hv * 128) + (unsigned)((r * 4096 + 16 * part) * 2);
-            *(u32x4*)yp = y0; *(u32x4*)(yp + 16) = y1;
-        }
-        __syncthreads();
+            *(LAS bf16*)(Sb + r * LDS_ + (32 * c0 + l32) * 2) = (bf16)(pk2(S0[i], 0.f) & 0xffffu);
+            *(LAS bf16*)(Sb + r * LDS_ + (32 * (c0 + 1) + l32) * 2) = (bf16)(pk2(S1[i], 0.f) & 0xffffu);
+        }
     }
     {
         float* sp = P.ssm_p + ((size_t)b * 32 + hv) * 16384;
@@ -972,7 +946,66 @@
     }
     __syncthreads();
 }
-
+DI void bout_unit(const Frame& F, int item, const BPtrs& P) {
+    const int b = item >> 11, hv = (item >> 6) & 31, n = item & 63, hq = hv >> 1, t0 = n * 64;
+    int tid = F.tid; asm volatile("" : "+v"(tid));
+    const int lane = tid & 63, w = F.wave, h = lane >> 5, l32 = lane & 31;
+    constexpr int LD = 272, LDS_ = 320, LDQ = 144, LDO = 528;
+    LAS uchar* Ql = F.lds; LAS uchar* QKl = F.lds + 17408; LAS uchar* Sl = F.lds + 26624; LAS uchar* VNl = F.lds + 67584;
+    LAS uchar* Ol = F.lds + 88064;
+    LAS float* egL = (LAS float*)(F.lds + 121856);
+    {
+        const bf16* qg = P.QG + (((size_t)b * 16 + hq) * TP + t0) * 128; const bf16* vng = P.VNG + (((size_t)b * 32 + hv) * TP + t0) * 128;
+        const bf16* sg = P.SG + (((size_t)b * 32 + hv) * 64 + n) * 16384; const bf16* qkg = P.QKG + (((size_t)b * 32 + hv) * 64 + n) * 4096;
+#pragma unroll
+        for (int k = 0; k < 2; ++k) {
+            const int cid = tid + 512 * k, r = cid >> 4, ch = cid & 15;
+            *(LAS u32x4*)(Ql + r * LD + ch * 16) = ldg<u32x4>(qg, (unsigned)(cid * 16)); *(LAS u32x4*)(VNl + r * LDS_ + ch * 16) = ldg<u32x4>(vng, (unsigned)(cid * 16));
+        }
+#pragma unroll
+        for (int k = 0; k < 4; ++k) { const int cid = tid + 512 * k, r = cid >> 4, ch = cid & 15; *(LAS u32x4*)(Sl + r * LDS_ + ch * 16) = ldg<u32x4>(sg, (unsigned)(cid * 16)); }
+        { const int r = tid >> 3, ch = tid & 7; *(LAS u32x4*)(QKl + r * LDQ + ch * 16) = ldg<u32x4>(qkg, (unsigned)(tid * 16)); }
+        if (tid < 64) egL[tid] = __expf(ldg<float>(P.GCG, (unsigned)((((b * 32 + hv) * TP) + t0 + tid) * 4)));
+    }
+    u32x4 z0, z1;
+    {
+        const int r = tid >> 3, part = tid & 7;
+        z0 = ldg<u32x4>(P.PB, (unsigned)((((b * TP + t0 + r) * BINM) + 8192 + hv * 128 + 16 * part) * 2)); z1 = ldg<u32x4>(P.PB, (unsigned)((((b * TP + t0 + r) * BINM) + 8192 + hv * 128 + 16 * part + 8) * 2));
+    }
+    __syncthreads();
+    {
+        const int ti = w >> 2, tc = w & 3;
+        f32x16 o = mm_tile<false, true>(zero16(), Ql, LD, 32 * ti, Sl, LDS_, 32 * tc, 8, lane);
+#pragma unroll
+        for (int i = 0; i < 16; ++i) o[i] *= egL[32 * ti + crow(i, h)];
+        o = mm_tile<false, true>(o, QKl, LDQ, 32 * ti, VNl, LDS_, 32 * tc, 4, lane);
+#pragma unroll
+        for (int i = 0; i < 16; ++i) *(LAS float*)(Ol + (32 * ti + crow(i, h)) * LDO + (32 * tc + l32) * 4) = o[i];
+    }
+    __syncthreads();
+    {
+        const int r = tid >> 3, part = tid & 7;
+        float ov[16]; float ss = 0.f;
+#pragma unroll
+        for (int q = 0; q < 4; ++q) { const f32x4 v = *(LAS const f32x4*)(Ol + r * LDO + (16 * part + 4 * q) * 4); ov[4 * q] = v[0]; ov[4 * q + 1] = v[1]; ov[4 * q + 2] = v[2]; ov[4 * q + 3] = v[3]; }
+#pragma unroll
+        for (int e = 0; e < 16; ++e) ss += ov[e] * ov[e];
+        ss += __shfl_xor(ss, 1); ss += __shfl_xor(ss, 2); ss += __shfl_xor(ss, 4);
+        const float rstd = rsqrtf(ss * (1.f / 128.f) + RMS_EPS);
+        float nw[16];
+#pragma unroll
+        for (int q = 0; q < 4; ++q) { const f32x4 nv = ldg<f32x4>(P.norm_w, (unsigned)((16 * part + 4 * q) * 4)); nw[4 * q] = nv[0]; nw[4 * q + 1] = nv[1]; nw[4 * q + 2] = nv[2]; nw[4 * q + 3] = nv[3]; }
+        u32x4 y0, y1;
+#pragma unroll
+        for (int e = 0; e < 4; ++e) {
+            y0[e] = pk2(ov[2 * e] * rstd * nw[2 * e] * silu_f(bflo(z0[e])), ov[2 * e + 1] * rstd * nw[2 * e + 1] * silu_f(bfhi(z0[e])));
+            y1[e] = pk2(ov[8 + 2 * e] * rstd * nw[8 + 2 * e] * silu_f(bflo(z1[e])), ov[8 + 2 * e + 1] * rstd * nw[8 + 2 * e + 1] * silu_f(bfhi(z1[e])));
+        }
+        const unsigned yo = (unsigned)((((b * TP + t0 + r) * 4096) + hv * 128 + 16 * part) * 2);
+        stg<u32x4>(P.YB, yo, y0); stg<u32x4>(P.YB, yo + 16, y1);
+    }
+    __syncthreads();
+}
 DI void bsample_unit(const Frame& F, int su, const BPtrs& P) {
     const int b = su >> 5, hv = su & 31, hq = hv >> 1;
     const int tid = F.tid, lane = F.lane, w = F.wave, dv = tid & 127, qd = tid >> 7;
@@ -1069,15 +1102,15 @@
                 wt[jj][0] = w0[0]; wt[jj][1] = w0[1]; wt[jj][2] = w0[2]; wt[jj][3] = w0[3]; wt[jj][4] = w1[0]; wt[jj][5] = w1[1]; wt[jj][6] = w1[2]; wt[jj][7] = w1[3]; }
             { const f32x4 b0 = ldg<f32x4>(P.conv_b, (unsigned)(cc * 4)), b1 = ldg<f32x4>(P.conv_b, (unsigned)((cc + 4) * 4)); bs[0] = b0[0]; bs[1] = b0[1]; bs[2] = b0[2]; bs[3] = b0[3]; bs[4] = b1[0]; bs[5] = b1[1]; bs[6] = b1[2]; bs[7] = b1[3]; }
             const unsigned src0 = (unsigned)(((b * TP + t0) * CINM + 4096 + cc) * 2), dst0 = (unsigned)(((b * TP + t0) * 6144 + cc) * 2);
-            u32x4 r[11];
+            u32x4 r[19];
 #pragma unroll
             for (int q = 0; q < 3; ++q) { r[q] = (u32x4){0u, 0u, 0u, 0u}; if (t0 > 0) r[q] = ldg<u32x4>(P.PC, src0 - (unsigned)((3 - q) * CINM * 2)); }
 #pragma unroll 1
-            for (int blk = 0; blk < 8; ++blk) {
-#pragma unroll
-                for (int q = 0; q < 8; ++q) r[3 + q] = ldg<u32x4>(P.PC, src0 + (unsigned)((blk * 8 + q) * CINM * 2));
-#pragma unroll
-                for (int q = 0; q < 8; ++q) {
+            for (int blk = 0; blk < 4; ++blk) {
+#pragma unroll
+                for (int q = 0; q < 16; ++q) r[3 + q] = ldg<u32x4>(P.PC, src0 + (unsigned)((blk * 16 + q) * CINM * 2));
+#pragma unroll
+                for (int q = 0; q < 16; ++q) {
                     float y[8];
 #pragma unroll
                     for (int e = 0; e < 8; ++e) y[e] = bs[e];
@@ -1090,9 +1123,9 @@
 #pragma unroll
                     for (int e = 0; e < 8; ++e) y[e] = silu_f(y[e]);
                     u32x4 o; o.x = pk2(y[0], y[1]); o.y = pk2(y[2], y[3]); o.z = pk2(y[4], y[5]); o.w = pk2(y[6], y[7]);
-                    stg<u32x4>(P.XBC, dst0 + (unsigned)((blk * 8 + q) * 6144 * 2), o);
+                    stg<u32x4>(P.XBC, dst0 + (unsigned)((blk * 16 + q) * 6144 * 2), o);
                 }
-                r[0] = r[8]; r[1] = r[9]; r[2] = r[10];
+                r[0] = r[16]; r[1] = r[17]; r[2] = r[18];
             }
         } else {
             const int id = it - 1536, b = id >> 6, n = id & 63;
@@ -1153,7 +1186,7 @@
             } else if (ch < 24) *(LAS u32x4*)(Bl + i * LDB + (ch - 8) * 16) = o;
             else *(LAS u32x4*)(Cl + i * LDB + (ch - 24) * 16) = o;
         }
-        __syncthreads();
+        LDS_BARRIER();
         if (n < 63) {
 #pragma unroll
             for (int it = 0; it < 5; ++it) pre[it] = ldg<u32x4>(P.XBC, soff[it] + (unsigned)((t0 + 64) * 6144 * 2));
@@ -1179,7 +1212,7 @@
 #pragma unroll
             for (int r = 0; r < 16; ++r) yacc[r] *= __expf(acs[32 * ti + crow(r, h)]);
         }
-        __syncthreads();
+        LDS_BARRIER();
         if (w < 4) {
             yacc = mm_tile<false, true>(yacc, Gl, LDX, 32 * ti, XDl, LDX, 32 * tq, 4, lane);
 #pragma unroll
@@ -1191,7 +1224,7 @@
             for (int r = 0; r < 16; ++r) hst[r] *= el;
             hst = mm_tile<true, true>(hst, Bl, LDB, 32 * nb, XWl, LDX, 32 * pb, 4, lane);
         }
-        __syncthreads();
+        LDS_BARRIER();
 #pragma unroll
         for (int q = 0; q < 4; ++q) {
             f32x4 v = {hst[4 * q], hst[4 * q + 1], hst[4 * q + 2], hst[4 * q + 3]};
@@ -1207,7 +1240,7 @@
             o.z = pk2(yb[0] + dsk * bflo(xv[2]), yb[1] + dsk * bfhi(xv[2])); o.w = pk2(yb[2] + dsk * bflo(xv[3]), yb[3] + dsk * bfhi(xv[3]));
             stg<u32x4>(P.YC, (unsigned)((((b * TP + t0 + i) * 4096) + hd * 64 + 8 * part) * 2), o);
         }
-        __syncthreads();
+        LDS_BARRIER();
     }
     {
         float* sp = P.ssm_p + (((size_t)b * 64 + hd) * 64 + 32 * pb + l32) * 128 + 32 * nb + 4 * h;
@@ -1309,13 +1342,13 @@
 #define SKINNY_LOOP(u, count) for (int u = (F.G - 1 - F.bid); u < (count); u += F.G)
 #define SIDE_LOOP(u, count, nres) for (int _ns = (F.G > (nres) ? F.G - (nres) : F.G), u = ((F.G - 1 - F.bid) < _ns ? (F.G - 1 - F.bid) : (count)); u < (count); u += _ns)
 
-enum { PH_PRO = 0, PH_GU, PH_DN, PH_LN, PH_AQKV, PH_ATT, PH_AO, PH_BIN, PH_BPREP, PH_BCHAIN, PH_BOUT, PH_CIN, PH_CCHAIN, PH_CNORM, PH_COUT, PH_CPRE, PH_N };
+enum { PH_PRO = 0, PH_GU, PH_DN, PH_LN, PH_AQKV, PH_ATT, PH_AO, PH_BIN, PH_BPREP, PH_BCHAIN, PH_BOUT, PH_CIN, PH_CCHAIN, PH_CNORM, PH_COUT, PH_CPRE, PH_BO, PH_N };
 
 DI void fill_b(BPtrs& P, const Args& args) {
     uchar* ws = args.ws;
     P.PB = (const bf16*)(ws + MB_PB); P.EB = (const float*)(ws + MB_EB); P.PBS = (const float*)(ws + MB_PBS);
     P.WG = (bf16*)(ws + MB_WG); P.UG = (bf16*)(ws + MB_UG); P.QG = (bf16*)(ws + MB_QG); P.KG = (bf16*)(ws + MB_KG); P.QKG = (bf16*)(ws + MB_QKG);
-    P.GCG = (float*)(ws + MB_GCG); P.YB = (bf16*)(ws + MB_YB);
+    P.GCG = (float*)(ws + MB_GCG); P.YB = (bf16*)(ws + MB_YB); P.SG = (bf16*)(ws + MB_SG); P.VNG = (bf16*)(ws + MB_VNG);
     P.conv_w = args.in[18]; P.a_log = args.in[19]; P.dt_bias = args.in[20]; P.norm_w = args.in[21]; P.ssm0 = args.in[5]; P.conv0 = args.in[6];
     P.ssm_p = args.out + O_BSSMP; P.ssm_s = args.out + O_BSSMS; P.conv_p = args.out + O_BCONVP; P.conv_s = args.out + O_BCONVS;
 }
@@ -1327,7 +1360,7 @@
     P.ssm_p = args.out + O_CSSMP; P.ssm_s = args.out + O_CSSMS; P.conv_p = args.out + O_CCONVP; P.conv_s = args.out + O_CCONVS;
 }
 template <int PH>
-DI void phase_body(const Frame& F, const Args& args, int hl, int zsi, int j) {
+DI void phase_body(const Frame& F, const Args& args, int hl, int zsi, int j, bool isdup = false) {
     uchar* ws = args.ws;
     float* X = args.out; bf16* XB = (bf16*)(ws + WS_XB); float* ZP = (float*)(ws + WS_ZP); bf16* HB = (bf16*)(ws + WS_H);
     float* ZS = (float*)(ws + WS_ZS + (size_t)zsi * ZS_ONE);
@@ -1338,13 +1371,15 @@
         SIDE_LOOP(u, NGU / 64, 128) skinny_unit<2>(F, XB, DM, MP, Wgu, DM, 64 * u, 0, DM, f);
         if (hl == 1) bg_slot(F, args, 2, 128);
         if (hl == 2) bg_slot(F, args, 3, 128);
+        { const int ci = hl == 0 ? 1 : hl >= 3 ? hl - 1 : -1;
+          if (ci >= 0 && F.bid >= 128 && F.G > 128) cache_copy(args, args.cc[ci], args.cc[ci + 1], (F.bid - 128) * 512 + F.tid, (F.G - 128) * 512); }
     }
     if constexpr (PH == PH_DN) {
         const bf16* Wdn = (const bf16*)(ws + WS_W + (size_t)hl * FFN_BYTES + GU_BYTES);
-        FResid f{X, ZP, 0, 0.5f, 0, 1}; run_gemm(F, HB, Wdn, DM, DFF, f);
-        SKINNY_LOOP(u, 256) { const int ft = u >> 2, ks = u & 3; FResid fs{X, ZS, MP, 0.5f, 1, ks == 0}; skinny_unit<1>(F, HB, DFF, MP, Wdn, DFF, 32 * ft, ks * (DFF / 4), DFF / 4, fs); }
-    }
-    if constexpr (PH == PH_LN) ln_phase(F, ZP, ZS, args.in[9] + (size_t)zsi * DM, args.in[10] + (size_t)zsi * DM, X, XB);
+        FResid f{XB, ZP, 0, 0.5f, 0, 1}; run_gemm(F, HB, Wdn, DM, DFF, f);
+        if (!isdup) SKINNY_LOOP(u, 256) { const int ft = u >> 2, ks = u & 3; FResid fs{XB, ZS, MP, 0.5f, 1, ks == 0}; skinny_unit<1>(F, HB, DFF, MP, Wdn, DFF, 32 * ft, ks * (DFF / 4), DFF / 4, fs); }
+    }
+    if constexpr (PH == PH_LN) ln_phase(F, ZP, ZS, args.in[9] + (size_t)zsi * DM, args.in[10] + (size_t)zsi * DM, zsi == 11 ? X : (float*)nullptr, XB);
     if constexpr (PH == PH_AQKV || PH == PH_ATT || PH == PH_AO) {
         const bf16* Wq = (const bf16*)(ws + WS_WA + (size_t)j * A_BYTES); const bf16* Wo = (const bf16*)(ws + WS_WA + (size_t)j * A_BYTES + AQ_BYTES);
         bf16* QKV = (bf16*)(ws + MA_QKV); float* QKVS = (float*)(ws + MA_QKVS); bf16* OG = (bf16*)(ws + MA_OG); float* LSE = (float*)(ws + MA_LSE); bf16* OA = (bf16*)(ws + MA_O);
@@ -1353,18 +1388,20 @@
             f.out = args.out;
             run_gemm(F, XB, Wq, AQKV, DM, f);
             SIDE_LOOP(u, AQKV / 64, 128) skinny_unit<2>(F, XB, DM, MP, Wq, DM, 64 * u, 0, DM, f);
+            if (F.bid >= 128 && F.G > 128) cache_copy(args, args.cc[7 + j], args.cc[8 + j], (F.bid - 128) * 512 + F.tid, (F.G - 128) * 512);
         }
         if constexpr (PH == PH_ATT) {
-            for (int u = F.bid; u < 128; u += F.G) attn_prompt_unit(F, u, QKV, OG, LSE, OA);
-            SIDE_LOOP(u, 256, 128) attn_sample_unit(F, u, QKVS, args.in[2], args.in[3], args.in[4], j, OA);
-            if (j == 0) bg_slot(F, args, 1, 128);
+            for (int u = F.bid; u < 256; u += F.G) attn_prompt_unit(F, u, QKV, OG, LSE, OA);
+            for (int u = F.bid; u < 256; u += F.G) attn_sample_unit(F, u, QKVS, args.in[2], args.in[3], args.in[4], j, OA);
+            if (j == 0) bg_slot(F, args, 1, 0);
+            if (j == 1) cache_copy(args, args.cc[0], args.cc[1], F.bid * 512 + F.tid, F.G * 512);
         }
         if constexpr (PH == PH_AO) {
-            FResid f{X, ZP, 0, 1.f, 0, 1}; run_gemm(F, OA, Wo, DM, 1024, f);
-            SKINNY_LOOP(u, 256) { const int ft = u >> 2, ks = u & 3; FResid fs{X, ZS, MP, 1.f, 1, ks == 0}; skinny_unit<1>(F, OA, 1024, MP, Wo, 1024, 32 * ft, ks * 256, 256, fs); }
-        }
-    }
-    if constexpr (PH == PH_BIN || PH == PH_BPREP || PH == PH_BCHAIN || PH == PH_BOUT) {
+            FResid f{XB, ZP, 0, 1.f, 0, 1}; run_gemm(F, OA, Wo, DM, 1024, f);
+            if (!isdup) SKINNY_LOOP(u, 256) { const int ft = u >> 2, ks = u & 3; FResid fs{XB, ZS, MP, 1.f, 1, ks == 0}; skinny_unit<1>(F, OA, 1024, MP, Wo, 1024, 32 * ft, ks * 256, 256, fs); }
+        }
+    }
+    if constexpr (PH == PH_BIN || PH == PH_BPREP || PH == PH_BCHAIN || PH == PH_BOUT || PH == PH_BO) {
         const bf16* Wi = (const bf16*)(ws + WS_WB); const bf16* Wo = (const bf16*)(ws + WS_WB + BI_BYTES);
         BPtrs P; fill_b(P, args);
         if constexpr (PH == PH_BIN) {
@@ -1382,11 +1419,11 @@
             for (int u = F.bid; u < 64; u += F.G) bchain_unit(F, u, P);
             SIDE_LOOP(u, 256, 64) bsample_unit(F, u, P);
             bg_slot(F, args, 4, 64);
-            if (F.bid >= 64 && F.G > 64) cache_copy(args, 0, args.slot[5][0], (F.bid - 64) * 512 + F.tid, (F.G - 64) * 512);
-        }
+        }
+        if constexpr (PH == PH_BO) { for (int u = F.bid; u < 4096; u += F.G) bout_unit(F, u, P); }
         if constexpr (PH == PH_BOUT) {
-            FResid f{X, ZP, 0, 1.f, 0, 1}; run_gemm(F, P.YB, Wo, DM, 4096, f);
-            SKINNY_LOOP(u, 256) { const int ft = u >> 2, ks = u & 3; FResid fs{X, ZS, MP, 1.f, 1, ks == 0}; skinny_unit<1>(F, P.YB, 4096, MP, Wo, 4096, 32 * ft, ks * 1024, 1024, fs); }
+            FResid f{XB, ZP, 0, 1.f, 0, 1}; run_gemm(F, P.YB, Wo, DM, 4096, f);
+            if (!isdup) SKINNY_LOOP(u, 256) { const int ft = u >> 2, ks = u & 3; FResid fs{XB, ZS, MP, 1.f, 1, ks == 0}; skinny_unit<1>(F, P.YB, 4096, MP, Wo, 4096, 32 * ft, ks * 1024, 1024, fs); }
         }
     }
     if constexpr (PH == PH_CIN || PH == PH_CCHAIN || PH == PH_CNORM || PH == PH_COUT || PH == PH_CPRE) {
@@ -1402,14 +1439,14 @@
         if constexpr (PH == PH_CCHAIN) {
             for (int u = F.bid; u < 128; u += F.G) cchain_unit(F, u, P);
             SIDE_LOOP(u, 64, 128) csample_unit(F, u, P);
-            if (F.bid >= 128 && F.G > 128) cache_copy(args, args.slot[5][0], CC_TOT, (F.bid - 128) * 512 + F.tid, (F.G - 128) * 512);
+            bg_slot(F, args, 5, 128);
             for (int i = F.gw * 64 + F.lane; i < 2 * 3 * 6144; i += F.NGW * 64) { const int b = i / 18432, r = (i / 6144) % 3, c = i % 6144; P.conv_p[i] = bf2f(P.PC[((size_t)b * TP + TP - 3 + r) * CINM + 4096 + c]); }
         }
         if constexpr (PH == PH_CPRE) cpre_phase(F, P);
         if constexpr (PH == PH_CNORM) cnorm_phase(F, P);
         if constexpr (PH == PH_COUT) {
-            FResid f{X, ZP, 0, 1.f, 0, 1}; run_gemm(F, P.YC, Wo, DM, 4096, f);
-            SKINNY_LOOP(u, 256) { const int ft = u >> 2, ks = u & 3; FResid fs{X, ZS, MP, 1.f, 1, ks == 0}; skinny_unit<1>(F, P.YC, 4096, MP, Wo, 4096, 32 * ft, ks * 1024, 1024, fs); }
+            FResid f{XB, ZP, 0, 1.f, 0, 1}; run_gemm(F, P.YC, Wo, DM, 4096, f);
+            if (!isdup) SKINNY_LOOP(u, 256) { const int ft = u >> 2, ks = u & 3; FResid fs{XB, ZS, MP, 1.f, 1, ks == 0}; skinny_unit<1>(F, P.YC, 4096, MP, Wo, 4096, 32 * ft, ks * 1024, 1024, fs); }
         }
     }
 }
@@ -1437,12 +1474,13 @@
         add(a.in[wh ? 13 : 11] + (size_t)L * DM * NGU, WS_W + (size_t)hl * FFN_BYTES, DM, NGU, 1);
         add(a.in[wh ? 14 : 12] + (size_t)L * DFF * DM, WS_W + (size_t)hl * FFN_BYTES + GU_BYTES, DFF, DM, 0); };
     auto mixa = [&](int j) { add(a.in[15] + (size_t)j * DM * AQKV, WS_WA + (size_t)j * A_BYTES, DM, AQKV, 0); add(a.in[16] + (size_t)j * 1024 * DM, WS_WA + (size_t)j * A_BYTES + AQ_BYTES, 1024, DM, 0); };
-    a.slot[0][0] = items; ffn(0); mixa(0); a.slot[0][1] = items;
-    a.slot[1][0] = items; ffn(1); ffn(2); a.slot[1][1] = items;
+    a.slot[0][0] = items; ffn(0); mixa(0); ffn(2); a.slot[0][1] = items;
+    a.slot[1][0] = items; ffn(1); a.slot[1][1] = items;
     a.slot[2][0] = items; add(a.in[17], WS_WB, DM, BIN, 0); a.slot[2][1] = items;
     a.slot[3][0] = items; add(a.in[22], WS_WB + BI_BYTES, 4096, DM, 0); a.slot[3][1] = items;
-    a.slot[4][0] = items; ffn(3); ffn(4); add(a.in[23], WS_WC, DM, CIN, 0); add(a.in[30], WS_WC + CI_BYTES, 4096, DM, 0); ffn(5); ffn(6); mixa(1); ffn(7); a.slot[4][1] = items;
-    a.slot[5][0] = (int)(0.40 * CC_TOT); a.slot[5][1] = CC_TOT;
+    a.slot[4][0] = items; ffn(3); ffn(4); add(a.in[23], WS_WC, DM, CIN, 0); add(a.in[30], WS_WC + CI_BYTES, 4096, DM, 0); ffn(5); a.slot[4][1] = items;
+    a.slot[5][0] = items; ffn(6); mixa(1); ffn(7); a.slot[5][1] = items;
+    { const double fr[10] = {0.0, 0.35, 0.44, 0.53, 0.62, 0.71, 0.80, 0.89, 0.945, 1.0}; for (int i = 0; i < 10; ++i) a.cc[i] = (int)(fr[i] * CC_TOT); a.cc[9] = CC_TOT; a.cc[10] = CC_TOT; a.cc[11] = CC_TOT; }
     a.nitems = items; a.pad = 0;
 }
 #if MK_MULTI
@@ -1475,7 +1513,7 @@
             const int j = layer == 0 ? 0 : 1;
             launch_phase<PH_AQKV>(a, grid, stream, hl, zm, j); launch_phase<PH_ATT>(a, grid, stream, hl, zm, j); launch_phase<PH_AO>(a, grid, stream, hl, zm, j);
         } else if (layer == 1) {
-            launch_phase<PH_BIN>(a, grid, stream, hl, zm, 0); launch_phase<PH_BPREP>(a, grid, stream, hl, zm, 0); launch_phase<PH_BCHAIN>(a, grid, stream, hl, zm, 0); launch_phase<PH_BOUT>(a, grid, stream, hl, zm, 0);
+            launch_phase<PH_BIN>(a, grid, stream, hl, zm, 0); launch_phase<PH_BPREP>(a, grid, stream, hl, zm, 0); launch_phase<PH_BCHAIN>(a, grid, stream, hl, zm, 0); launch_phase<PH_BO>(a, grid, stream, hl, zm, 0); launch_phase<PH_BOUT>(a, grid, stream, hl, zm, 0);
         } else {
             launch_phase<PH_CIN>(a, grid, stream, hl, zm, 0); launch_phase<PH_CPRE>(a, grid, stream, hl, zm, 0); launch_phase<PH_CCHAIN>(a, grid, stream, hl, zm, 0); launch_phase<PH_CNORM>(a, grid, stream, hl, zm, 0); launch_phase<PH_COUT>(a, grid, stream, hl, zm, 0);
         }
@@ -1502,10 +1540,10 @@
 #define DUP_PH -1
 #endif
 #define RUN1(PH, hl, zsi, j) do { asm volatile("; MARK_PHASE %0 %1" :: "i"(PH), "i"(zsi)); launder_frame(F); phase_body<PH>(F, args, hl, zsi, j); xcd_barrier(bar); } while (0)
-#define RUN(PH, hl, zsi, j) do { RUN1(PH, hl, zsi, j); if (PH == DUP_PH) RUN1(PH, hl, zsi, j); } while (0)
+#define RUN(PH, hl, zsi, j) do { RUN1(PH, hl, zsi, j); if (PH == DUP_PH) { launder_frame(F); phase_body<PH>(F, args, hl, zsi, j, true); xcd_barrier(bar); } } while (0)
 #define FFN(hl, zsi) RUN(PH_GU, hl, zsi, 0); RUN(PH_DN, hl, zsi, 0); RUN(PH_LN, hl, zsi, 0)
 #define MIXA(zsi, j) RUN(PH_AQKV, 0, zsi, j); RUN(PH_ATT, 0, zsi, j); RUN(PH_AO, 0, zsi, j); RUN(PH_LN, 0, zsi, 0)
-#define MIXB(zsi) RUN(PH_BIN, 0, zsi, 0); RUN(PH_BPREP, 0, zsi, 0); RUN(PH_BCHAIN, 0, zsi, 0); RUN(PH_BOUT, 0, zsi, 0); RUN(PH_LN, 0, zsi, 0)
+#define MIXB(zsi) RUN(PH_BIN, 0, zsi, 0); RUN(PH_BPREP, 0, zsi, 0); RUN(PH_BCHAIN, 0, zsi, 0); RUN(PH_BO, 0, zsi, 0); RUN(PH_BOUT, 0, zsi, 0); RUN(PH_LN, 0, zsi, 0)
 #define MIXC(zsi) RUN(PH_CIN, 0, zsi, 0); RUN(PH_CPRE, 0, zsi, 0); RUN(PH_CCHAIN, 0, zsi, 0); RUN(PH_CNORM, 0, zsi, 0); RUN(PH_COUT, 0, zsi, 0); RUN(PH_LN, 0, zsi, 0)
     RUN(PH_PRO, 0, 0, 0);
     FFN(0, 0); MIXA(1, 0); FFN(1, 2);
```

After: 7.701 ms. 1.05x faster.
